# Kernel tuning notes

Hardware: AMD Instinct MI355X
Metric: run time of the kernel (lower is better)

Reference implementation:

```python
"""Two layers of a hybrid bidirectional diffusion / flow-matching trunk with the context as an un-noised prefix.

Group (i), context pass: x_prompt (BATCH, SEQ, D_MODEL) context tokens, modulated by c_ctx, read only context tokens.
Group (ii), denoising step: x_sample (DEC_BATCH, DEC_SEQ, D_MODEL) latent tokens on a grid GRID_W wide, modulated by
c (DEC_BATCH, D_MODEL). They read their own latent tokens plus the cached context tensors of PAST_LEN context tokens.

Even layers: MLA (8 heads) and bidirectional chunkwise retention (4 heads) as parallel head groups.
Odd layers: differential attention (4 heads) and bidirectional RWKV-7 time mixing (8 heads) as parallel head groups.
Every layer is followed by a gated ConvFFN. adaLN shift/scale/gate on every sub-layer.
N_EVEN = (DEPTH + 1) // 2 and N_ODD = DEPTH // 2 (both 1 here).

Cache / state inputs (leading dim DEC_BATCH):
  cache_mla_ckv   (DEC_BATCH, N_EVEN, PAST_LEN, MLA_KV_RANK)          RMS-normed compressed KV latent
  cache_mla_krope (DEC_BATCH, N_EVEN, PAST_LEN, MLA_ROPE)             decoupled rotary key (context: no rotation)
  state_ret       (DEC_BATCH, N_EVEN, 2, RET_HEADS, RET_DK, RET_DV)   final context retention state [fwd, bwd]
  cache_diff_k    (DEC_BATCH, N_ODD, PAST_LEN, DIFF_HEADS, 2, DIFF_DH) QK-normed context keys of both maps
  cache_diff_v    (DEC_BATCH, N_ODD, PAST_LEN, DIFF_HEADS, 2*DIFF_DH)  context values
  state_rwkv      (DEC_BATCH, N_ODD, 2, RWKV_HEADS, RWKV_HS, RWKV_HS)  final context RWKV-7 state [fwd, bwd], (value, key)

Returned tuple:
  (y_prompt (BATCH, SEQ, D_MODEL), y_sample (DEC_BATCH, DEC_SEQ, D_MODEL),
   new_mla_ckv (BATCH, N_EVEN, SEQ, MLA_KV_RANK), new_mla_krope (BATCH, N_EVEN, SEQ, MLA_ROPE),
   new_state_ret (BATCH, N_EVEN, 2, RET_HEADS, RET_DK, RET_DV),
   new_diff_k (BATCH, N_ODD, SEQ, DIFF_HEADS, 2, DIFF_DH), new_diff_v (BATCH, N_ODD, SEQ, DIFF_HEADS, 2*DIFF_DH),
   new_state_rwkv (BATCH, N_ODD, 2, RWKV_HEADS, RWKV_HS, RWKV_HS))
"""
import math
import numpy as np
import jax, jax.numpy as jnp
from jax import lax

D_MODEL = 1024
BATCH = 16
SEQ = 256
DEPTH = 2
DEC_BATCH = 2
DEC_SEQ = 1024
PAST_LEN = 512

GRID_W = 64
Q_BLOCK = 128
EPS = 1e-6
ROPE_BASE = 10000.0

MLA_HEADS = 8
MLA_Q_RANK = 256
MLA_KV_RANK = 128
MLA_NOPE = 64
MLA_ROPE = 32
MLA_V = 64
MLA_QK = MLA_NOPE + MLA_ROPE
RET_HEADS = 4
RET_DK = 64
RET_DV = 128
RET_CHUNK = 64
DIFF_HEADS = 4
DIFF_DH = 64
DIFF_W = DIFF_HEADS * 2 * DIFF_DH
RWKV_HEADS = 8
RWKV_HS = 64
RWKV_W = RWKV_HEADS * RWKV_HS
RWKV_W_LORA = 64
RWKV_A_LORA = 64
RWKV_G_LORA = 128
D_FF = 2816

EVEN_SIZES = (MLA_Q_RANK, MLA_KV_RANK, MLA_ROPE, RET_HEADS * RET_DK, RET_HEADS * RET_DK, RET_HEADS * RET_DV, RET_HEADS * RET_DV)
EVEN_IN = sum(EVEN_SIZES)
RWKV_SIZES = (RWKV_W, RWKV_W, RWKV_W, RWKV_W_LORA, RWKV_W_LORA, RWKV_A_LORA, RWKV_A_LORA, RWKV_G_LORA)
RWKV_IN = sum(RWKV_SIZES)
ODD_SIZES = (DIFF_W, DIFF_W, DIFF_W, RWKV_IN)
ODD_IN = sum(ODD_SIZES)


def rms_norm(x, g):
    xf = x.astype(jnp.float32)
    y = xf * lax.rsqrt(jnp.mean(jnp.square(xf), axis=-1, keepdims=True) + EPS)
    return (y * g.astype(jnp.float32)).astype(x.dtype)


def split_cols(x, sizes):
    idx = np.cumsum(sizes)[:-1].tolist()
    return jnp.split(x, idx, axis=-1)


def modulation(cond, ada_w, ada_b):
    m = (jax.nn.silu(cond) @ ada_w + ada_b)[:, None, :]
    return jnp.split(m, 6, axis=-1)


def axial_rope(row, col, rot_dim):
    n_freq = rot_dim // 4
    inv = ROPE_BASE ** (-jnp.arange(n_freq, dtype=jnp.float32) / n_freq)
    ang = jnp.concatenate([row.astype(jnp.float32)[:, None] * inv, col.astype(jnp.float32)[:, None] * inv], -1)
    return jnp.cos(ang), jnp.sin(ang)


def apply_rope(x, cos, sin):
    shape = (x.shape[1],) + (1,) * (x.ndim - 3) + (cos.shape[-1],)
    cos, sin = cos.reshape(shape), sin.reshape(shape)
    xf = x.astype(jnp.float32)
    x1, x2 = xf[..., 0::2], xf[..., 1::2]
    out = jnp.stack([x1 * cos - x2 * sin, x1 * sin + x2 * cos], -1).reshape(x.shape)
    return out.astype(x.dtype)


def rope_tail(x, cos, sin):
    r = 2 * cos.shape[-1]
    return jnp.concatenate([x[..., :-r], apply_rope(x[..., -r:], cos, sin)], -1)


def centred_neighbours(x):
    xp = jnp.pad(x, ((0, 0), (1, 1), (0, 0)))
    return 0.5 * (xp[:, :-2] + xp[:, 2:])


def dwconv3(x, w, b):
    xp = jnp.pad(x, ((0, 0), (1, 1), (0, 0)))
    return xp[:, :-2] * w[0] + x * w[1] + xp[:, 2:] * w[2] + b


def attend_blocks(q, k, v):
    b, nq, h, dq = q.shape
    nb = nq // Q_BLOCK
    scale = dq ** -0.5
    qb = jnp.moveaxis(q.reshape(b, nb, Q_BLOCK, h, dq), 1, 0)

    def one_block(qi):
        s = jnp.einsum('bqhd,bkhd->bhqk', qi, k).astype(jnp.float32) * scale
        p = jax.nn.softmax(s, axis=-1).astype(v.dtype)
        return jnp.einsum('bhqk,bkhe->bqhe', p, v)

    o = lax.map(one_block, qb)
    return jnp.moveaxis(o, 0, 1).reshape(b, nq, h, v.shape[-1])


def diff_attend_blocks(q, k, v, lam):
    b, nq, h, _, d = q.shape
    nb = nq // Q_BLOCK
    scale = d ** -0.5
    qb = jnp.moveaxis(q.reshape(b, nb, Q_BLOCK, h, 2, d), 1, 0)

    def one_block(qi):
        s = jnp.einsum('bqhcd,bkhcd->bchqk', qi, k).astype(jnp.float32) * scale
        p = jax.nn.softmax(s, axis=-1)
        w = (p[:, 0] - lam * p[:, 1]).astype(v.dtype)
        return jnp.einsum('bhqk,bkhe->bqhe', w, v)

    o = lax.map(one_block, qb)
    return jnp.moveaxis(o, 0, 1).reshape(b, nq, h, v.shape[-1])


def retention_chunks(q, k, v, log_g, s0):
    b, n, h, _ = q.shape
    dv = v.shape[-1]
    nc = n // RET_CHUNK

    def chunks(t):
        return jnp.moveaxis(t.astype(jnp.float32).reshape(b, nc, RET_CHUNK, h, t.shape[-1]), 1, 0)

    pos = jnp.arange(RET_CHUNK, dtype=jnp.float32)
    diff = pos[:, None] - pos[None, :]
    intra = jnp.where(diff >= 0, jnp.exp(log_g[:, None, None] * jnp.maximum(diff, 0.0)), 0.0)
    q_dec = jnp.exp(log_g[None, :] * (pos[:, None] + 1.0))
    k_dec = jnp.exp(log_g[None, :] * (RET_CHUNK - 1.0 - pos[:, None]))
    c_dec = jnp.exp(log_g * RET_CHUNK)

    def step(state, inp):
        qc, kc, vc = inp
        scores = jnp.einsum('bihd,bjhd->bhij', qc, kc) * intra
        o = jnp.einsum('bhij,bjhe->bihe', scores, vc) + jnp.einsum('bihd,bhde->bihe', qc * q_dec[:, :, None], state)
        state = state * c_dec[:, None, None] + jnp.einsum('bjhd,bjhe->bhde', kc * k_dec[:, :, None], vc)
        return state, o

    state, o = lax.scan(step, s0.astype(jnp.float32), (chunks(q), chunks(k), chunks(v)))
    return jnp.moveaxis(o, 0, 1).reshape(b, n, h, dv), state


def retention_bidir(q, k, v, decay_logit, s0f, s0b):
    log_g = -jax.nn.softplus(-decay_logit.astype(jnp.float32))
    o_f, s_f = retention_chunks(q, k, v, log_g[0], s0f)
    o_b, s_b = retention_chunks(q[:, ::-1], k[:, ::-1], v[:, ::-1], log_g[1], s0b)
    return o_f + o_b[:, ::-1], s_f, s_b


def rwkv7_scan(r, decay, k, v, kk, a, s0):
    def step(state, inp):
        r_t, w_t, k_t, v_t, kk_t, a_t = inp
        sa = jnp.einsum('bhvk,bhk->bhv', state, kk_t)
        state = (state * w_t[:, :, None, :] - sa[..., None] * (kk_t * a_t)[:, :, None, :]
                 + v_t[..., None] * k_t[:, :, None, :])
        return state, jnp.einsum('bhvk,bhk->bhv', state, r_t)

    xs = tuple(jnp.moveaxis(t, 1, 0) for t in (r, decay, k, v, kk, a))
    state, y = lax.scan(step, s0.astype(jnp.float32), xs)
    return jnp.moveaxis(y, 0, 1), state


def rwkv_inputs(p, mu, w0, w_up, a0, a_up, g_up, k_k, k_a):
    b, n, _ = p.shape
    p = p + (centred_neighbours(p) - p) * mu
    r, k, v, wdf, wdb, adf, adb, gd = split_cols(p, RWKV_SIZES)
    hs = (b, n, RWKV_HEADS, RWKV_HS)
    r, k, v = (t.astype(jnp.float32).reshape(hs) for t in (r, k, v))
    kk = k * k_k.reshape(RWKV_HEADS, RWKV_HS)
    kk = kk * lax.rsqrt(jnp.sum(kk * kk, axis=-1, keepdims=True) + EPS)
    g = jax.nn.sigmoid(gd) @ g_up
    dirs = []
    for d, (wd, ad) in enumerate(((wdf, adf), (wdb, adb))):
        pre = (w0[d] + jnp.tanh(wd) @ w_up[d]).astype(jnp.float32)
        decay = jnp.exp(-jnp.exp(-jax.nn.softplus(-pre) - 0.5)).reshape(hs)
        a = jax.nn.sigmoid((a0[d] + ad @ a_up[d]).astype(jnp.float32)).reshape(hs)
        k_d = k * (1.0 + (a - 1.0) * k_a.reshape(RWKV_HEADS, RWKV_HS))
        dirs.append((decay, a, k_d))
    return r, v, kk, g, dirs


def rwkv_mix(rw, s0f, s0b, r_k, gn):
    r, v, kk, g, dirs = rw
    (w_f, a_f, k_f), (w_b, a_b, k_b) = dirs
    b, n = r.shape[:2]
    y_f, s_f = rwkv7_scan(r, w_f, k_f, v, kk, a_f, s0f)
    y_b, s_b = rwkv7_scan(r[:, ::-1], w_b[:, ::-1], k_b[:, ::-1], v[:, ::-1], kk[:, ::-1], a_b[:, ::-1], s0b)
    y = rms_norm(y_f + y_b[:, ::-1], gn.reshape(RWKV_HEADS, RWKV_HS))
    bonus = (jnp.sum(r * k_f * r_k, -1, keepdims=True) + jnp.sum(r * k_b * r_k, -1, keepdims=True)) * v
    return (y + bonus).reshape(b, n, RWKV_W) * g, s_f, s_b


def mla_keys_values(ckv, krope, w_ukv, kn):
    b, n, _ = ckv.shape
    kv = (ckv @ w_ukv).reshape(b, n, MLA_HEADS, MLA_NOPE + MLA_V)
    k_nope, v = kv[..., :MLA_NOPE], kv[..., MLA_NOPE:]
    k_rope = jnp.broadcast_to(krope[:, :, None, :], (b, n, MLA_HEADS, MLA_ROPE))
    return rms_norm(jnp.concatenate([k_nope, k_rope], -1), kn), v


def even_inputs(h, pe):
    w_in, q_norm, kv_norm, w_uq, w_ukv, qn, kn = pe[:7]
    b, n, _ = h.shape
    cq, ckv, krope, rq, rk, rv, rg = split_cols(h @ w_in, EVEN_SIZES)
    q = rms_norm((rms_norm(cq, q_norm) @ w_uq).reshape(b, n, MLA_HEADS, MLA_QK), qn)
    ckv = rms_norm(ckv, kv_norm)
    k, v = mla_keys_values(ckv, krope, w_ukv, kn)
    rq = rq.reshape(b, n, RET_HEADS, RET_DK)
    rk = rk.reshape(b, n, RET_HEADS, RET_DK) * (RET_DK ** -0.5)
    rv = rv.reshape(b, n, RET_HEADS, RET_DV)
    return q, k, v, ckv, krope, rq, rk, rv, rg


def even_output(mla_o, ret_o, rg, ret_gn, dtype):
    b, n = mla_o.shape[:2]
    ret = jax.nn.silu(rg) * rms_norm(ret_o, ret_gn.reshape(RET_HEADS, RET_DV)).reshape(b, n, -1)
    return jnp.concatenate([mla_o.reshape(b, n, -1).astype(dtype), ret.astype(dtype)], -1)


def even_context(h, pe):
    q, k, v, ckv, krope, rq, rk, rv, rg = even_inputs(h, pe)
    mla_o = attend_blocks(q, k, v)
    s0 = jnp.zeros((h.shape[0], RET_HEADS, RET_DK, RET_DV), jnp.float32)
    ret_o, s_f, s_b = retention_bidir(rq, rk, rv, pe[7], s0, s0)
    out = even_output(mla_o, ret_o, rg, pe[8], h.dtype)
    return out, ckv, krope, jnp.stack([s_f, s_b], 1).astype(h.dtype)


def even_latent(h, ckv_c, krope_c, st, pe, cos, sin):
    q, k, v, _, _, rq, rk, rv, rg = even_inputs(h, pe)
    q, k = rope_tail(q, cos, sin), rope_tail(k, cos, sin)
    k_c, v_c = mla_keys_values(ckv_c, krope_c, pe[4], pe[6])
    mla_o = attend_blocks(q, jnp.concatenate([k, k_c], 1), jnp.concatenate([v, v_c], 1))
    ret_o, _, _ = retention_bidir(rq, rk, rv, pe[7], st[:, 0], st[:, 1])
    return even_output(mla_o, ret_o, rg, pe[8], h.dtype)


def odd_inputs(h, po):
    w_in, qn, kn = po[:3]
    b, n, _ = h.shape
    dq, dk, dv, p = split_cols(h @ w_in, ODD_SIZES)
    q = rms_norm(dq.reshape(b, n, DIFF_HEADS, 2, DIFF_DH), qn)
    k = rms_norm(dk.reshape(b, n, DIFF_HEADS, 2, DIFF_DH), kn)
    v = dv.reshape(b, n, DIFF_HEADS, 2 * DIFF_DH)
    rw = rwkv_inputs(p, *po[5:13])
    return q, k, v, rw


def diff_lambda(lam_vec, lam_init):
    lv = lam_vec.astype(jnp.float32)
    return jnp.exp(jnp.sum(lv[0] * lv[1])) - jnp.exp(jnp.sum(lv[2] * lv[3])) + lam_init


def odd_output(diff_o, rw_o, diff_gn, lam_init, dtype):
    b, n = diff_o.shape[:2]
    d = rms_norm(diff_o, diff_gn.reshape(DIFF_HEADS, 2 * DIFF_DH)) * (1.0 - lam_init)
    return jnp.concatenate([d.reshape(b, n, -1).astype(dtype), rw_o.astype(dtype)], -1)


def odd_context(h, po, lam_init):
    q, k, v, rw = odd_inputs(h, po)
    diff_o = diff_attend_blocks(q, k, v, diff_lambda(po[3], lam_init))
    s0 = jnp.zeros((h.shape[0], RWKV_HEADS, RWKV_HS, RWKV_HS), jnp.float32)
    rw_o, s_f, s_b = rwkv_mix(rw, s0, s0, po[13], po[14])
    out = odd_output(diff_o, rw_o, po[4], lam_init, h.dtype)
    return out, k, v, jnp.stack([s_f, s_b], 1).astype(h.dtype)


def odd_latent(h, k_c, v_c, st, po, lam_init, cos, sin):
    q, k, v, rw = odd_inputs(h, po)
    q, k = apply_rope(q, cos, sin), apply_rope(k, cos, sin)
    diff_o = diff_attend_blocks(q, jnp.concatenate([k, k_c], 1), jnp.concatenate([v, v_c], 1),
                                diff_lambda(po[3], lam_init))
    rw_o, _, _ = rwkv_mix(rw, st[:, 0], st[:, 1], po[13], po[14])
    return odd_output(diff_o, rw_o, po[4], lam_init, h.dtype)


def conv_ffn(h, up, cw, cb, down):
    u = dwconv3(h @ up, cw, cb)
    a, b = jnp.split(u, 2, axis=-1)
    return (jax.nn.silu(a) * b) @ down


def setup_inputs(seed: int = 0) -> dict:
    key = jax.random.key(seed)
    kit = iter(jax.random.split(key, 64))

    def nrm(shape, s=1.0):
        return s * jax.random.normal(next(kit), shape, jnp.float32)

    def gain(shape):
        return 1.0 + 0.02 * jax.random.normal(next(kit), shape, jnp.float32)

    ne, no = (DEPTH + 1) // 2, DEPTH // 2
    d = D_MODEL
    eps = 2.0 ** (-5.0 - jnp.arange(RET_HEADS, dtype=jnp.float32))
    ret_base = jnp.log((1.0 - eps) / eps)
    conv_centre = jnp.zeros((3, 1), jnp.float32).at[1].set(1.0)
    return {
        'x_prompt': nrm((BATCH, SEQ, d)),
        'x_sample': nrm((DEC_BATCH, DEC_SEQ, d)),
        'cache_mla_ckv': nrm((DEC_BATCH, ne, PAST_LEN, MLA_KV_RANK)),
        'cache_mla_krope': nrm((DEC_BATCH, ne, PAST_LEN, MLA_ROPE)),
        'state_ret': nrm((DEC_BATCH, ne, 2, RET_HEADS, RET_DK, RET_DV)),
        'cache_diff_k': nrm((DEC_BATCH, no, PAST_LEN, DIFF_HEADS, 2, DIFF_DH)),
        'cache_diff_v': nrm((DEC_BATCH, no, PAST_LEN, DIFF_HEADS, 2 * DIFF_DH)),
        'state_rwkv': nrm((DEC_BATCH, no, 2, RWKV_HEADS, RWKV_HS, RWKV_HS), 0.3),
        'c': nrm((DEC_BATCH, d)),
        'c_ctx': nrm((d,)),
        'ada_w': nrm((DEPTH, d, 6 * d), 0.5 * d ** -0.5),
        'ada_b': nrm((DEPTH, 6 * d), 0.01),
        'norm_mix_g': gain((DEPTH, d)),
        'norm_ffn_g': gain((DEPTH, d)),
        'w_out': nrm((DEPTH, d, d), d ** -0.5),
        'ffn_up': nrm((DEPTH, d, 2 * D_FF), d ** -0.5),
        'ffn_conv_w': conv_centre + nrm((DEPTH, 3, 2 * D_FF), 0.3),
        'ffn_conv_b': nrm((DEPTH, 2 * D_FF), 0.01),
        'ffn_down': nrm((DEPTH, D_FF, d), D_FF ** -0.5),
        'a_w_in': nrm((ne, d, EVEN_IN), d ** -0.5),
        'mla_q_norm': gain((ne, MLA_Q_RANK)),
        'mla_kv_norm': gain((ne, MLA_KV_RANK)),
        'mla_w_uq': nrm((ne, MLA_Q_RANK, MLA_HEADS * MLA_QK), MLA_Q_RANK ** -0.5),
        'mla_w_ukv': nrm((ne, MLA_KV_RANK, MLA_HEADS * (MLA_NOPE + MLA_V)), MLA_KV_RANK ** -0.5),
        'mla_qn': gain((ne, MLA_QK)),
        'mla_kn': gain((ne, MLA_QK)),
        'ret_decay': ret_base + nrm((ne, 2, RET_HEADS), 0.1),
        'ret_gn': gain((ne, RET_HEADS * RET_DV)),
        'b_w_in': nrm((no, d, ODD_IN), d ** -0.5),
        'diff_qn': gain((no, DIFF_DH)),
        'diff_kn': gain((no, DIFF_DH)),
        'diff_lam': nrm((no, 4, DIFF_DH), 0.1),
        'diff_gn': gain((no, DIFF_W)),
        'rwkv_mu': jax.random.uniform(next(kit), (no, RWKV_IN), jnp.float32),
        'rwkv_w0': -2.0 + nrm((no, 2, RWKV_W)),
        'rwkv_w_up': nrm((no, 2, RWKV_W_LORA, RWKV_W), 0.5 * RWKV_W_LORA ** -0.5),
        'rwkv_a0': nrm((no, 2, RWKV_W), 0.5),
        'rwkv_a_up': nrm((no, 2, RWKV_A_LORA, RWKV_W), RWKV_A_LORA ** -0.5),
        'rwkv_g_up': nrm((no, RWKV_G_LORA, RWKV_W), RWKV_G_LORA ** -0.5),
        'rwkv_k_k': 0.85 + nrm((no, RWKV_W), 0.05),
        'rwkv_k_a': gain((no, RWKV_W)),
        'rwkv_r_k': nrm((no, RWKV_HEADS, RWKV_HS), 0.1),
        'rwkv_gn': gain((no, RWKV_W)),
    }


def reference(x_prompt, x_sample, cache_mla_ckv, cache_mla_krope, state_ret, cache_diff_k, cache_diff_v, state_rwkv,
              c, c_ctx, ada_w, ada_b, norm_mix_g, norm_ffn_g, w_out, ffn_up, ffn_conv_w, ffn_conv_b, ffn_down,
              a_w_in, mla_q_norm, mla_kv_norm, mla_w_uq, mla_w_ukv, mla_qn, mla_kn, ret_decay, ret_gn,
              b_w_in, diff_qn, diff_kn, diff_lam, diff_gn, rwkv_mu, rwkv_w0, rwkv_w_up, rwkv_a0, rwkv_a_up,
              rwkv_g_up, rwkv_k_k, rwkv_k_a, rwkv_r_k, rwkv_gn):
    n_lat = x_sample.shape[1]
    rows = n_lat // GRID_W
    t = jnp.arange(rows * GRID_W)
    row, col = t // GRID_W, t % GRID_W
    cos_m, sin_m = axial_rope(row, col, MLA_ROPE)
    cos_d, sin_d = axial_rope(row, col, DIFF_DH)
    cond_ctx = c_ctx[None, :]
    xc, xl = x_prompt, x_sample
    new_ckv, new_krope, new_ret, new_dk, new_dv, new_rwkv = [], [], [], [], [], []
    for l in range(DEPTH):
        sh_c, sc_c, ga_c, shf_c, scf_c, gf_c = modulation(cond_ctx, ada_w[l], ada_b[l])
        sh_l, sc_l, ga_l, shf_l, scf_l, gf_l = modulation(c, ada_w[l], ada_b[l])
        hc = rms_norm(xc, norm_mix_g[l]) * (1.0 + sc_c) + sh_c
        hl = rms_norm(xl, norm_mix_g[l]) * (1.0 + sc_l) + sh_l
        j = l // 2
        if l % 2 == 0:
            pe = (a_w_in[j], mla_q_norm[j], mla_kv_norm[j], mla_w_uq[j], mla_w_ukv[j], mla_qn[j], mla_kn[j],
                  ret_decay[j], ret_gn[j])
            oc, ckv, krope, st = even_context(hc, pe)
            ol = even_latent(hl, cache_mla_ckv[:, j], cache_mla_krope[:, j], state_ret[:, j], pe, cos_m, sin_m)
            new_ckv.append(ckv)
            new_krope.append(krope)
            new_ret.append(st)
        else:
            lam_init = 0.8 - 0.6 * math.exp(-0.3 * l)
            po = (b_w_in[j], diff_qn[j], diff_kn[j], diff_lam[j], diff_gn[j], rwkv_mu[j], rwkv_w0[j], rwkv_w_up[j],
                  rwkv_a0[j], rwkv_a_up[j], rwkv_g_up[j], rwkv_k_k[j], rwkv_k_a[j], rwkv_r_k[j], rwkv_gn[j])
            oc, k_new, v_new, st = odd_context(hc, po, lam_init)
            ol = odd_latent(hl, cache_diff_k[:, j], cache_diff_v[:, j], state_rwkv[:, j], po, lam_init, cos_d, sin_d)
            new_dk.append(k_new)
            new_dv.append(v_new)
            new_rwkv.append(st)
        xc = xc + ga_c * (oc @ w_out[l])
        xl = xl + ga_l * (ol @ w_out[l])
        hc = rms_norm(xc, norm_ffn_g[l]) * (1.0 + scf_c) + shf_c
        hl = rms_norm(xl, norm_ffn_g[l]) * (1.0 + scf_l) + shf_l
        xc = xc + gf_c * conv_ffn(hc, ffn_up[l], ffn_conv_w[l], ffn_conv_b[l], ffn_down[l])
        xl = xl + gf_l * conv_ffn(hl, ffn_up[l], ffn_conv_w[l], ffn_conv_b[l], ffn_down[l])
    return (xc, xl, jnp.stack(new_ckv, 1), jnp.stack(new_krope, 1), jnp.stack(new_ret, 1),
            jnp.stack(new_dk, 1), jnp.stack(new_dv, 1), jnp.stack(new_rwkv, 1))
```

## Files before the change

kernel.hip:

```cpp
#include <hip/hip_runtime.h>
#include <cstdio>
#include <cstdint>

#define LAS __attribute__((address_space(3)))
typedef unsigned short bf16_t;
typedef short bf16x8 __attribute__((ext_vector_type(8)));
typedef short bf16x4 __attribute__((ext_vector_type(4)));
typedef float f32x4 __attribute__((ext_vector_type(4)));
typedef float f32x2 __attribute__((ext_vector_type(2)));
typedef unsigned u32x2 __attribute__((ext_vector_type(2)));
typedef unsigned u32x4 __attribute__((ext_vector_type(4)));

#define REP_MASK 0u
#define ATT_REP 0
#define SCAN_REP 0
#ifndef CHUNKED_SCAN
#define CHUNKED_SCAN 1
#endif
#ifndef ONE_LAUNCH
#define ONE_LAUNCH 1
#endif

constexpr int NTHREADS = 512;
constexpr int LDS_BYTES = 144 * 1024;
constexpr int LDS_WORK = 1024;
constexpr int DM = 1024, NCTX = 4096, NLAT = 2048, NTOK = 6144, NKROW = 7168, DFF = 2816;
constexpr float EPS = 1e-6f;

constexpr size_t al256(size_t x) { return (x + 255) & ~(size_t)255; }
constexpr size_t WS_BAR = 0;
constexpr size_t WS_MOD = WS_BAR + 16384;
constexpr size_t WS_WAIN = al256(WS_MOD + 2 * 3 * 6144 * 4);
constexpr size_t WS_WUQ = WS_WAIN + (size_t)2048 * 1024 * 2;
constexpr size_t WS_WUKV = WS_WUQ + (size_t)768 * 256 * 2;
constexpr size_t WS_WOUT = WS_WUKV + (size_t)1024 * 128 * 2;
constexpr size_t WS_WUP = WS_WOUT + (size_t)2 * 1024 * 1024 * 2;
constexpr size_t WS_WDN = WS_WUP + (size_t)2 * 5632 * 1024 * 2;
constexpr size_t WS_WBIN = WS_WDN + (size_t)2 * 1024 * 2816 * 2;
constexpr size_t WS_WWUP = WS_WBIN + (size_t)3584 * 1024 * 2;
constexpr size_t WS_WAUP = WS_WWUP + (size_t)2 * 512 * 64 * 2;
constexpr size_t WS_WGUP = WS_WAUP + (size_t)2 * 512 * 64 * 2;
constexpr size_t WS_HB = WS_WGUP + (size_t)512 * 128 * 2;
constexpr size_t WS_OB = WS_HB + (size_t)NTOK * 1024 * 2;
constexpr size_t WS_BIG = WS_OB + (size_t)NTOK * 1024 * 2;
constexpr size_t WS_P0 = WS_BIG;
constexpr size_t WS_CQN = WS_P0 + (size_t)NTOK * 2048 * 4;
constexpr size_t WS_CKVN = WS_CQN + (size_t)NTOK * 256 * 2;
constexpr size_t WS_QRAW = WS_CKVN + (size_t)NKROW * 128 * 2;
constexpr size_t WS_KVRAW = WS_QRAW + (size_t)NTOK * 768 * 4;
constexpr size_t WS_Q0 = WS_KVRAW + (size_t)NKROW * 1024 * 4;
constexpr size_t WS_K0 = WS_Q0 + (size_t)NTOK * 768 * 2;
constexpr size_t WS_VT0 = WS_K0 + (size_t)NKROW * 768 * 2;
constexpr size_t WS_KVS = WS_VT0 + (size_t)NKROW * 512 * 2;
constexpr size_t WS_L0END = WS_KVS + (size_t)384 * 2 * 8192 * 4;
constexpr size_t WS_U = WS_BIG;
constexpr size_t WS_ACT = WS_U + (size_t)NTOK * 5632 * 2;
constexpr size_t WS_FFNEND = WS_ACT + (size_t)NTOK * 2816 * 2;
constexpr size_t WS_P1 = WS_BIG;
constexpr size_t WS_DEC = WS_BIG;
constexpr size_t WS_AA = WS_DEC + (size_t)2 * NTOK * 512 * 4;
constexpr size_t WS_GG = WS_AA + (size_t)2 * NTOK * 512 * 4;
constexpr size_t WS_YY = WS_GG + (size_t)NTOK * 512 * 4;
constexpr size_t WS_QD = WS_P1 + (size_t)NTOK * 3584 * 4;
constexpr size_t WS_KD = WS_QD + (size_t)NTOK * 512 * 2;
constexpr size_t WS_VDT = WS_KD + (size_t)NKROW * 512 * 2;
constexpr size_t WS_RR = WS_VDT + (size_t)NKROW * 512 * 2;
constexpr size_t WS_KR = WS_RR + (size_t)NTOK * 512 * 4;
constexpr size_t WS_VV = WS_KR + (size_t)NTOK * 512 * 4;
constexpr size_t WS_KK = WS_VV + (size_t)NTOK * 512 * 4;
constexpr size_t WS_TW = WS_KK + (size_t)NTOK * 512 * 4;
constexpr size_t WS_AD = WS_TW + (size_t)NTOK * 128 * 2;
constexpr size_t WS_SG = WS_AD + (size_t)NTOK * 128 * 2;
constexpr size_t WS_DO = WS_SG + (size_t)NTOK * 128 * 2;
constexpr size_t WS_BON = WS_DO + (size_t)NTOK * 1024 * 2;
constexpr size_t WS_L1END = WS_BON + (size_t)2 * NTOK * 8 * 4;
constexpr size_t cmax(size_t a, size_t b) { return a > b ? a : b; }
constexpr size_t WS_END = cmax(cmax(WS_L0END, WS_FFNEND), WS_L1END);
static_assert(WS_YY + (size_t)2 * NTOK * 512 * 4 <= WS_QD, "layer-1 overlay");
static_assert(WS_END <= (size_t)256 * 1024 * 1024, "workspace exceeds 256 MiB");

constexpr size_t OUT_X = 0;
constexpr size_t OUT_CKV = (size_t)NTOK * 1024;
constexpr size_t OUT_KROPE = OUT_CKV + (size_t)NCTX * 128;
constexpr size_t OUT_SRET = OUT_KROPE + (size_t)NCTX * 32;
constexpr size_t OUT_DK = OUT_SRET + (size_t)16 * 2 * 4 * 8192;
constexpr size_t OUT_DV = OUT_DK + (size_t)NCTX * 512;
constexpr size_t OUT_SRWKV = OUT_DV + (size_t)NCTX * 512;
constexpr size_t OUT_END = OUT_SRWKV + (size_t)16 * 2 * 8 * 4096;

struct Params {
    const float* in[43];
    float* out;
    unsigned char* ws;
    int ph_lo, ph_hi;
};

struct PRef {
    const LAS unsigned* w;
    __device__ __forceinline__ unsigned long long q(int i) const {
        const unsigned lo = (unsigned)__builtin_amdgcn_readfirstlane((int)w[2 * i]), hi = (unsigned)__builtin_amdgcn_readfirstlane((int)w[2 * i + 1]);
        return ((unsigned long long)hi << 32) | lo; }
    __device__ __forceinline__ const float* in(int k) const { return (const float*)(const __attribute__((address_space(1))) float*)q(k); }
    __device__ __forceinline__ float* out() const { return (float*)(__attribute__((address_space(1))) float*)q(43); }
    __device__ __forceinline__ unsigned char* ws() const { return (unsigned char*)(__attribute__((address_space(1))) unsigned char*)q(44); }
};

typedef __bf16 hwbf16x2 __attribute__((ext_vector_type(2)));
__device__ __forceinline__ unsigned pack2(float a, float b) { const f32x2 v = (f32x2){a, b}; return __builtin_bit_cast(unsigned, __builtin_convertvector(v, hwbf16x2)); }
__device__ __forceinline__ bf16_t f2bf(float f) { return (bf16_t)(pack2(f, 0.f) & 0xffffu); }
__device__ __forceinline__ float bf2f(unsigned b) { return __uint_as_float(b << 16); }
#define RDLANE(x, l) __int_as_float(__builtin_amdgcn_readlane(__float_as_int(x), (l)))
#define DPPF(x, ctrl) __int_as_float(__builtin_amdgcn_update_dpp(0, __float_as_int(x), (ctrl), 0xF, 0xF, true))
__device__ __forceinline__ float row16_sum(float v) {
    v += DPPF(v, 0xB1); v += DPPF(v, 0x4E); v += DPPF(v, 0x141); v += DPPF(v, 0x140); return v; }
__device__ __forceinline__ float oct_sum(float v) {
    v += DPPF(v, 0xB1); v += DPPF(v, 0x4E); v += DPPF(v, 0x141); return v; }
__device__ __forceinline__ float wave_sum(float v) {
    v = row16_sum(v);
    return (RDLANE(v, 0) + RDLANE(v, 16)) + (RDLANE(v, 32) + RDLANE(v, 48));
}
__device__ __forceinline__ float half_sum(float v, int lane) {
    v = row16_sum(v);
    const float a = RDLANE(v, 0) + RDLANE(v, 16), b = RDLANE(v, 32) + RDLANE(v, 48);
    return lane < 32 ? a : b;
}
__device__ __forceinline__ float sigmoidf_(float x) { return 1.0f / (1.0f + __expf(-x)); }
__device__ __forceinline__ float siluf_(float x) { return x * sigmoidf_(x); }
__device__ __forceinline__ float tanhf_(float x) { return 1.0f - 2.0f / (__expf(2.0f * x) + 1.0f); }
__device__ __forceinline__ int cond_of(int row) { return row < NCTX ? 0 : 1 + ((row - NCTX) >> 10); }

#define XB_TMO      128
#define XB_XCNT(j)  (256  + 64 * (j))
#define XB_XSUB(j)  (1280 + 64 * (j))
#define XB_XGEN(j)  (2304 + 64 * (j))
#define XB_TOP      3328
#define XB_TOPGEN   3392
#define XCD_BAR_WORDS 3456
#define UPDONE_WORD 3520
#define XB_SPIN_CAP (1u << 20)
__device__ __forceinline__ unsigned xb_ld(unsigned* p) { return __hip_atomic_load(p, __ATOMIC_RELAXED, __HIP_MEMORY_SCOPE_AGENT); }
__device__ __forceinline__ unsigned xb_add(unsigned* p, unsigned v) { return __hip_atomic_fetch_add(p, v, __ATOMIC_RELAXED, __HIP_MEMORY_SCOPE_AGENT); }
__device__ __forceinline__ unsigned xb_xcc_id() { return (unsigned)__builtin_amdgcn_s_getreg((3 << 11) | 20) & 0xFu; }
#define XB_SPIN(cond, bar) do { unsigned _sp = 0; while (cond) { __builtin_amdgcn_s_sleep(1); \
    if ((++_sp & 255u) == 0u) { if (xb_ld(&(bar)[XB_TMO])) break; if (_sp > XB_SPIN_CAP) { atomicAdd(&(bar)[XB_TMO], 1u); break; } } } } while (0)
struct XcdBarrier { unsigned* bar; unsigned x; volatile LAS unsigned* st; };
__device__ __forceinline__ XcdBarrier xcd_barrier_post(unsigned* bar, volatile LAS unsigned* st) {
    XcdBarrier b; b.bar = bar; b.x = xb_xcc_id(); b.st = st;
    if (threadIdx.x == 0) (void)xb_add(&bar[XB_XCNT(b.x)], 1u);
    return b;
}
__device__ __forceinline__ void xcd_barrier_complete(unsigned* bar, unsigned x, unsigned& nloc, unsigned& nx) {
    const unsigned G = gridDim.x * gridDim.y * gridDim.z;
    unsigned sum, cnt, mine, sp = 0u;
    for (;;) {
        sum = 0u; cnt = 0u; mine = 0u;
#pragma unroll
        for (unsigned j = 0; j < 16; ++j) { const unsigned c = xb_ld(&bar[XB_XCNT(j)]); sum += c; cnt += (c > 0u) ? 1u : 0u; mine = (j == x) ? c : mine; }
        if (sum == G) break;
        __builtin_amdgcn_s_sleep(1);
        if ((++sp & 255u) == 0u) { if (xb_ld(&bar[XB_TMO])) break; if (sp > XB_SPIN_CAP) { atomicAdd(&bar[XB_TMO], 1u); break; } }
    }
    nloc = mine > 0u ? mine : 1u; nx = cnt > 0u ? cnt : 1u;
}
__device__ __forceinline__ void xcd_barrier(const XcdBarrier& b) {
    asm volatile("s_waitcnt vmcnt(0)" ::: "memory");
    __syncthreads();
    if (threadIdx.x == 0) {
        unsigned* bar = b.bar;
        __builtin_amdgcn_s_waitcnt(0);
        unsigned nloc = b.st[0], nx = b.st[1];
        if (nloc == 0u) { xcd_barrier_complete(bar, b.x, nloc, nx); b.st[0] = nloc; b.st[1] = nx; }
        const unsigned old = xb_add(&bar[XB_XSUB(b.x)], 1u);
        const unsigned gen = old / nloc;
        if (old + 1u == (gen + 1u) * nloc) {
            __builtin_amdgcn_fence(__ATOMIC_RELEASE, "agent");
            asm volatile("s_waitcnt vmcnt(0)" ::: "memory");
            const unsigned og = xb_add(&bar[XB_TOP], 1u);
            const unsigned tg = og / nx;
            if (og + 1u == (tg + 1u) * nx) xb_add(&bar[XB_TOPGEN], 1u);
            else XB_SPIN(xb_ld(&bar[XB_TOPGEN]) == tg, bar);
            __builtin_amdgcn_fence(__ATOMIC_ACQUIRE, "agent");
            xb_add(&bar[XB_XGEN(b.x)], 1u);
            asm volatile("s_waitcnt vmcnt(0)" ::: "memory");
        } else {
            XB_SPIN(xb_ld(&bar[XB_XGEN(b.x)]) == gen, bar);
            __builtin_amdgcn_fence(__ATOMIC_ACQUIRE, "agent");
            asm volatile("s_waitcnt vmcnt(0)" ::: "memory");
        }
    }
    __syncthreads();
}

struct Frame {
    LAS unsigned char* lds;
    int tid, lane, wave, G, bid;
};
#define FOR_UNITS(u, n, rot) for (int u = (int)((F.bid + F.G - ((rot) % F.G)) % F.G); u < (n); u += F.G)

__device__ __forceinline__ int lds_byte(int r, int c) { const int st = (r >> 4) * 2 + (c >> 5), rr = r & 15, cc = c & 31, ob = rr * 64 + cc * 2; return st * 1024 + (ob ^ (((ob >> 9) & 1) << 5)); }
__device__ __forceinline__ void stage_rc(int b, int& R, int& C) { const int st = b / 1024, sb = b % 1024, swz = sb ^ (((sb >> 9) & 1) << 5); R = (st >> 1) * 16 + swz / 64; C = (st & 1) * 32 + (swz % 64) / 2; }

struct GemmDesc { const bf16_t* A; const bf16_t* Bt; int lda, ldb, M, N, K; };

typedef unsigned u32x4v __attribute__((ext_vector_type(4)));
__device__ __forceinline__ __amdgpu_buffer_rsrc_t wt_rsrc(void* base, size_t bytes) { return __builtin_amdgcn_make_buffer_rsrc(base, 0, (int)bytes, 0x00020000); }
__device__ __forceinline__ void wt_store16(const __amdgpu_buffer_rsrc_t r, size_t byte_off, u32x4 v) { __builtin_amdgcn_raw_buffer_store_b128(v, r, (int)byte_off, 0, 16); }
struct EpiF32 { float* C; int ldc, ncols;
    __device__ __forceinline__ void operator()(int r, int c, f32x4 v, int ks = 0) const { if (c < ncols) *(f32x4*)(C + (size_t)r * ldc + c) = v; } };
struct EpiF32WT { __amdgpu_buffer_rsrc_t R; int ldc;
    __device__ __forceinline__ void operator()(int r, int c, f32x4 v, int ks = 0) const { wt_store16(R, ((size_t)r * ldc + c) * 4, __builtin_bit_cast(u32x4, v)); } };
struct EpiBf16 { bf16_t* C; int ldc, ncols;
    __device__ __forceinline__ void e8(int r, int c, f32x4 v0, f32x4 v1, int ks = 0) const { u32x4 w; w.x = pack2(v0[0], v0[1]); w.y = pack2(v0[2], v0[3]); w.z = pack2(v1[0], v1[1]); w.w = pack2(v1[2], v1[3]); *(u32x4*)(C + (size_t)r * ldc + c) = w; }
    __device__ __forceinline__ void operator()(int r, int c, f32x4 v, int ks = 0) const { if (c < ncols) { u32x2 w; w.x = pack2(v[0], v[1]); w.y = pack2(v[2], v[3]); *(u32x2*)(C + (size_t)r * ldc + c) = w; } } };
struct EpiPart { bf16_t* C; size_t kstride;
    __device__ __forceinline__ void e8(int r, int c, f32x4 v0, f32x4 v1, int ks) const { u32x4 w; w.x = pack2(v0[0], v0[1]); w.y = pack2(v0[2], v0[3]); w.z = pack2(v1[0], v1[1]); w.w = pack2(v1[2], v1[3]);
        *(u32x4*)(C + (size_t)ks * kstride + (size_t)r * 1024 + c) = w; } };
struct EpiBf16WT { __amdgpu_buffer_rsrc_t R; int ldc;
    __device__ __forceinline__ void e8(int r, int c, f32x4 v0, f32x4 v1, int ks = 0) const { u32x4 w; w.x = pack2(v0[0], v0[1]); w.y = pack2(v0[2], v0[3]); w.z = pack2(v1[0], v1[1]); w.w = pack2(v1[2], v1[3]);
        wt_store16(R, ((size_t)r * ldc + c) * 2, w); } };
struct EpiPartWT { __amdgpu_buffer_rsrc_t R; size_t kstride;
    __device__ __forceinline__ void e8(int r, int c, f32x4 v0, f32x4 v1, int ks) const { u32x4 w; w.x = pack2(v0[0], v0[1]); w.y = pack2(v0[2], v0[3]); w.z = pack2(v1[0], v1[1]); w.w = pack2(v1[2], v1[3]);
        wt_store16(R, ((size_t)ks * kstride + (size_t)r * 1024 + c) * 2, w); } };
struct EpiResid { const float* xa; const float* xb; float* xo; const float* gate;
    __device__ __forceinline__ void operator()(int r, int c, f32x4 v, int ks = 0) const {
        const float* xs = r < NCTX ? xa + (size_t)r * 1024 : xb + (size_t)(r - NCTX) * 1024;
        const f32x4 x = *(const f32x4*)(xs + c); const f32x4 g = *(const f32x4*)(gate + cond_of(r) * 6144 + c);
        *(f32x4*)(xo + (size_t)r * 1024 + c) = x + g * v; } };
struct EpiDecay { float* C; const float* w0;
    __device__ __forceinline__ void operator()(int r, int c, f32x4 v, int ks = 0) const { const f32x4 b = *(const f32x4*)(w0 + c); f32x4 o;
#pragma unroll
        for (int j = 0; j < 4; ++j) o[j] = __expf(-0.60653065971f * sigmoidf_(b[j] + v[j]));
        *(f32x4*)(C + (size_t)r * 512 + c) = o; } };
struct EpiSigm { float* C; const float* a0;
    __device__ __forceinline__ void operator()(int r, int c, f32x4 v, int ks = 0) const { const f32x4 b = *(const f32x4*)(a0 + c); f32x4 o;
#pragma unroll
        for (int j = 0; j < 4; ++j) o[j] = sigmoidf_(b[j] + v[j]);
        *(f32x4*)(C + (size_t)r * 512 + c) = o; } };

template <class Epi>
__device__ __forceinline__ void gemm_s(const Frame& F, const GemmDesc g, const Epi& E, int rot, int ufirst = -1, int ustep = 0, int ulast = 0) {
    LAS unsigned char* lds = F.lds;
    const int tid = F.tid, wid = F.wave, lane = F.lane, wr = wid >> 2, wc = wid & 3, fr = lane & 15, fq = lane >> 4;
    const int nM = g.M / 128, nN = g.N / 128, nU = nM * nN, nt = g.K / 64;
    int R0, C0, R1, C1; stage_rc(tid * 16, R0, C0); stage_rc(tid * 16 + 8192, R1, C1);
    const int aoff = lds_byte(wr * 64 + fr, fq * 8), boff = lds_byte(wc * 32 + fr, fq * 8);
    const unsigned ldsw = (unsigned)wid * 1024u;
#define GS_STAGE(buf, t) do { \
        __builtin_amdgcn_global_load_lds((const unsigned*)(Ag + (size_t)R0 * g.lda + (t) * 64 + C0), (LAS unsigned*)(lds + (buf) * 32768 + ldsw), 16, 0, 0); \
        __builtin_amdgcn_global_load_lds((const unsigned*)(Ag + (size_t)R1 * g.lda + (t) * 64 + C1), (LAS unsigned*)(lds + (buf) * 32768 + ldsw + 8192), 16, 0, 0); \
        __builtin_amdgcn_global_load_lds((const unsigned*)(Bg + (size_t)R0 * g.ldb + (t) * 64 + C0), (LAS unsigned*)(lds + (buf) * 32768 + 16384 + ldsw), 16, 0, 0); \
        __builtin_amdgcn_global_load_lds((const unsigned*)(Bg + (size_t)R1 * g.ldb + (t) * 64 + C1), (LAS unsigned*)(lds + (buf) * 32768 + 16384 + ldsw + 8192), 16, 0, 0); } while (0)
    const int u0 = ufirst >= 0 ? ufirst : (int)((F.bid + F.G - (rot % F.G)) % F.G), us = ufirst >= 0 ? ustep : F.G, ue = ufirst >= 0 ? ulast : nU;
    for (int u = u0; u < ue; u += us) {
        const int pm = u % nM, pn = u / nM;
        const bf16_t* Ag = g.A + (size_t)(pm * 128) * g.lda; const bf16_t* Bg = g.Bt + (size_t)(pn * 128) * g.ldb;
        f32x4 acc[4][2];
#pragma unroll
        for (int m = 0; m < 4; ++m)
#pragma unroll
            for (int n = 0; n < 2; ++n) acc[m][n] = (f32x4){0.f, 0.f, 0.f, 0.f};
        GS_STAGE(0, 0);
        if (nt > 1) GS_STAGE(1, 1);
        int b = 0, bn = 2;
        for (int t = 0; t < nt; ++t) {
            if (t + 2 < nt) { GS_STAGE(bn, t + 2); asm volatile("s_waitcnt vmcnt(8)" ::: "memory"); }
            else if (t + 1 < nt) asm volatile("s_waitcnt vmcnt(4)" ::: "memory");
            else asm volatile("s_waitcnt vmcnt(0)" ::: "memory");
            __builtin_amdgcn_s_barrier(); asm volatile("" ::: "memory");
            bf16x8 Af[4][2], Bf[2][2];
#pragma unroll
            for (int m = 0; m < 4; ++m)
#pragma unroll
                for (int k = 0; k < 2; ++k) Af[m][k] = *(const LAS bf16x8*)(lds + b * 32768 + aoff + m * 2048 + k * 1024);
#pragma unroll
            for (int n = 0; n < 2; ++n)
#pragma unroll
                for (int k = 0; k < 2; ++k) Bf[n][k] = *(const LAS bf16x8*)(lds + b * 32768 + 16384 + boff + n * 2048 + k * 1024);
#pragma unroll
            for (int k = 0; k < 2; ++k)
#pragma unroll
                for (int m = 0; m < 4; ++m)
#pragma unroll
                    for (int n = 0; n < 2; ++n) acc[m][n] = __builtin_amdgcn_mfma_f32_16x16x32_bf16(Bf[n][k], Af[m][k], acc[m][n], 0, 0, 0);
            asm volatile("s_waitcnt lgkmcnt(0)" ::: "memory");
            __builtin_amdgcn_s_barrier(); asm volatile("" ::: "memory");
            b = b == 2 ? 0 : b + 1; bn = bn == 2 ? 0 : bn + 1;
        }
#pragma unroll
        for (int m = 0; m < 4; ++m)
#pragma unroll
            for (int n = 0; n < 2; ++n) E(pm * 128 + wr * 64 + m * 16 + fr, pn * 128 + wc * 32 + n * 16 + 4 * fq, acc[m][n]);
    }
#undef GS_STAGE
}

constexpr int HTB = 128 * 64 * 2;
struct BigDesc { const bf16_t* A; const bf16_t* Bt; int lda, ldb, nM, nN, nKS, Ksp; };
struct BUnit { int pm, pn, ks, hm; };
__device__ __forceinline__ bool big_next(const BigDesc& g, int i, int G, int c, BUnit& u) {
    const int nNp = g.nN * g.nKS, nwg = g.nM * nNp;
    const long L = (long)i * G + c; if (L >= nwg) return false;
    int wgid = (int)L; { const int q = nwg / 8, r = nwg % 8, xcd = wgid % 8, off = wgid / 8; wgid = (xcd < r ? xcd * (q + 1) : r * (q + 1) + (xcd - r) * q) + off; }
    const int nig = 8 * nNp, gid = wgid / nig, fm = gid * 8, gsz = (g.nM - fm) < 8 ? (g.nM - fm) : 8;
    u.pm = fm + ((wgid % nig) % gsz); const int pnp = (wgid % nig) / gsz; u.pn = pnp / g.nKS; u.ks = pnp % g.nKS; u.hm = -1; return true;
}
template <bool HALFTAIL>
__device__ __forceinline__ bool big_next_h(const BigDesc& g, int i, int G, int c, BUnit& u) {
    if constexpr (!HALFTAIL) return big_next(g, i, G, c, u);
    else {
        const int nwg = g.nM * g.nN * g.nKS, nfr = nwg / G, rem = nwg - nfr * G;
        if (i < nfr || 2 * rem > G) return big_next(g, i, G, c, u);
        if (i > nfr || c >= 2 * rem) return false;
        big_next(g, nfr, G, c >> 1, u); u.hm = c & 1; return true;
    }
}
__device__ __forceinline__ bool down_merged_unit(int i, int bid, BUnit& u) {
    if (i > 0 || (bid >= 112 && bid < 120)) return false;
    u.hm = -1;
    if (bid >= 120) { const int a = bid - 120, tl = a >> 1; u.ks = a & 1; u.pm = tl >> 2; u.pn = tl & 3; }
    else { const int tl = 68 + (bid >> 2); u.ks = bid & 3; u.pm = tl >> 2; u.pn = tl & 3; }
    return true;
}
__device__ __forceinline__ int down_merged_k0(int bid, int ks) { return bid >= 120 ? ks * 1408 : (ks == 0 ? 0 : (ks == 1 ? 12 : (ks == 2 ? 22 : 34))) * 64; }
__device__ __forceinline__ int down_merged_nt(int bid, int ks) { return bid >= 120 ? 22 : ((ks & 1) ? 10 : 12); }
__device__ __forceinline__ int perm32(int rho) { const int n = rho >> 4, i = rho & 15; return 8 * (i >> 2) + 4 * n + (i & 3); }
template <bool PERM, class Epi, bool HALFTAIL = false, int UMODE = 0>
__device__ __forceinline__ void gemm_big(const Frame& F, const BigDesc g, const Epi& E) {
    LAS unsigned char* lds = F.lds;
    const int tid = F.tid, wid = F.wave, lane = F.lane, wr = wid >> 2, wc = wid & 3, fr = lane & 15, fq = lane >> 4;
    unsigned voffA[2], voffB[2];
#pragma unroll
    for (int i = 0; i < 2; ++i) { int R, C; stage_rc(tid * 16 + i * 8192, R, C); const int Rb = PERM ? ((R & ~31) + perm32(R & 31)) : R; voffA[i] = (unsigned)(R * g.lda + C) * 2u; voffB[i] = (unsigned)(Rb * g.ldb + C) * 2u; }
    const size_t kstep = (size_t)(64 * 2);
    const size_t hstepA = (size_t)128 * g.lda * 2, hstepB = (size_t)128 * g.ldb * 2;
    const unsigned ldsw = (unsigned)wid * 1024u;
    const int aoff = lds_byte(wr * 64 + fr, fq * 8), boff = lds_byte(wc * 32 + fr, fq * 8);
#define PG8_SA(b, h) (((b) * 2 + (h)) * HTB)
#define PG8_SB(b, h) ((4 + (b) * 2 + (h)) * HTB)
#define PG8_STAGE(bufoff, gbase, voff) do { _Pragma("unroll") for (int _i = 0; _i < 2; ++_i) \
        __builtin_amdgcn_global_load_lds((const unsigned*)((const char*)(gbase) + (voff)[_i]), (LAS unsigned*)(lds + (bufoff) + ldsw + _i * 8192), 16, 0, 0); } while (0)
#define PG8_LDA(dst, b, h) do { _Pragma("unroll") for (int m = 0; m < 4; ++m) _Pragma("unroll") for (int k = 0; k < 2; ++k) dst[m][k] = *(const LAS bf16x8*)(lds + PG8_SA(b, h) + aoff + m * 2048 + k * 1024); } while (0)
#define PG8_LDB(dst, b, h) do { _Pragma("unroll") for (int n = 0; n < 2; ++n) _Pragma("unroll") for (int k = 0; k < 2; ++k) dst[n][k] = *(const LAS bf16x8*)(lds + PG8_SB(b, h) + boff + n * 2048 + k * 1024); } while (0)
#define PG8_MMA(ai, bj, At, Bt) do { __builtin_amdgcn_s_setprio(1); _Pragma("unroll") for (int m = 0; m < 4; ++m) _Pragma("unroll") for (int n = 0; n < 2; ++n) _Pragma("unroll") for (int k = 0; k < 2; ++k) \
        acc[ai][bj][m][n] = __builtin_amdgcn_mfma_f32_16x16x32_bf16(Bt[n][k], At[m][k], acc[ai][bj][m][n], 0, 0, 0); __builtin_amdgcn_s_setprio(0); } while (0)
#define PG8_WAIT_V(n) asm volatile("s_waitcnt vmcnt(" #n ")" ::: "memory")
#define PG8_WAIT_L(n) asm volatile("s_waitcnt lgkmcnt(" #n ")" ::: "memory")
#define PG8_BAR __builtin_amdgcn_s_barrier()
#define PG8_SCHED __builtin_amdgcn_sched_barrier(0)
#define PG8_K0(u) (UMODE == 1 ? down_merged_k0(F.bid, (u).ks) : (u).ks * g.Ksp)
#define PG8_UA(u) ((const char*)g.A + (size_t)(u).pm * 2 * hstepA + (size_t)PG8_K0(u) * 2)
#define PG8_UB(u) ((const char*)g.Bt + (size_t)((u).pn * 2 + (HALFTAIL && (u).hm > 0 ? 1 : 0)) * hstepB + (size_t)PG8_K0(u) * 2)
#define PG8_NEXT(i, u) (UMODE == 1 ? down_merged_unit(i, F.bid, u) : big_next_h<HALFTAIL>(g, i, F.G, F.bid, u))
#define PG8_UH(u) ((HALFTAIL && (u).hm >= 0) ? (size_t)0 : hstepB)
    BUnit cur, nxt; int ui = 0;
    if (!PG8_NEXT(0, cur)) return;
    f32x4 acc[2][2][4][2];
#pragma unroll
    for (int a = 0; a < 2; ++a)
#pragma unroll
        for (int b = 0; b < 2; ++b)
#pragma unroll
            for (int m = 0; m < 4; ++m)
#pragma unroll
                for (int n = 0; n < 2; ++n) acc[a][b][m][n] = (f32x4){0.f, 0.f, 0.f, 0.f};
    bf16x8 At[4][2], B0[2][2], B1[2][2];
    const char* cA = PG8_UA(cur); const char* cB = PG8_UB(cur); size_t cH = PG8_UH(cur);
    PG8_STAGE(PG8_SB(0, 0), cB, voffB); PG8_STAGE(PG8_SB(0, 1), cB + cH, voffB); PG8_STAGE(PG8_SA(0, 0), cA, voffA); PG8_STAGE(PG8_SA(0, 1), cA + hstepA, voffA);
    if (wr == 1) PG8_BAR;
    PG8_WAIT_V(2); PG8_BAR;
    PG8_STAGE(PG8_SB(1, 0), cB + kstep, voffB); PG8_STAGE(PG8_SA(1, 0), cA + kstep, voffA); PG8_STAGE(PG8_SB(1, 1), cB + cH + kstep, voffB);
    PG8_WAIT_V(6); PG8_BAR;
    for (;;) {
        const bool has_next = PG8_NEXT(ui + 1, nxt);
        const int nt = UMODE == 1 ? down_merged_nt(F.bid, cur.ks) : g.Ksp / 64;
        const char* nA = has_next ? PG8_UA(nxt) : cA; const char* nB = has_next ? PG8_UB(nxt) : cB; const size_t nH = has_next ? PG8_UH(nxt) : cH;
        const bool full = !HALFTAIL || cur.hm < 0;
        for (int t = 0; t < nt; t += 2) {
            const bool last = (t == nt - 2);
            const char* a1 = cA + (size_t)(t + 1) * kstep;
            const char* a2 = last ? nA : cA + (size_t)(t + 2) * kstep; const char* b2 = last ? nB : cB + (size_t)(t + 2) * kstep;
            const char* a3 = a2 + kstep; const char* b3 = b2 + kstep; const size_t h2 = last ? nH : cH;
            PG8_LDB(B0, 0, 0); PG8_LDB(B1, 0, 1); PG8_SCHED; PG8_LDA(At, 0, 0); PG8_STAGE(PG8_SA(1, 1), a1 + hstepA, voffA);
            PG8_WAIT_V(8); PG8_WAIT_L(0); PG8_BAR; PG8_MMA(0, 0, At, B0); if (full) PG8_MMA(0, 1, At, B1); PG8_BAR; PG8_SCHED;
            PG8_LDA(At, 0, 1); PG8_STAGE(PG8_SB(0, 0), b2, voffB); PG8_STAGE(PG8_SB(0, 1), b2 + h2, voffB); PG8_STAGE(PG8_SA(0, 0), a2, voffA);
            PG8_WAIT_V(8); PG8_WAIT_L(0); PG8_BAR; PG8_MMA(1, 0, At, B0); if (full) PG8_MMA(1, 1, At, B1); PG8_BAR; PG8_SCHED;
            PG8_LDB(B0, 1, 0); PG8_LDB(B1, 1, 1); PG8_SCHED; PG8_LDA(At, 1, 0); PG8_STAGE(PG8_SA(0, 1), a2 + hstepA, voffA);
            PG8_WAIT_V(8); PG8_WAIT_L(0); PG8_BAR; PG8_MMA(0, 0, At, B0); if (full) PG8_MMA(0, 1, At, B1); PG8_BAR; PG8_SCHED;
            PG8_LDA(At, 1, 1); PG8_STAGE(PG8_SB(1, 0), b3, voffB); PG8_STAGE(PG8_SB(1, 1), b3 + h2, voffB); PG8_STAGE(PG8_SA(1, 0), a3, voffA);
            PG8_WAIT_V(8); PG8_WAIT_L(0); PG8_BAR; PG8_MMA(1, 0, At, B0); if (full) PG8_MMA(1, 1, At, B1); PG8_BAR; PG8_SCHED;
        }
        if (wr == 0) PG8_BAR;
        {
            const int row0 = cur.pm * 256 + wr * 64 + fr, col0 = cur.pn * 256 + (HALFTAIL && cur.hm > 0 ? 128 : 0) + wc * 32 + (PERM ? 8 : 4) * fq;
#pragma unroll
            for (int ai = 0; ai < 2; ++ai)
#pragma unroll
                for (int m = 0; m < 4; ++m)
#pragma unroll
                    for (int bj = 0; bj < 2; ++bj) {
                        if (bj == 1 && !full) continue;
                        if constexpr (PERM) E.e8(row0 + ai * 128 + m * 16, col0 + bj * 128, acc[ai][bj][m][0], acc[ai][bj][m][1], cur.ks);
                        else {
#pragma unroll
                            for (int n = 0; n < 2; ++n) E(row0 + ai * 128 + m * 16, col0 + bj * 128 + n * 16, acc[ai][bj][m][n], cur.ks);
                        }
                    }
        }
        if (!has_next) break;
#pragma unroll
        for (int a = 0; a < 2; ++a)
#pragma unroll
            for (int b = 0; b < 2; ++b)
#pragma unroll
                for (int m = 0; m < 4; ++m)
#pragma unroll
                    for (int n = 0; n < 2; ++n) acc[a][b][m][n] = (f32x4){0.f, 0.f, 0.f, 0.f};
        cur = nxt; cA = nA; cB = nB; cH = nH; ++ui;
        if (wr == 1) PG8_BAR;
    }
    PG8_WAIT_V(0);
    PG8_BAR;
#undef PG8_SA
#undef PG8_SB
#undef PG8_STAGE
#undef PG8_LDA
#undef PG8_LDB
#undef PG8_MMA
#undef PG8_WAIT_V
#undef PG8_WAIT_L
#undef PG8_BAR
#undef PG8_SCHED
#undef PG8_UA
#undef PG8_UB
#undef PG8_UH
#undef PG8_NEXT
#undef PG8_K0
}

__device__ __forceinline__ void upgate_tile(int pm, int& rowbase, int& vlo, int& vhi, bool& first, bool& last) {
    if (pm < 16) { rowbase = pm * 256; vlo = 0; vhi = 255; first = true; last = true; return; }
    const int s = (pm - 16) / 5, i = (pm - 16) % 5;
    const int start = i == 0 ? 0 : (i == 1 ? 254 : (i == 2 ? 508 : (i == 3 ? 762 : 768)));
    rowbase = NCTX + s * 1024 + start; first = i == 0; last = i == 4;
    vlo = i == 0 ? 0 : (i == 4 ? 249 : 1); vhi = i == 4 ? 255 : 254;
}
__device__ __forceinline__ void gemm_upgate(const Frame& F, const bf16_t* A, const bf16_t* Bt, const float* cw, const float* cb, bf16_t* ACT, const int mode) {
    LAS unsigned char* lds = F.lds;
    const int tid = F.tid, wid = F.wave, lane = F.lane, wr = wid >> 2, wc = wid & 3, fr = lane & 15, fq = lane >> 4;
    constexpr int K = 1024, nt = K / 64, UP = 528;
    BigDesc g{A, Bt, K, K, 26, 22, 1, K};
    unsigned voffA[2], voffB[2];
#pragma unroll
    for (int i = 0; i < 2; ++i) { int R, C; stage_rc(tid * 16 + i * 8192, R, C); voffA[i] = (unsigned)(R * K + C) * 2u; voffB[i] = voffA[i]; }
    const size_t kstep = (size_t)(64 * 2), hstep = (size_t)128 * K * 2;
    const unsigned ldsw = (unsigned)wid * 1024u;
    const int aoff = lds_byte(wr * 64 + fr, fq * 8), boff = lds_byte(wc * 32 + fr, fq * 8);
#define PG8_SA(b, h) (((b) * 2 + (h)) * HTB)
#define PG8_SB(b, h) ((4 + (b) * 2 + (h)) * HTB)
#define PG8_STAGE(bufoff, gbase, voff) do { _Pragma("unroll") for (int _i = 0; _i < 2; ++_i) \
        __builtin_amdgcn_global_load_lds((const unsigned*)((const char*)(gbase) + (voff)[_i]), (LAS unsigned*)(lds + (bufoff) + ldsw + _i * 8192), 16, 0, 0); } while (0)
#define PG8_LDA(dst, b, h) do { _Pragma("unroll") for (int m = 0; m < 4; ++m) _Pragma("unroll") for (int k = 0; k < 2; ++k) dst[m][k] = *(const LAS bf16x8*)(lds + PG8_SA(b, h) + aoff + m * 2048 + k * 1024); } while (0)
#define PG8_LDB(dst, b, h) do { _Pragma("unroll") for (int n = 0; n < 2; ++n) _Pragma("unroll") for (int k = 0; k < 2; ++k) dst[n][k] = *(const LAS bf16x8*)(lds + PG8_SB(b, h) + boff + n * 2048 + k * 1024); } while (0)
#define PG8_MMA(ai, bj, At, Bt_) do { __builtin_amdgcn_s_setprio(1); _Pragma("unroll") for (int m = 0; m < 4; ++m) _Pragma("unroll") for (int n = 0; n < 2; ++n) _Pragma("unroll") for (int k = 0; k < 2; ++k) \
        acc[ai][bj][m][n] = __builtin_amdgcn_mfma_f32_16x16x32_bf16(Bt_[n][k], At[m][k], acc[ai][bj][m][n], 0, 0, 0); __builtin_amdgcn_s_setprio(0); } while (0)
#define PG8_WAIT_V(n) asm volatile("s_waitcnt vmcnt(" #n ")" ::: "memory")
#define PG8_WAIT_L(n) asm volatile("s_waitcnt lgkmcnt(" #n ")" ::: "memory")
#define PG8_BAR __builtin_amdgcn_s_barrier()
#define PG8_SCHED __builtin_amdgcn_sched_barrier(0)
    for (int ui = 0;; ++ui) {
        BUnit cur;
        int hm = -1;
        if (mode == 0) {
            if (F.G == 256 && ui == 2) { if (F.bid >= 120 || !big_next(g, 2, F.G, F.bid >> 1, cur)) break; hm = F.bid & 1; }
            else if (!big_next(g, ui, F.G, F.bid, cur)) break;
        } else if (mode == 1) {
            if (ui >= 2) break;
            BigDesc g23 = g; g23.nM = 23;
            if (!big_next(g23, ui, 256, F.bid, cur)) { cur.pm = 23; cur.pn = ui * 256 + F.bid - 506; }
        } else {
            if (ui >= 1 || F.bid >= 120) break;
            const int j = (F.bid >> 1) + 6; cur.pm = 23 + j / 22; cur.pn = j % 22; hm = F.bid & 1;
        }
        unsigned voffBh[2];
#pragma unroll
        for (int i = 0; i < 2; ++i) { int R, C; stage_rc(tid * 16 + i * 8192, R, C); const int Rs = hm < 0 ? R : R + 64 * hm + (R >= 64 ? 64 : 0); voffBh[i] = (unsigned)(Rs * K + C) * 2u; }
        int rowbase; { int a_, b_; bool c_, d_; upgate_tile(cur.pm, rowbase, a_, b_, c_, d_); }
        f32x4 acc[2][2][4][2];
#pragma unroll
        for (int a = 0; a < 2; ++a)
#pragma unroll
            for (int b = 0; b < 2; ++b)
#pragma unroll
                for (int m = 0; m < 4; ++m)
#pragma unroll
                    for (int n = 0; n < 2; ++n) acc[a][b][m][n] = (f32x4){0.f, 0.f, 0.f, 0.f};
        bf16x8 At[4][2], B0[2][2], B1[2][2];
        const char* cA = (const char*)A + (size_t)rowbase * K * 2; const char* cB = (const char*)Bt + (size_t)cur.pn * 2 * hstep;
        PG8_STAGE(PG8_SB(0, 0), cB, voffBh); PG8_STAGE(PG8_SB(0, 1), cB + hstep, voffB); PG8_STAGE(PG8_SA(0, 0), cA, voffA); PG8_STAGE(PG8_SA(0, 1), cA + hstep, voffA);
        if (wr == 1) PG8_BAR;
        PG8_WAIT_V(2); PG8_BAR;
        PG8_STAGE(PG8_SB(1, 0), cB + kstep, voffBh); PG8_STAGE(PG8_SA(1, 0), cA + kstep, voffA); PG8_STAGE(PG8_SB(1, 1), cB + hstep + kstep, voffB);
        PG8_WAIT_V(6); PG8_BAR;
        for (int t = 0; t < nt; t += 2) {
            const bool last = (t == nt - 2);
            const char* a1 = cA + (size_t)(t + 1) * kstep;
            const char* a2 = last ? cA : cA + (size_t)(t + 2) * kstep; const char* b2 = last ? cB : cB + (size_t)(t + 2) * kstep;
            const char* a3 = a2 + kstep; const char* b3 = b2 + kstep;
            PG8_LDB(B0, 0, 0); PG8_LDB(B1, 0, 1); PG8_SCHED; PG8_LDA(At, 0, 0); PG8_STAGE(PG8_SA(1, 1), a1 + hstep, voffA);
            PG8_WAIT_V(8); PG8_WAIT_L(0); PG8_BAR; PG8_MMA(0, 0, At, B0); if (hm < 0) PG8_MMA(0, 1, At, B1); PG8_BAR; PG8_SCHED;
            PG8_LDA(At, 0, 1); PG8_STAGE(PG8_SB(0, 0), b2, voffBh); PG8_STAGE(PG8_SB(0, 1), b2 + hstep, voffB); PG8_STAGE(PG8_SA(0, 0), a2, voffA);
            PG8_WAIT_V(8); PG8_WAIT_L(0); PG8_BAR; PG8_MMA(1, 0, At, B0); if (hm < 0) PG8_MMA(1, 1, At, B1); PG8_BAR; PG8_SCHED;
            PG8_LDB(B0, 1, 0); PG8_LDB(B1, 1, 1); PG8_SCHED; PG8_LDA(At, 1, 0); PG8_STAGE(PG8_SA(0, 1), a2 + hstep, voffA);
            PG8_WAIT_V(8); PG8_WAIT_L(0); PG8_BAR; PG8_MMA(0, 0, At, B0); if (hm < 0) PG8_MMA(0, 1, At, B1); PG8_BAR; PG8_SCHED;
            PG8_LDA(At, 1, 1); PG8_STAGE(PG8_SB(1, 0), b3, voffBh); PG8_STAGE(PG8_SB(1, 1), b3 + hstep, voffB); PG8_STAGE(PG8_SA(1, 0), a3, voffA);
            PG8_WAIT_V(8); PG8_WAIT_L(0); PG8_BAR; PG8_MMA(1, 0, At, B0); if (hm < 0) PG8_MMA(1, 1, At, B1); PG8_BAR; PG8_SCHED;
        }
        if (wr == 0) PG8_BAR;
        PG8_WAIT_V(0); PG8_BAR;
        asm volatile("" ::: "memory");
#pragma unroll
        for (int ai = 0; ai < 2; ++ai)
#pragma unroll
            for (int m = 0; m < 4; ++m)
#pragma unroll
                for (int bj = 0; bj < 2; ++bj)
#pragma unroll
                    for (int n = 0; n < 2; ++n) {
                        if (bj == 1 && hm >= 0) continue;
                        const f32x4 v = acc[ai][bj][m][n]; u32x2 w; w.x = pack2(v[0], v[1]); w.y = pack2(v[2], v[3]);
                        *(LAS u32x2*)(lds + (ai * 128 + wr * 64 + m * 16 + fr) * UP + (bj * 128 + wc * 32 + n * 16 + 4 * fq) * 2) = w;
                    }
        __syncthreads();
        __builtin_amdgcn_sched_barrier(0);
        int vlo, vhi; { int rb_; bool c_, d_; upgate_tile(cur.pm, rb_, vlo, vhi, c_, d_); }
        {
            const int c = hm < 0 ? (tid & 15) * 8 : (tid & 7) * 8, r0 = hm < 0 ? (tid >> 4) * 8 : (tid >> 3) * 4, nrow = hm < 0 ? 8 : 4, boffc = hm < 0 ? 128 : 64;
            const int ca = cur.pn * 128 + (hm < 0 ? 0 : 64 * hm) + c, cbn = 2816 + ca;
            float wa[3][8], wb[3][8], ba8[8], bb8[8];
#pragma unroll
            for (int q = 0; q < 2; ++q) {
#pragma unroll
                for (int tp = 0; tp < 3; ++tp) {
                    const f32x4 x = *(const f32x4*)(cw + tp * 5632 + ca + q * 4), y = *(const f32x4*)(cw + tp * 5632 + cbn + q * 4);
#pragma unroll
                    for (int jj = 0; jj < 4; ++jj) { wa[tp][q * 4 + jj] = x[jj]; wb[tp][q * 4 + jj] = y[jj]; }
                }
                const f32x4 x = *(const f32x4*)(cb + ca + q * 4), y = *(const f32x4*)(cb + cbn + q * 4);
#pragma unroll
                for (int jj = 0; jj < 4; ++jj) { ba8[q * 4 + jj] = x[jj]; bb8[q * 4 + jj] = y[jj]; }
            }
            const bf16x8 z = (bf16x8){0, 0, 0, 0, 0, 0, 0, 0};
            bf16x8 ap, bp, ac, bc, an, bn;
            {
                const bool hp0 = r0 > 0;
                ap = hp0 ? *(const LAS bf16x8*)(lds + (r0 - 1) * UP + c * 2) : z; bp = hp0 ? *(const LAS bf16x8*)(lds + (r0 - 1) * UP + (boffc + c) * 2) : z;
                ac = *(const LAS bf16x8*)(lds + r0 * UP + c * 2); bc = *(const LAS bf16x8*)(lds + r0 * UP + (boffc + c) * 2);
            }
#pragma unroll 1
            for (int i = 0; i < nrow; ++i) {
                const int r = r0 + i;
                const bool hn = r < 255;
                an = hn ? *(const LAS bf16x8*)(lds + (r + 1) * UP + c * 2) : z; bn = hn ? *(const LAS bf16x8*)(lds + (r + 1) * UP + (boffc + c) * 2) : z;
                if (r >= vlo && r <= vhi) {
                    float ov[8];
#pragma unroll
                    for (int e = 0; e < 8; ++e) {
                        const float ua = bf2f((unsigned short)ap[e]) * wa[0][e] + bf2f((unsigned short)ac[e]) * wa[1][e] + bf2f((unsigned short)an[e]) * wa[2][e] + ba8[e];
                        const float ub = bf2f((unsigned short)bp[e]) * wb[0][e] + bf2f((unsigned short)bc[e]) * wb[1][e] + bf2f((unsigned short)bn[e]) * wb[2][e] + bb8[e];
                        ov[e] = siluf_(ua) * ub;
                    }
                    u32x4 w; w.x = pack2(ov[0], ov[1]); w.y = pack2(ov[2], ov[3]); w.z = pack2(ov[4], ov[5]); w.w = pack2(ov[6], ov[7]);
                    *(u32x4*)(ACT + (size_t)(rowbase + r) * 2816 + ca) = w;
                }
                ap = ac; bp = bc; ac = an; bc = bn;
            }
        }
        __syncthreads();
    }
#undef PG8_SA
#undef PG8_SB
#undef PG8_STAGE
#undef PG8_LDA
#undef PG8_LDB
#undef PG8_MMA
#undef PG8_WAIT_V
#undef PG8_WAIT_L
#undef PG8_BAR
#undef PG8_SCHED
}

struct CvtJob { const float* src; bf16_t* dst; int K, N, Npad, tiles, upperm; };
template <int NT>
__device__ __forceinline__ void cvt_run(const Frame& F, const CvtJob& j, int t0, int nb) {
    LAS float* tiles = (LAS float*)F.lds;
    const int tk = j.K / 64, tid = F.tid;
    const int r = tid >> 4, c4 = (tid & 15) * 4, n = tid >> 3, kq = (tid & 7) * 8;
    f32x4 v[NT][2];
#define CVT_LOAD(tb) do { _Pragma("unroll") for (int q = 0; q < NT; ++q) { const int t = (tb) + q * nb; \
        _Pragma("unroll") for (int i = 0; i < 2; ++i) { v[q][i] = (f32x4){0.f, 0.f, 0.f, 0.f}; \
            if (t < j.tiles) { const int k0 = (t % tk) * 64, n0 = (t / tk) * 64; if (n0 + c4 < j.N) v[q][i] = *(const f32x4*)(j.src + (size_t)(k0 + r + 32 * i) * j.N + n0 + c4); } } } } while (0)
    CVT_LOAD(t0);
    for (int tb = t0; tb < j.tiles; tb += NT * nb) {
#pragma unroll
        for (int q = 0; q < NT; ++q)
#pragma unroll
            for (int i = 0; i < 2; ++i) { LAS float* tp = tiles + q * (64 * 65) + (r + 32 * i) * 65 + c4; tp[0] = v[q][i][0]; tp[1] = v[q][i][1]; tp[2] = v[q][i][2]; tp[3] = v[q][i][3]; }
        __syncthreads();
        CVT_LOAD(tb + NT * nb);
#pragma unroll
        for (int q = 0; q < NT; ++q) {
            const int t = tb + q * nb;
            if (t < j.tiles) {
                const int k0 = (t % tk) * 64, n0 = (t / tk) * 64;
                const LAS float* tile = tiles + q * (64 * 65);
                u32x4 w;
                w.x = pack2(tile[(kq + 0) * 65 + n], tile[(kq + 1) * 65 + n]); w.y = pack2(tile[(kq + 2) * 65 + n], tile[(kq + 3) * 65 + n]);
                w.z = pack2(tile[(kq + 4) * 65 + n], tile[(kq + 5) * 65 + n]); w.w = pack2(tile[(kq + 6) * 65 + n], tile[(kq + 7) * 65 + n]);
                const int drow = j.upperm ? (n0 < 2816 ? (n0 >> 7) * 256 + (n0 & 127) : ((n0 - 2816) >> 7) * 256 + 128 + ((n0 - 2816) & 127)) + n : n0 + n;
                *(u32x4*)(j.dst + (size_t)drow * j.K + k0 + kq) = w;
            }
        }
        __syncthreads();
    }
#undef CVT_LOAD
}

__device__ __forceinline__ void cvt_group(const Frame& F, const PRef& p, int group, int bfirst, int nb, int rot0) {
    if (F.bid < bfirst || F.bid >= bfirst + nb) return;
    unsigned char* ws = p.ws();
    const int vb = F.bid - bfirst;
    int rot = rot0;
#define CVT(srcp, dstoff, K_, N_, Npad_) do { CvtJob jb; jb.src = (srcp); jb.dst = (bf16_t*)(ws + (dstoff)); jb.K = (K_); jb.N = (N_); jb.Npad = (Npad_); jb.tiles = ((K_) / 64) * ((Npad_) / 64); jb.upperm = ((N_) == 5632); \
        cvt_run<4>(F, jb, (vb + nb - (rot % nb)) % nb, nb); rot += jb.tiles; } while (0)
    if (group == 0) {
        CVT(p.in(19), WS_WAIN, 1024, 1952, 2048);
        CVT(p.in(22), WS_WUQ, 256, 768, 768);
        CVT(p.in(23), WS_WUKV, 128, 1024, 1024);
    } else if (group == 1) {
        CVT(p.in(14), WS_WOUT, 1024, 1024, 1024);
        CVT(p.in(15), WS_WUP, 1024, 5632, 5632);
    } else if (group == 3) {
        CVT(p.in(18), WS_WDN, 2816, 1024, 1024);
    } else {
        CVT(p.in(28), WS_WBIN, 1024, 3456, 3584);
        CVT(p.in(14) + (size_t)1024 * 1024, WS_WOUT + (size_t)1024 * 1024 * 2, 1024, 1024, 1024);
        CVT(p.in(15) + (size_t)1024 * 5632, WS_WUP + (size_t)5632 * 1024 * 2, 1024, 5632, 5632);
        CVT(p.in(18) + (size_t)2816 * 1024, WS_WDN + (size_t)1024 * 2816 * 2, 2816, 1024, 1024);
        CVT(p.in(35), WS_WWUP, 64, 512, 512);
        CVT(p.in(35) + 64 * 512, WS_WWUP + 512 * 64 * 2, 64, 512, 512);
        CVT(p.in(37), WS_WAUP, 64, 512, 512);
        CVT(p.in(37) + 64 * 512, WS_WAUP + 512 * 64 * 2, 64, 512, 512);
        CVT(p.in(38), WS_WGUP, 128, 512, 512);
    }
#undef CVT
}
__device__ __forceinline__ void phase_prep(const Frame& F, const PRef& p) {
    unsigned char* ws = p.ws();
    {
        LAS float* sc = (LAS float*)F.lds;
        LAS float* red = sc + 3 * 1024;
        for (int i = F.tid; i < 3 * 1024; i += NTHREADS) {
            const int c = i >> 10, k = i & 1023;
            const float v = c == 0 ? p.in(9)[k] : p.in(8)[(c - 1) * 1024 + k];
            sc[i] = siluf_(v);
        }
        __syncthreads();
        float* mod = (float*)(ws + WS_MOD);
        FOR_UNITS(u, 192, 0) {
            const int l = u / 96, n0 = (u % 96) * 64, col = F.tid & 63, kg = F.tid >> 6;
            const float* w = p.in(10) + (size_t)l * 1024 * 6144 + (size_t)(kg * 128) * 6144 + n0 + col;
            float a0 = 0.f, a1 = 0.f, a2 = 0.f;
#pragma unroll 8
            for (int k = 0; k < 128; ++k) { const float wv = w[(size_t)k * 6144]; const int kk = kg * 128 + k; a0 += sc[kk] * wv; a1 += sc[1024 + kk] * wv; a2 += sc[2048 + kk] * wv; }
            red[(kg * 3 + 0) * 64 + col] = a0; red[(kg * 3 + 1) * 64 + col] = a1; red[(kg * 3 + 2) * 64 + col] = a2;
            __syncthreads();
            if (F.tid < 192) {
                const int c = F.tid >> 6, cc = F.tid & 63; float s = 0.f;
#pragma unroll
                for (int q = 0; q < 8; ++q) s += red[(q * 3 + c) * 64 + cc];
                mod[(size_t)(l * 3 + c) * 6144 + n0 + cc] = s + p.in(11)[l * 6144 + n0 + cc];
            }
            __syncthreads();
        }
    }
    cvt_group(F, p, 0, 0, F.G, 192);
}

__device__ __forceinline__ void phase_norm(const Frame& F, const float* xa, const float* xb, const bf16_t* part, const float* gate, float* xout,
                                           const float* g, const float* sc, const float* sh, bf16_t* hb, bool do_norm, const int q4row = NTOK) {
    const int nw = F.G * 8;
    for (int row = F.bid * 8 + F.wave; row < NTOK; row += nw) {
        const float* x = row < NCTX ? xa + (size_t)row * 1024 : xb + (size_t)(row - NCTX) * 1024;
        const int c = cond_of(row);
        f32x4 v[4]; float ss = 0.f;
#pragma unroll
        for (int i = 0; i < 4; ++i) {
            const int col = i * 256 + F.lane * 4;
            v[i] = *(const f32x4*)(x + col);
            if (part) {
                const u32x2 q0 = *(const u32x2*)(part + (size_t)row * 1024 + col), q1 = *(const u32x2*)(part + (size_t)NTOK * 1024 + (size_t)row * 1024 + col);
                f32x4 ps = (f32x4){bf2f(q0.x & 0xffffu) + bf2f(q1.x & 0xffffu), bf2f(q0.x >> 16) + bf2f(q1.x >> 16), bf2f(q0.y & 0xffffu) + bf2f(q1.y & 0xffffu), bf2f(q0.y >> 16) + bf2f(q1.y >> 16)};
                if (row >= q4row) {
                    const u32x2 q2 = *(const u32x2*)(part + (size_t)2 * NTOK * 1024 + (size_t)row * 1024 + col), q3 = *(const u32x2*)(part + (size_t)3 * NTOK * 1024 + (size_t)row * 1024 + col);
                    ps = ps + (f32x4){bf2f(q2.x & 0xffffu) + bf2f(q3.x & 0xffffu), bf2f(q2.x >> 16) + bf2f(q3.x >> 16), bf2f(q2.y & 0xffffu) + bf2f(q3.y & 0xffffu), bf2f(q2.y >> 16) + bf2f(q3.y >> 16)};
                }
                const f32x4 gt = *(const f32x4*)(gate + c * 6144 + col);
                v[i] = v[i] + gt * ps;
                *(f32x4*)(xout + (size_t)row * 1024 + col) = v[i];
            }
            ss += v[i][0] * v[i][0] + v[i][1] * v[i][1] + v[i][2] * v[i][2] + v[i][3] * v[i][3];
        }
        if (!do_norm) continue;
        ss = wave_sum(ss);
        const float rstd = rsqrtf(ss * (1.0f / 1024.0f) + EPS);
#pragma unroll
        for (int i = 0; i < 4; ++i) {
            const int col = i * 256 + F.lane * 4;
            const f32x4 gg = *(const f32x4*)(g + col), s1 = *(const f32x4*)(sc + c * 6144 + col), s0 = *(const f32x4*)(sh + c * 6144 + col);
            f32x4 h;
#pragma unroll
            for (int j = 0; j < 4; ++j) h[j] = v[i][j] * rstd * gg[j] * (1.0f + s1[j]) + s0[j];
            u32x2 w; w.x = pack2(h[0], h[1]); w.y = pack2(h[2], h[3]);
            *(u32x2*)(hb + (size_t)row * 1024 + col) = w;
        }
    }
}

__device__ __forceinline__ void seq_of_unit384(int u, int& s, int& c, int& h, int& tok0, int& nc) {
    if (u < 256) { s = u >> 4; c = (u >> 2) & 3; h = u & 3; tok0 = s * 256 + c * 64; nc = 4; }
    else { const int v = u - 256; s = 16 + (v >> 6); c = (v >> 2) & 15; h = v & 3; tok0 = NCTX + (s - 16) * 1024 + c * 64; nc = 16; }
}
__device__ __forceinline__ void phase_l0_tok(const Frame& F, const PRef& p) {
    unsigned char* ws = p.ws();
    const float* P = (const float*)(ws + WS_P0);
    bf16_t* cqn = (bf16_t*)(ws + WS_CQN); bf16_t* ckvn = (bf16_t*)(ws + WS_CKVN);
    const int nw = F.G * 8;
    for (int row = F.bid * 8 + F.wave; row < NKROW; row += nw) {
        if (row < NTOK) {
            const float* pr = P + (size_t)row * 2048;
            const f32x4 q = *(const f32x4*)(pr + F.lane * 4);
            float ss = wave_sum(q[0] * q[0] + q[1] * q[1] + q[2] * q[2] + q[3] * q[3]);
            float rstd = rsqrtf(ss * (1.0f / 256.0f) + EPS);
            const f32x4 gq = *(const f32x4*)(p.in(20) + F.lane * 4);
            u32x2 w; w.x = pack2(q[0] * rstd * gq[0], q[1] * rstd * gq[1]); w.y = pack2(q[2] * rstd * gq[2], q[3] * rstd * gq[3]);
            *(u32x2*)(cqn + (size_t)row * 256 + F.lane * 4) = w;
            const f32x2 kv = *(const f32x2*)(pr + 256 + F.lane * 2);
            ss = wave_sum(kv[0] * kv[0] + kv[1] * kv[1]);
            rstd = rsqrtf(ss * (1.0f / 128.0f) + EPS);
            const f32x2 gk = *(const f32x2*)(p.in(21) + F.lane * 2);
            const float o0 = kv[0] * rstd * gk[0], o1 = kv[1] * rstd * gk[1];
            *(unsigned*)(ckvn + (size_t)row * 128 + F.lane * 2) = pack2(o0, o1);
            if (row < NCTX) {
                *(f32x2*)(p.out() + OUT_CKV + (size_t)row * 128 + F.lane * 2) = (f32x2){o0, o1};
                if (F.lane < 32) p.out()[OUT_KROPE + (size_t)row * 32 + F.lane] = pr[384 + F.lane];
            }
        } else {
            const int i = row - NTOK;
            const f32x2 kv = *(const f32x2*)(p.in(2) + (size_t)i * 128 + F.lane * 2);
            *(unsigned*)(ckvn + (size_t)row * 128 + F.lane * 2) = pack2(kv[0], kv[1]);
        }
    }
    {
        LAS unsigned char* L = F.lds;
        constexpr int KPI = 160, VPI = 288, O_KF = 0, O_KB = 64 * KPI, O_V = 2 * 64 * KPI;
        float* KVS = (float*)(ws + WS_KVS);
        const int tid = F.tid, w = F.wave, fr = F.lane & 15, fq = F.lane >> 4;
        FOR_UNITS(u, 384, 0) {
            int s, c, h, tok0, nc; seq_of_unit384(u, s, c, h, tok0, nc);
            const float lgf = __logf(sigmoidf_(p.in(26)[h])), lgb = __logf(sigmoidf_(p.in(26)[4 + h]));
            {
                const int row = tid >> 3, ch = tid & 7;
                const float* pr = P + (size_t)(tok0 + row) * 2048;
                const f32x4 k0 = *(const f32x4*)(pr + 672 + h * 64 + ch * 8), k1 = *(const f32x4*)(pr + 672 + h * 64 + ch * 8 + 4);
                f32x4 vv[4];
#pragma unroll
                for (int i = 0; i < 4; ++i) vv[i] = *(const f32x4*)(pr + 928 + h * 128 + ch * 16 + i * 4);
                const float df = 0.125f * __expf(lgf * (float)(63 - row)), db = 0.125f * __expf(lgb * (float)row);
                u32x4 t;
                t.x = pack2(k0[0] * df, k0[1] * df); t.y = pack2(k0[2] * df, k0[3] * df); t.z = pack2(k1[0] * df, k1[1] * df); t.w = pack2(k1[2] * df, k1[3] * df); *(LAS u32x4*)(L + O_KF + row * KPI + ch * 16) = t;
                t.x = pack2(k0[0] * db, k0[1] * db); t.y = pack2(k0[2] * db, k0[3] * db); t.z = pack2(k1[0] * db, k1[1] * db); t.w = pack2(k1[2] * db, k1[3] * db); *(LAS u32x4*)(L + O_KB + row * KPI + ch * 16) = t;
#pragma unroll
                for (int i = 0; i < 2; ++i) { t.x = pack2(vv[2 * i][0], vv[2 * i][1]); t.y = pack2(vv[2 * i][2], vv[2 * i][3]); t.z = pack2(vv[2 * i + 1][0], vv[2 * i + 1][1]); t.w = pack2(vv[2 * i + 1][2], vv[2 * i + 1][3]);
                    *(LAS u32x4*)(L + O_V + row * VPI + ch * 32 + i * 16) = t; }
            }
            __syncthreads();
            bf16x8 Bf[2];
#pragma unroll
            for (int ks = 0; ks < 2; ++ks) {
                const LAS unsigned char* vp = L + O_V + (32 * ks + 8 * fq + (fr >> 2)) * VPI + (w * 16 + 4 * (fr & 3)) * 2;
                const bf16x4 v0 = __builtin_amdgcn_ds_read_tr16_b64_v4i16((LAS bf16x4*)vp), v1 = __builtin_amdgcn_ds_read_tr16_b64_v4i16((LAS bf16x4*)(vp + 4 * VPI));
                bf16x8 x; x[0] = v0[0]; x[1] = v0[1]; x[2] = v0[2]; x[3] = v0[3]; x[4] = v1[0]; x[5] = v1[1]; x[6] = v1[2]; x[7] = v1[3]; Bf[ks] = x;
            }
            float* o = KVS + (size_t)u * 2 * 8192;
#pragma unroll
            for (int d = 0; d < 2; ++d)
#pragma unroll
                for (int et = 0; et < 4; ++et) {
                    f32x4 a = (f32x4){0.f, 0.f, 0.f, 0.f};
#pragma unroll
                    for (int ks = 0; ks < 2; ++ks) {
                        const LAS unsigned char* kp = L + (d ? O_KB : O_KF) + (32 * ks + 8 * fq + (fr >> 2)) * KPI + (et * 16 + 4 * (fr & 3)) * 2;
                        const bf16x4 v0 = __builtin_amdgcn_ds_read_tr16_b64_v4i16((LAS bf16x4*)kp), v1 = __builtin_amdgcn_ds_read_tr16_b64_v4i16((LAS bf16x4*)(kp + 4 * KPI));
                        bf16x8 x; x[0] = v0[0]; x[1] = v0[1]; x[2] = v0[2]; x[3] = v0[3]; x[4] = v1[0]; x[5] = v1[1]; x[6] = v1[2]; x[7] = v1[3];
                        a = __builtin_amdgcn_mfma_f32_16x16x32_bf16(x, Bf[ks], a, 0, 0, 0);
                    }
#pragma unroll
                    for (int r = 0; r < 4; ++r) o[d * 8192 + (et * 16 + 4 * fq + r) * 128 + w * 16 + fr] = a[r];
                }
            __syncthreads();
        }
    }
}

__device__ __forceinline__ void phase_l0_prefix(const Frame& F, const PRef& p, int rot) {
    float* KVS = (float*)(p.ws() + WS_KVS);
    FOR_UNITS(u, 576, rot) {
        const int qd = u & 3, d = (u >> 2) & 1, h = (u >> 3) & 3, s = u >> 5;
        const int nc = s < 16 ? 4 : 16;
        const int ubase = s < 16 ? s * 16 + h : 256 + (s - 16) * 64 + h;
        const float g64 = __expf(64.0f * __logf(sigmoidf_(p.in(26)[d * 4 + h])));
        const int i = qd * 2048 + F.tid * 4;
        float* base = KVS + (size_t)ubase * 16384 + d * 8192 + i;
        f32x4 kv[16];
#pragma unroll
        for (int c = 0; c < 16; ++c) if (c < nc) kv[c] = *(const f32x4*)(base + (size_t)c * 4 * 16384);
        f32x4 S = (f32x4){0.f, 0.f, 0.f, 0.f};
        if (s >= 16) S = *(const f32x4*)(p.in(4) + (size_t)(((s - 16) * 2 + d) * 4 + h) * 8192 + i);
        if (d == 0) {
#pragma unroll
            for (int c = 0; c < 16; ++c) if (c < nc) { *(f32x4*)(base + (size_t)c * 4 * 16384) = S; S = S * g64 + kv[c]; }
        } else {
#pragma unroll
            for (int c = 15; c >= 0; --c) if (c < nc) { *(f32x4*)(base + (size_t)c * 4 * 16384) = S; S = S * g64 + kv[c]; }
        }
        if (s < 16) *(f32x4*)(p.out() + OUT_SRET + (size_t)((s * 2 + d) * 4 + h) * 8192 + i) = S;
    }
}

__device__ __forceinline__ size_t vt_base(int kr, int nheads, int dv, int& nkeys, int& key) {
    if (kr < NCTX) { nkeys = 256; key = kr & 255; return (size_t)(kr >> 8) * nheads * dv * 256; }
    const int v = kr - NCTX; const int b = v / 1536; nkeys = 1536; key = v - b * 1536;
    return (size_t)16 * nheads * dv * 256 + (size_t)b * nheads * dv * 1536;
}
__device__ __forceinline__ void phase_l0_qkv(const Frame& F, const PRef& p) {
    unsigned char* ws = p.ws();
    const float* P = (const float*)(ws + WS_P0); const float* QR = (const float*)(ws + WS_QRAW); const float* KVR = (const float*)(ws + WS_KVRAW);
    bf16_t* Q = (bf16_t*)(ws + WS_Q0); bf16_t* K = (bf16_t*)(ws + WS_K0); bf16_t* VT = (bf16_t*)(ws + WS_VT0);
    const int nw = F.G * 8, lane = F.lane;
    const float qscale = 0.10206207261596577f;
    for (int row = F.bid * 8 + F.wave; row < NKROW; row += nw) {
        const bool istok = row < NTOK, lat = istok && row >= NCTX;
        float cs = 1.f, sn = 0.f;
        if (lat && lane >= 32 && lane < 48) {
            const int t = (row - NCTX) & 1023, a = lane - 32;
            const float pos = a < 8 ? (float)(t >> 6) : (float)(t & 63);
            const float inv = __powf(10000.0f, -(float)(a & 7) * 0.125f);
            const float ang = pos * inv; cs = __cosf(ang); sn = __sinf(ang);
        }
        int kr;
        if (row < NCTX) kr = row; else if (row < NTOK) { const int v = row - NCTX; kr = NCTX + (v >> 10) * 1536 + (v & 1023); }
        else { const int i = row - NTOK; kr = NCTX + (i >> 9) * 1536 + 1024 + (i & 511); }
        const float* krope = istok ? P + (size_t)row * 2048 + 384 : p.in(3) + (size_t)(row - NTOK) * 32;
        f32x2 qv[8], kv2[8]; float vv[8];
        f32x2 kro = (f32x2){0.f, 0.f};
        if (lane >= 32 && lane < 48) kro = *(const f32x2*)(krope + 2 * (lane - 32));
#pragma unroll
        for (int h = 0; h < 8; ++h) {
            qv[h] = (f32x2){0.f, 0.f};
            if (istok && lane < 48) qv[h] = *(const f32x2*)(QR + (size_t)row * 768 + h * 96 + 2 * lane);
            kv2[h] = kro;
            if (lane < 32) kv2[h] = *(const f32x2*)(KVR + (size_t)row * 1024 + h * 128 + 2 * lane);
            vv[h] = KVR[(size_t)row * 1024 + h * 128 + 64 + lane];
        }
        f32x2 gq = (f32x2){0.f, 0.f}, gk = (f32x2){0.f, 0.f};
        if (lane < 48) { gq = *(const f32x2*)(p.in(24) + 2 * lane); gk = *(const f32x2*)(p.in(25) + 2 * lane); }
#pragma unroll
        for (int h = 0; h < 8; ++h) {
            if (istok) {
                float x1 = qv[h][0], x2 = qv[h][1];
                const float rstd = rsqrtf(wave_sum(x1 * x1 + x2 * x2) * (1.0f / 96.0f) + EPS);
                if (lane < 48) {
                    x1 = x1 * rstd * gq[0]; x2 = x2 * rstd * gq[1];
                    const float y1 = x1 * cs - x2 * sn, y2 = x1 * sn + x2 * cs;
                    *(unsigned*)(Q + (size_t)row * 768 + h * 96 + 2 * lane) = pack2(y1 * qscale, y2 * qscale);
                }
            }
            {
                float x1 = kv2[h][0], x2 = kv2[h][1];
                const float rstd = rsqrtf(wave_sum(x1 * x1 + x2 * x2) * (1.0f / 96.0f) + EPS);
                if (lane < 48) {
                    x1 = x1 * rstd * gk[0]; x2 = x2 * rstd * gk[1];
                    const float y1 = x1 * cs - x2 * sn, y2 = x1 * sn + x2 * cs;
                    *(unsigned*)(K + (size_t)kr * 768 + h * 96 + 2 * lane) = pack2(y1, y2);
                }
            }
            VT[(size_t)kr * 512 + h * 64 + lane] = f2bf(vv[h]);
        }
    }
}

template <int DQK, int DV, int NC, int NQT>
struct AttnState { f32x4 O[NC][DV / 16][NQT]; float l[NC][NQT]; };

template <int DQK, int DV, int NC, int NQT>
__device__ __forceinline__ void attn_wave(const bf16_t* __restrict__ Q, const bf16_t* __restrict__ K, const bf16_t* __restrict__ Vt,
                                          int qtok0, int krow0, int nkeys, int hh0  , int lane, AttnState<DQK, DV, NC, NQT>& st) {
    constexpr int NS = DQK / 32, NE = DV / 16, RS = 8 * DQK;
// ... 234 lines not shown
                t.x = pack2(q0[0] * db, q0[1] * db); t.y = pack2(q0[2] * db, q0[3] * db); t.z = pack2(q1[0] * db, q1[1] * db); t.w = pack2(q1[2] * db, q1[3] * db); *(LAS u32x4*)(L + O_QB + so) = t;
                t.x = pack2(k0[0] * 0.125f, k0[1] * 0.125f); t.y = pack2(k0[2] * 0.125f, k0[3] * 0.125f); t.z = pack2(k1[0] * 0.125f, k1[1] * 0.125f); t.w = pack2(k1[2] * 0.125f, k1[3] * 0.125f); *(LAS u32x4*)(L + O_K + so) = t;
                const int vo = row * VPI + ch * 32;
#pragma unroll
                for (int i = 0; i < 2; ++i) {
                    t.x = pack2(vv[2 * i][0], vv[2 * i][1]); t.y = pack2(vv[2 * i][2], vv[2 * i][3]); t.z = pack2(vv[2 * i + 1][0], vv[2 * i + 1][1]); t.w = pack2(vv[2 * i + 1][2], vv[2 * i + 1][3]); *(LAS u32x4*)(L + O_V + vo + i * 16) = t;
                    t.x = pack2(sf[2 * i][0], sf[2 * i][1]); t.y = pack2(sf[2 * i][2], sf[2 * i][3]); t.z = pack2(sf[2 * i + 1][0], sf[2 * i + 1][1]); t.w = pack2(sf[2 * i + 1][2], sf[2 * i + 1][3]); *(LAS u32x4*)(L + O_SF + vo + i * 16) = t;
                    t.x = pack2(sb[2 * i][0], sb[2 * i][1]); t.y = pack2(sb[2 * i][2], sb[2 * i][3]); t.z = pack2(sb[2 * i + 1][0], sb[2 * i + 1][1]); t.w = pack2(sb[2 * i + 1][2], sb[2 * i + 1][3]); *(LAS u32x4*)(L + O_SB + vo + i * 16) = t;
                }
            }
            __syncthreads();
            {
                const int jt = w >> 1;
                bf16x8 Kf[2];
#pragma unroll
                for (int ks = 0; ks < 2; ++ks) { const int row = jt * 16 + fr; Kf[ks] = *(const LAS bf16x8*)(L + O_K + row * 128 + (((4 * ks + fq) ^ (row & 7)) << 4)); }
#pragma unroll
                for (int t2 = 0; t2 < 2; ++t2) {
                    const int it = (w & 1) * 2 + t2, irow = it * 16 + fr;
                    f32x4 d = (f32x4){0.f, 0.f, 0.f, 0.f};
#pragma unroll
                    for (int ks = 0; ks < 2; ++ks) { const bf16x8 Qf_ = *(const LAS bf16x8*)(L + O_Q + irow * 128 + (((4 * ks + fq) ^ (irow & 7)) << 4)); d = __builtin_amdgcn_mfma_f32_16x16x32_bf16(Kf[ks], Qf_, d, 0, 0, 0); }
                    float wv[4];
#pragma unroll
                    for (int r = 0; r < 4; ++r) { const int j = jt * 16 + 4 * fq + r; float dec = 0.f; if (j <= irow) dec += __expf(lgf * (float)(irow - j)); if (j >= irow) dec += __expf(lgb * (float)(j - irow)); wv[r] = d[r] * dec; }
                    u32x2 t; t.x = pack2(wv[0], wv[1]); t.y = pack2(wv[2], wv[3]);
                    *(LAS u32x2*)(L + O_W + irow * 128 + (((2 * jt + (fq >> 1)) ^ (irow & 7)) << 4) + (fq & 1) * 8) = t;
                }
            }
            __syncthreads();
            f32x4 acc[4];
#pragma unroll
            for (int it = 0; it < 4; ++it) acc[it] = (f32x4){0.f, 0.f, 0.f, 0.f};
            {
                bf16x8 Af[3][2];
#pragma unroll
                for (int a = 0; a < 3; ++a)
#pragma unroll
                    for (int ks = 0; ks < 2; ++ks) {
                        const LAS unsigned char* vp = L + (a == 0 ? O_V : (a == 1 ? O_SF : O_SB)) + (32 * ks + 8 * fq + (fr >> 2)) * VPI + (w * 16 + 4 * (fr & 3)) * 2;
                        const bf16x4 v0 = __builtin_amdgcn_ds_read_tr16_b64_v4i16((LAS bf16x4*)vp), v1 = __builtin_amdgcn_ds_read_tr16_b64_v4i16((LAS bf16x4*)(vp + 4 * VPI));
                        bf16x8 x; x[0] = v0[0]; x[1] = v0[1]; x[2] = v0[2]; x[3] = v0[3]; x[4] = v1[0]; x[5] = v1[1]; x[6] = v1[2]; x[7] = v1[3];
                        Af[a][ks] = x;
                    }
#pragma unroll
                for (int it = 0; it < 4; ++it) {
                    const int irow = it * 16 + fr;
#pragma unroll
                    for (int ks = 0; ks < 2; ++ks) {
                        const int so = irow * 128 + (((4 * ks + fq) ^ (irow & 7)) << 4);
                        const bf16x8 bw = *(const LAS bf16x8*)(L + O_W + so), bqf = *(const LAS bf16x8*)(L + O_QF + so), bqb = *(const LAS bf16x8*)(L + O_QB + so);
                        acc[it] = __builtin_amdgcn_mfma_f32_16x16x32_bf16(Af[0][ks], bw, acc[it], 0, 0, 0);
                        acc[it] = __builtin_amdgcn_mfma_f32_16x16x32_bf16(Af[1][ks], bqf, acc[it], 0, 0, 0);
                        acc[it] = __builtin_amdgcn_mfma_f32_16x16x32_bf16(Af[2][ks], bqb, acc[it], 0, 0, 0);
                    }
                }
            }
            LAS float* red = (LAS float*)(L + O_RED);
#pragma unroll
            for (int it = 0; it < 4; ++it) {
                float ss = acc[it][0] * acc[it][0] + acc[it][1] * acc[it][1] + acc[it][2] * acc[it][2] + acc[it][3] * acc[it][3];
                ss += __shfl_xor(ss, 16); ss += __shfl_xor(ss, 32);
                if (fq == 0) red[w * 64 + it * 16 + fr] = ss;
            }
            __syncthreads();
            {
                const f32x4 gn = *(const f32x4*)(p.in(27) + h * 128 + w * 16 + 4 * fq);
#pragma unroll
                for (int it = 0; it < 4; ++it) {
                    const int i = it * 16 + fr, tok = tok0 + i;
                    float ss = 0.f;
#pragma unroll
                    for (int q = 0; q < 8; ++q) ss += red[q * 64 + i];
                    const float rstd = rsqrtf(ss * (1.0f / 128.0f) + EPS);
                    const f32x4 rg = *(const f32x4*)(P + (size_t)tok * 2048 + 1440 + h * 128 + w * 16 + 4 * fq);
                    u32x2 t; t.x = pack2(siluf_(rg[0]) * acc[it][0] * rstd * gn[0], siluf_(rg[1]) * acc[it][1] * rstd * gn[1]);
                    t.y = pack2(siluf_(rg[2]) * acc[it][2] * rstd * gn[2], siluf_(rg[3]) * acc[it][3] * rstd * gn[3]);
                    *(u32x2*)(OB + (size_t)tok * 1024 + 512 + h * 128 + w * 16 + 4 * fq) = t;
                }
            }
            __syncthreads();
        }
    }
}

__device__ __forceinline__ void phase_gate(const Frame& F, const PRef& p, int l) {
    const bf16_t* U = (const bf16_t*)(p.ws() + WS_U); bf16_t* ACT = (bf16_t*)(p.ws() + WS_ACT);
    const float* cw = p.in(16) + (size_t)l * 3 * 5632; const float* cb = p.in(17) + (size_t)l * 5632;
    const int gt = F.bid * NTHREADS + F.tid, ngt = F.G * NTHREADS;
    const int cg = gt % 352, tslot = gt / 352, nslot = ngt / 352;
    if (tslot >= nslot) return;
    const int c0 = cg * 8;
    float w0[2][8], w1[2][8], w2[2][8], bb[2][8];
#pragma unroll
    for (int half = 0; half < 2; ++half) {
        const int col = c0 + half * 2816;
#pragma unroll
        for (int q = 0; q < 2; ++q) {
            const f32x4 a = *(const f32x4*)(cw + col + q * 4), b = *(const f32x4*)(cw + 5632 + col + q * 4), c = *(const f32x4*)(cw + 2 * 5632 + col + q * 4), d = *(const f32x4*)(cb + col + q * 4);
#pragma unroll
            for (int j = 0; j < 4; ++j) { w0[half][q * 4 + j] = a[j]; w1[half][q * 4 + j] = b[j]; w2[half][q * 4 + j] = c[j]; bb[half][q * 4 + j] = d[j]; }
        }
    }
    bf16x8 cx[2][3], nx[2][3];
#define GATE_LOAD(dst, tok_) do { const int t_ = (tok_) < NCTX ? ((tok_) & 255) : (((tok_) - NCTX) & 1023), n_ = (tok_) < NCTX ? 256 : 1024; \
        const bf16x8 z_ = (bf16x8){0, 0, 0, 0, 0, 0, 0, 0}; \
        _Pragma("unroll") for (int half = 0; half < 2; ++half) { const bf16_t* up_ = U + (size_t)(tok_) * 5632 + c0 + half * 2816; \
            dst[half][1] = *(const bf16x8*)up_; dst[half][0] = t_ > 0 ? *(const bf16x8*)(up_ - 5632) : z_; dst[half][2] = t_ < n_ - 1 ? *(const bf16x8*)(up_ + 5632) : z_; } } while (0)
    if (tslot < NTOK) GATE_LOAD(cx, tslot);
    for (int tok = tslot; tok < NTOK; tok += nslot) {
        if (tok + nslot < NTOK) GATE_LOAD(nx, tok + nslot);
        float u2[2][8];
#pragma unroll
        for (int half = 0; half < 2; ++half)
#pragma unroll
            for (int j = 0; j < 8; ++j)
                u2[half][j] = bf2f((unsigned short)cx[half][0][j]) * w0[half][j] + bf2f((unsigned short)cx[half][1][j]) * w1[half][j] + bf2f((unsigned short)cx[half][2][j]) * w2[half][j] + bb[half][j];
        u32x4 w;
        w.x = pack2(siluf_(u2[0][0]) * u2[1][0], siluf_(u2[0][1]) * u2[1][1]); w.y = pack2(siluf_(u2[0][2]) * u2[1][2], siluf_(u2[0][3]) * u2[1][3]);
        w.z = pack2(siluf_(u2[0][4]) * u2[1][4], siluf_(u2[0][5]) * u2[1][5]); w.w = pack2(siluf_(u2[0][6]) * u2[1][6], siluf_(u2[0][7]) * u2[1][7]);
        *(u32x4*)(ACT + (size_t)tok * 2816 + c0) = w;
#pragma unroll
        for (int half = 0; half < 2; ++half)
#pragma unroll
            for (int q = 0; q < 3; ++q) cx[half][q] = nx[half][q];
    }
#undef GATE_LOAD
}

__device__ __forceinline__ void phase_l1_tok(const Frame& F, const PRef& p) {
    unsigned char* ws = p.ws();
    const float* P = (const float*)(ws + WS_P1);
    bf16_t* QD = (bf16_t*)(ws + WS_QD); bf16_t* KD = (bf16_t*)(ws + WS_KD); bf16_t* VDT = (bf16_t*)(ws + WS_VDT);
    float* RR = (float*)(ws + WS_RR); float* KR = (float*)(ws + WS_KR); float* VV = (float*)(ws + WS_VV); float* KK = (float*)(ws + WS_KK);
    bf16_t* TW = (bf16_t*)(ws + WS_TW); bf16_t* AD = (bf16_t*)(ws + WS_AD); bf16_t* SG = (bf16_t*)(ws + WS_SG);
    const int nw = F.G * 8, lane = F.lane;
    const float* mu = p.in(33);
    for (int row = F.bid * 8 + F.wave; row < NKROW; row += nw) {
        const bool istok = row < NTOK, lat = istok && row >= NCTX;
        int kr;
        if (row < NCTX) kr = row; else if (row < NTOK) { const int v = row - NCTX; kr = NCTX + (v >> 10) * 1536 + (v & 1023); }
        else { const int i = row - NTOK; kr = NCTX + (i >> 9) * 1536 + 1024 + (i & 511); }
        if (!istok) {
            const int i = row - NTOK;
#pragma unroll
            for (int j = 0; j < 8; ++j) {
                const int col = j * 64 + lane;
                KD[(size_t)kr * 512 + col] = f2bf(p.in(5)[(size_t)i * 512 + col]);
                VDT[(size_t)kr * 512 + col] = f2bf(p.in(6)[(size_t)i * 512 + col]);
            }
            continue;
        }
        const float* pr = P + (size_t)row * 3584;
        float cs = 1.f, sn = 0.f;
        if (lat) {
            const int t = (row - NCTX) & 1023, a = lane & 31;
            const float pos = a < 16 ? (float)(t >> 6) : (float)(t & 63);
            const float inv = __powf(10000.0f, -(float)(a & 15) * 0.0625f);
            const float ang = pos * inv; cs = __cosf(ang); sn = __sinf(ang);
        }
        {
            const int pi = lane & 31;
            f32x2 qv[4], kv[4];
#pragma unroll
            for (int pass = 0; pass < 4; ++pass) { const int vec = pass * 2 + (lane >> 5); qv[pass] = *(const f32x2*)(pr + vec * 64 + 2 * pi); kv[pass] = *(const f32x2*)(pr + 512 + vec * 64 + 2 * pi); }
            const f32x2 gq = *(const f32x2*)(p.in(29) + 2 * pi), gk = *(const f32x2*)(p.in(30) + 2 * pi);
#pragma unroll
            for (int pass = 0; pass < 4; ++pass) {
                const int vec = pass * 2 + (lane >> 5);
                {
                    const f32x2 v = qv[pass];
                    const float rstd = rsqrtf(half_sum(v[0] * v[0] + v[1] * v[1], lane) * (1.0f / 64.0f) + EPS);
                    const float x1 = v[0] * rstd * gq[0], x2 = v[1] * rstd * gq[1];
                    *(unsigned*)(QD + (size_t)row * 512 + vec * 64 + 2 * pi) = pack2((x1 * cs - x2 * sn) * 0.125f, (x1 * sn + x2 * cs) * 0.125f);
                }
                {
                    const f32x2 v = kv[pass];
                    const float rstd = rsqrtf(half_sum(v[0] * v[0] + v[1] * v[1], lane) * (1.0f / 64.0f) + EPS);
                    const float x1 = v[0] * rstd * gk[0], x2 = v[1] * rstd * gk[1];
                    if (row < NCTX) *(f32x2*)(p.out() + OUT_DK + (size_t)row * 512 + vec * 64 + 2 * pi) = (f32x2){x1, x2};
                    *(unsigned*)(KD + (size_t)kr * 512 + vec * 64 + 2 * pi) = pack2(x1 * cs - x2 * sn, x1 * sn + x2 * cs);
                }
            }
        }
#pragma unroll
        for (int j = 0; j < 8; ++j) {
            const int col = j * 64 + lane; const float v = pr[1024 + col];
            if (row < NCTX) p.out()[OUT_DV + (size_t)row * 512 + col] = v;
            VDT[(size_t)kr * 512 + col] = f2bf(v);
        }
        const int t = row < NCTX ? (row & 255) : ((row - NCTX) & 1023), n = row < NCTX ? 256 : 1024;
        const bool hp = t > 0, hn = t < n - 1;
        const float* pp = pr + 1536;
        const float* pn = pp + 3584; const float* pv = pp - 3584;
#define SHIFT4(col) ({ const f32x4 _c = *(const f32x4*)(pp + (col)); const f32x4 _p = hp ? *(const f32x4*)(pv + (col)) : (f32x4){0.f, 0.f, 0.f, 0.f}; \
            const f32x4 _n = hn ? *(const f32x4*)(pn + (col)) : (f32x4){0.f, 0.f, 0.f, 0.f}; const f32x4 _m = *(const f32x4*)(mu + (col)); _c + (0.5f * (_p + _n) - _c) * _m; })
        {
            const size_t o = (size_t)row * 512 + lane * 8;
            const f32x4 r0 = SHIFT4(lane * 8), r1 = SHIFT4(lane * 8 + 4);
            *(f32x4*)(RR + o) = r0; *(f32x4*)(RR + o + 4) = r1;
            const f32x4 k0 = SHIFT4(512 + lane * 8), k1 = SHIFT4(512 + lane * 8 + 4);
            *(f32x4*)(KR + o) = k0; *(f32x4*)(KR + o + 4) = k1;
            const f32x4 v0 = SHIFT4(1024 + lane * 8), v1 = SHIFT4(1024 + lane * 8 + 4);
            *(f32x4*)(VV + o) = v0; *(f32x4*)(VV + o + 4) = v1;
            const f32x4 kk0 = k0 * *(const f32x4*)(p.in(39) + lane * 8), kk1 = k1 * *(const f32x4*)(p.in(39) + lane * 8 + 4);
            float ss = (kk0[0] * kk0[0] + kk0[1] * kk0[1]) + (kk0[2] * kk0[2] + kk0[3] * kk0[3]) + (kk1[0] * kk1[0] + kk1[1] * kk1[1]) + (kk1[2] * kk1[2] + kk1[3] * kk1[3]);
            ss = oct_sum(ss);
            const float rn = rsqrtf(ss + EPS);
            *(f32x4*)(KK + o) = kk0 * rn; *(f32x4*)(KK + o + 4) = kk1 * rn;
        }
        {
            const f32x4 a = SHIFT4(1536 + lane * 4);
            u32x2 w;
            if (lane < 32) { w.x = pack2(tanhf_(a[0]), tanhf_(a[1])); w.y = pack2(tanhf_(a[2]), tanhf_(a[3])); *(u32x2*)(TW + (size_t)row * 128 + lane * 4) = w; }
            else { w.x = pack2(a[0], a[1]); w.y = pack2(a[2], a[3]); *(u32x2*)(AD + (size_t)row * 128 + (lane - 32) * 4) = w; }
            if (lane < 32) { const f32x4 g = SHIFT4(1792 + lane * 4); w.x = pack2(sigmoidf_(g[0]), sigmoidf_(g[1])); w.y = pack2(sigmoidf_(g[2]), sigmoidf_(g[3])); *(u32x2*)(SG + (size_t)row * 128 + lane * 4) = w; }
        }
#define SHIFTED(col) 0
#undef SHIFTED
    }
}

constexpr int SC_T = 16;
constexpr int SC_BUF = 2 * SC_T * 6 * 64;
__device__ __forceinline__ void phase_l1_mix(const Frame& F, const PRef& p) {
    unsigned char* ws = p.ws();
    const bf16_t* Q = (const bf16_t*)(ws + WS_QD); const bf16_t* K = (const bf16_t*)(ws + WS_KD); const bf16_t* VT = (const bf16_t*)(ws + WS_VDT);
    AttnOutBf16 ao{(bf16_t*)(ws + WS_DO), 1024};
    float gq = 0.f, gk = 0.f;
    for (int i = 0; i < 64; ++i) { gq = fmaxf(gq, fabsf(p.in(29)[i])); gk = fmaxf(gk, fabsf(p.in(30)[i])); }
    const float shift = 8.0f * gq * gk;
    for (int slot = 0; slot * F.G < 512; ++slot) { const int u = F.G == 256 ? attn_unit_xcd(F.bid, slot) : F.bid + slot * F.G; if (u < 512) attn_block<64, 128, 4>(F, Q, K, VT, ao, u, shift); }
}

__device__ __forceinline__ float dpp_xor1(float x) { return __int_as_float(__builtin_amdgcn_update_dpp(0, __float_as_int(x), 0xB1, 0xF, 0xF, true)); }
__device__ __forceinline__ float dpp_xor2(float x) { return __int_as_float(__builtin_amdgcn_update_dpp(0, __float_as_int(x), 0x4E, 0xF, 0xF, true)); }
#define VFMA(d, a, b, c) asm("v_fma_f32 %0, %1, %2, %3" : "=v"(d) : "v"(a), "v"(b), "v"(c))
#define VFMAN(d, a, b, c) asm("v_fma_f32 %0, -%1, %2, %3" : "=v"(d) : "v"(a), "v"(b), "v"(c))
#define VMUL(d, a, b) asm("v_mul_f32 %0, %1, %2" : "=v"(d) : "v"(a), "v"(b))
#define VADD(d, a, b) asm("v_add_f32 %0, %1, %2" : "=v"(d) : "v"(a), "v"(b))
#define QUAD_SUM_ASM(x) asm("s_nop 1\n\tv_add_f32_dpp %0, %0, %0 quad_perm:[1,0,3,2] row_mask:0xf bank_mask:0xf bound_ctrl:1\n\ts_nop 1\n\t" \
    "v_add_f32_dpp %0, %0, %0 quad_perm:[2,3,0,1] row_mask:0xf bank_mask:0xf bound_ctrl:1" : "+v"(x))
#define ROW16_SUM_ASM(x) asm("s_nop 1\n\tv_add_f32_dpp %0, %0, %0 quad_perm:[1,0,3,2] row_mask:0xf bank_mask:0xf bound_ctrl:1\n\ts_nop 1\n\t" \
    "v_add_f32_dpp %0, %0, %0 quad_perm:[2,3,0,1] row_mask:0xf bank_mask:0xf bound_ctrl:1\n\ts_nop 1\n\t" \
    "v_add_f32_dpp %0, %0, %0 row_half_mirror row_mask:0xf bank_mask:0xf bound_ctrl:1\n\ts_nop 1\n\t" \
    "v_add_f32_dpp %0, %0, %0 row_mirror row_mask:0xf bank_mask:0xf bound_ctrl:1" : "+v"(x))
constexpr int SREC = 400;
template <int KPL> struct ScanVecs { f32x4 w[KPL / 4], kka[KPL / 4], kd[KPL / 4], kk[KPL / 4], r[KPL / 4]; float v, c1, c2; };
template <int KPL>
__device__ __forceinline__ void scan_load(ScanVecs<KPL>& x, const LAS float* v6, int koff, int row) {
#pragma unroll
    for (int q = 0; q < KPL / 4; ++q) {
        x.w[q] = *(const LAS f32x4*)(v6 + 0 * 64 + koff + q * 4); x.kka[q] = *(const LAS f32x4*)(v6 + 1 * 64 + koff + q * 4); x.kd[q] = *(const LAS f32x4*)(v6 + 2 * 64 + koff + q * 4);
        x.kk[q] = *(const LAS f32x4*)(v6 + 3 * 64 + koff + q * 4); x.r[q] = *(const LAS f32x4*)(v6 + 4 * 64 + koff + q * 4);
    }
    x.v = v6[5 * 64 + row]; x.c1 = v6[384]; x.c2 = v6[385];
}
template <int MODE>
__device__ __forceinline__ void scan_unit(const Frame& F, const PRef& p, int unit) {
    constexpr int T = 32, NSTEPS = MODE == 0 ? 1024 : 256, BUF = T * SREC, NCHUNK = NSTEPS / T;
    constexpr int KPL = MODE == 0 ? 4 : 16, NQ = KPL / 4;
    unsigned char* ws = p.ws();
    const float* RR = (const float*)(ws + WS_RR); const float* KR = (const float*)(ws + WS_KR); const float* VV = (const float*)(ws + WS_VV); const float* KK = (const float*)(ws + WS_KK);
    const float* DEC = (const float*)(ws + WS_DEC); const float* AA = (const float*)(ws + WS_AA);
    float* YY = (float*)(ws + WS_YY);
    const float* k_a = p.in(40);
    LAS float* sb = (LAS float*)F.lds;
    const int lane = F.lane;
    const bool loader = F.wave >= 4;
    const bool compute = F.wave < 4;
    const int cid = MODE == 0 ? (unit >> 2) : unit;
    const int cb = cid >> 4, chh = (cid >> 1) & 7, cd = cid & 1;
    const int cbase = MODE == 0 ? NCTX + cb * 1024 : cb * 256;
    if (loader) {
        const int lt = F.tid - 256;
        f32x4 pa[2][6], pb[2][6];
        const f32x4 ka4 = *(const f32x4*)(k_a + chh * 64 + (lt & 15) * 4), rk4 = *(const f32x4*)(p.in(41) + chh * 64 + (lt & 15) * 4);
        float* BON = (float*)(ws + WS_BON) + (size_t)cd * NTOK * 8 + chh;
        const bool wbon = MODE == 1 || (unit & 3) == 0;
#define SC_LOAD(pre, chunk) do { _Pragma("unroll") for (int it = 0; it < 2; ++it) { const int item = it * 256 + lt; const int stp = item >> 4, k = (item & 15) * 4; \
            const int j_ = (chunk) * T + stp; const int tok = cbase + (cd ? NSTEPS - 1 - j_ : j_); const size_t o_ = (size_t)tok * 512 + chh * 64 + k; \
            pre[it][0] = *(const f32x4*)(DEC + (size_t)cd * NTOK * 512 + o_); pre[it][1] = *(const f32x4*)(AA + (size_t)cd * NTOK * 512 + o_); pre[it][2] = *(const f32x4*)(KR + o_); \
            pre[it][3] = *(const f32x4*)(KK + o_); pre[it][4] = *(const f32x4*)(RR + o_); pre[it][5] = *(const f32x4*)(VV + o_); } } while (0)
#define SC_WRITE(pre, buf, chunk) do { _Pragma("unroll") for (int it = 0; it < 2; ++it) { const int item = it * 256 + lt; const int stp = item >> 4, k = (item & 15) * 4; \
            const f32x4 a_ = pre[it][1], kk_ = pre[it][3], r_ = pre[it][4], w_ = pre[it][0]; LAS float* d_ = sb + (buf) * BUF + stp * SREC + k; \
            const f32x4 bb_ = kk_ * a_, kd_ = pre[it][2] * (1.0f + (a_ - 1.0f) * ka4); \
            *(LAS f32x4*)(d_) = w_; *(LAS f32x4*)(d_ + 64) = bb_; *(LAS f32x4*)(d_ + 128) = kd_; *(LAS f32x4*)(d_ + 192) = kk_; \
            *(LAS f32x4*)(d_ + 256) = w_ * r_; *(LAS f32x4*)(d_ + 320) = pre[it][5]; \
            const f32x4 p1_ = bb_ * r_, p2_ = kd_ * r_; const float c1_ = row16_sum((p1_[0] + p1_[1]) + (p1_[2] + p1_[3])), c2_ = row16_sum((p2_[0] + p2_[1]) + (p2_[2] + p2_[3])); \
            const f32x4 p3_ = p2_ * rk4; const float c3_ = row16_sum((p3_[0] + p3_[1]) + (p3_[2] + p3_[3])); \
            if ((lt & 15) == 0) { LAS float* e_ = sb + (buf) * BUF + stp * SREC + 384; e_[0] = c1_; e_[1] = c2_; \
                if (wbon) { const int j2_ = (chunk) * T + stp; BON[(size_t)(cbase + (cd ? NSTEPS - 1 - j2_ : j2_)) * 8] = c3_; } } } } while (0)
        SC_LOAD(pa, 0); SC_LOAD(pb, 1); SC_WRITE(pa, 0, 0); SC_LOAD(pa, 2);
        __syncthreads();
        for (int cnk = 0; cnk < NCHUNK; cnk += 2) {
            if (cnk + 1 < NCHUNK) { SC_WRITE(pb, (cnk + 1) & 1, cnk + 1); if (cnk + 3 < NCHUNK) SC_LOAD(pb, cnk + 3); }
            __syncthreads();
            if (cnk + 2 < NCHUNK) { SC_WRITE(pa, (cnk + 2) & 1, cnk + 2); if (cnk + 4 < NCHUNK) SC_LOAD(pa, cnk + 4); }
            __syncthreads();
        }
#undef SC_LOAD
#undef SC_WRITE
    } else if (compute) {
        const int row = MODE == 0 ? (unit & 3) * 16 + F.wave * 4 + (lane >> 4) : F.wave * 16 + (lane >> 2);
        const int kq = MODE == 0 ? (lane & 15) : (lane & 3), koff = kq * KPL;
        f32x4 S[NQ];
        if (MODE == 0) {
            const float* s0 = p.in(7) + (size_t)(((cb * 2 + cd) * 8 + chh) * 64 + row) * 64 + koff;
#pragma unroll
            for (int q = 0; q < NQ; ++q) S[q] = *(const f32x4*)(s0 + q * 4);
        } else {
#pragma unroll
            for (int q = 0; q < NQ; ++q) S[q] = (f32x4){0.f, 0.f, 0.f, 0.f};
        }
        __syncthreads();
        float* yp = YY + (size_t)cd * NTOK * 512 + chh * 64 + row;
        for (int cnk = 0; cnk < NCHUNK; ++cnk) {
            const LAS float* bufp = sb + (cnk & 1) * BUF;
            ScanVecs<KPL> cur, nxt;
            scan_load<KPL>(cur, bufp, koff, row);
#pragma unroll 2
            for (int stp = 0; stp < T; ++stp) {
                scan_load<KPL>(nxt, bufp + (stp + 1 < T ? stp + 1 : stp) * SREC, koff, row);
                const int j_ = cnk * T + stp; const int tok = cbase + (cd ? NSTEPS - 1 - j_ : j_);
                f32x4 a4 = S[0] * cur.kk[0], y4 = S[0] * cur.r[0];
#pragma unroll
                for (int q = 1; q < NQ; ++q) { a4 = a4 + S[q] * cur.kk[q]; y4 = y4 + S[q] * cur.r[q]; }
                float sa = (a4[0] + a4[1]) + (a4[2] + a4[3]), ys = (y4[0] + y4[1]) + (y4[2] + y4[3]);
                if (MODE == 0) {
                    sa += DPPF(sa, 0xB1); ys += DPPF(ys, 0xB1); sa += DPPF(sa, 0x4E); ys += DPPF(ys, 0x4E);
                    sa += DPPF(sa, 0x141); ys += DPPF(ys, 0x141); sa += DPPF(sa, 0x140); ys += DPPF(ys, 0x140);
                } else { sa += DPPF(sa, 0xB1); ys += DPPF(ys, 0xB1); sa += DPPF(sa, 0x4E); ys += DPPF(ys, 0x4E); }
                const float vr = cur.v;
#pragma unroll
                for (int q = 0; q < NQ; ++q) S[q] = S[q] * cur.w[q] + (vr * cur.kd[q] - sa * cur.kka[q]);
                if (kq == 0) yp[(size_t)tok * 512] = ys - sa * cur.c1 + vr * cur.c2;
                cur = nxt;
            }
            __syncthreads();
        }
        if (MODE == 1) {
            float* so = p.out() + OUT_SRWKV + (size_t)(((cb * 2 + cd) * 8 + chh) * 64 + row) * 64 + koff;
#pragma unroll
            for (int q = 0; q < NQ; ++q) *(f32x4*)(so + q * 4) = S[q];
        }
    } else {
        __syncthreads();
        for (int cnk = 0; cnk < NCHUNK; ++cnk) __syncthreads();
    }
}
constexpr int CI_AP = 0, CI_RH = 2304, CI_BT = 4608, CI_KT = 7168, CI_MP = 9728, CI_PP = 10368, CI_GL = 11520, CI_VT = 11776, CI_SZ = 14336;
constexpr int CS_AH = 0, CS_BH = 2304, CS_KH = 4608, CS_SZ = 6912;
constexpr int CS_NM = CS_BH, CS_TM = CS_BH + 1024, CS_MM = CS_BH + 2048;
constexpr int CIMG0 = 0, CSCR0 = 8 * CI_SZ;
static_assert(CSCR0 + 4 * CS_SZ <= LDS_BYTES - LDS_WORK, "chunked scan LDS");
constexpr size_t WS_GIMG2 = WS_WUP;
constexpr size_t WS_GIMG = WS_HB;
static_assert((size_t)32 * 12 * 4 * CI_SZ <= (size_t)2 * NTOK * 1024 * 2, "hand-off images do not fit HB + OB");
constexpr int SCAN_FLAG_WORD = 3584;
template <int MODE, int ROLE>
__device__ __forceinline__ void scanc_unit(const Frame& F, const PRef& p, int cid, int hid = 0) {
    constexpr int NSTEPS = MODE == 0 ? 1024 : 256, NCH = NSTEPS / 16, NG = NCH / 4;
    unsigned char* ws = p.ws();
    const float* RR = (const float*)(ws + WS_RR); const float* KR = (const float*)(ws + WS_KR); const float* VV = (const float*)(ws + WS_VV); const float* KK = (const float*)(ws + WS_KK);
    const float* DEC = (const float*)(ws + WS_DEC); const float* AA = (const float*)(ws + WS_AA);
    float* YY = (float*)(ws + WS_YY);
    LAS unsigned char* L = F.lds;
    const int lane = F.lane, fr = lane & 15, g = lane >> 4, w = F.wave;
    const int cb = cid >> 4, chh = (cid >> 1) & 7, cd = cid & 1;
    const int cbase = MODE == 0 ? NCTX + cb * 1024 : cb * 256;
#define TOK_OF(step) (cbase + (cd ? NSTEPS - 1 - (step) : (step)))
    unsigned* hflag = (unsigned*)(ws + WS_BAR) + SCAN_FLAG_WORD + cid * 16;
    unsigned char* gimg = ws + WS_GIMG + (size_t)cid * 12 * 4 * CI_SZ;
    unsigned char* gimg2 = ws + WS_GIMG2 + (size_t)cid * 4 * 4 * CI_SZ;
    const __amdgpu_buffer_rsrc_t grs = wt_rsrc(gimg, (size_t)12 * 4 * CI_SZ), grs2 = wt_rsrc(gimg2, (size_t)4 * 4 * CI_SZ);
    if (w >= 4 || ROLE == 2) {
        if (ROLE == 2 && w < 4) {
            for (int grp = hid; grp < NG; grp += 3) {
                __syncthreads();
                for (int i = F.tid; i < 4 * CI_SZ / 16; i += NTHREADS) wt_store16(grp < 12 ? grs : grs2, (size_t)(grp < 12 ? grp : grp - 12) * 4 * CI_SZ + (size_t)i * 16, *(const LAS u32x4*)(L + CIMG0 + (size_t)i * 16));
                asm volatile("s_waitcnt vmcnt(0)" ::: "memory");
                __syncthreads();
                if (F.tid == 0) __hip_atomic_store(hflag + grp, 1u, __ATOMIC_RELAXED, __HIP_MEMORY_SCOPE_AGENT);
                __syncthreads();
            }
            return;
        }
        const int j = w - 4, k = lane;
        if constexpr (ROLE == 1) {
            u32x4 pf[CI_SZ / 16 / 64];
            unsigned known = 0u;
#define RUN_FETCH(grp_) do { const int g_ = (grp_); \
                if (!((known >> g_) & 1u)) { unsigned sp = 0; for (;;) { const unsigned fl = lane < 16 ? __hip_atomic_load(hflag + lane, __ATOMIC_RELAXED, __HIP_MEMORY_SCOPE_AGENT) : 0u; \
                    known = (unsigned)__builtin_amdgcn_ballot_w64(fl != 0u) & 0xffffu; if (((known >> g_) & 1u) || ++sp > (1u << 22)) break; __builtin_amdgcn_s_sleep(2); } } \
                asm volatile("" ::: "memory"); \
                _Pragma("unroll") for (int i = 0; i < CI_SZ / 16 / 64; ++i)        \
                    pf[i] = __builtin_bit_cast(u32x4, __builtin_amdgcn_raw_buffer_load_b128(g_ < 12 ? grs : grs2, (int)(((size_t)(g_ < 12 ? g_ : g_ - 12) * 4 + j) * CI_SZ + (size_t)(i * 64 + lane) * 16), 0, 16)); } while (0)
            RUN_FETCH(0);
            for (int grp = 0; grp < NG; ++grp) {
                LAS unsigned char* IM = L + CIMG0 + ((grp & 1) * 4 + j) * CI_SZ;
#pragma unroll
                for (int i = 0; i < CI_SZ / 16 / 64; ++i) *(LAS u32x4*)(IM + (size_t)(i * 64 + lane) * 16) = pf[i];
                if (grp + 1 < NG) RUN_FETCH(grp + 1);
                __syncthreads();
            }
            __syncthreads();
#undef RUN_FETCH
            return;
        }
        LAS unsigned char* SC = L + CSCR0 + j * CS_SZ;
        const float ka = p.in(40)[chh * 64 + k];
        const size_t colo = (size_t)chh * 64 + k;
        const float* decp = DEC + (size_t)cd * NTOK * 512; const float* aap = AA + (size_t)cd * NTOK * 512;
        float rw[16], rkk[16], ra[16], rkr[16], rr[16], rv[16];
#define PREP_LOAD(chunk) do { _Pragma("unroll") for (int t = 0; t < 16; ++t) { const size_t o_ = (size_t)TOK_OF((chunk) * 16 + t) * 512 + colo; \
            rw[t] = decp[o_]; rkk[t] = KK[o_]; ra[t] = aap[o_]; rkr[t] = KR[o_]; rr[t] = RR[o_]; rv[t] = VV[o_]; } } while (0)
        PREP_LOAD(ROLE == 2 ? hid * 4 + j : j);
        for (int grp = (ROLE == 2 ? hid : 0); grp < NG; grp += (ROLE == 2 ? 3 : 1)) {
            LAS unsigned char* IM = L + CIMG0 + ((ROLE == 2 ? 0 : (grp & 1) * 4) + j) * CI_SZ;
            float ah[16]; float G = 1.0f;
#pragma unroll
            for (int t2 = 0; t2 < 8; ++t2) {
                float bh2[2], kh2[2];
#pragma unroll
                for (int u = 0; u < 2; ++u) {
                    const int t = 2 * t2 + u;
                    const float bb = rkk[t] * ra[t], kd = rkr[t] * (1.0f + (ra[t] - 1.0f) * ka);
                    ah[t] = -rkk[t] * G;
                    G *= rw[t];
                    const float inv = __builtin_amdgcn_rcpf(G);
                    const float bh = bb * inv, kh = kd * inv, rh = rr[t] * G;
                    bh2[u] = bh; kh2[u] = kh;
                    *(LAS bf16_t*)(SC + CS_AH + t * 144 + k * 2) = f2bf(ah[t]);
                    *(LAS bf16_t*)(SC + CS_BH + t * 144 + k * 2) = f2bf(bh);
                    *(LAS bf16_t*)(SC + CS_KH + t * 144 + k * 2) = f2bf(kh);
                    *(LAS bf16_t*)(IM + CI_RH + t * 144 + k * 2) = f2bf(rh);
                }
                *(LAS unsigned*)(IM + CI_BT + k * 40 + t2 * 4) = pack2(bh2[0], bh2[1]);
                *(LAS unsigned*)(IM + CI_KT + k * 40 + t2 * 4) = pack2(kh2[0], kh2[1]);
                *(LAS unsigned*)(IM + CI_VT + k * 40 + t2 * 4) = pack2(rv[2 * t2], rv[2 * t2 + 1]);
            }
            *(LAS float*)(IM + CI_GL + k * 4) = G;
            { const int ng_ = grp + (ROLE == 0 ? 1 : 3); if (ng_ < NG) PREP_LOAD(ng_ * 4 + j); }
            f32x4 dN = (f32x4){0.f, 0.f, 0.f, 0.f}, dM = dN, dPb = dN, dPk = dN;
#pragma unroll
            for (int s = 0; s < 2; ++s) {
                const int fo = fr * 144 + (4 * s + g) * 16;
                const bf16x8 fa = *(const LAS bf16x8*)(SC + CS_AH + fo), fb = *(const LAS bf16x8*)(SC + CS_BH + fo), fk = *(const LAS bf16x8*)(SC + CS_KH + fo), frh = *(const LAS bf16x8*)(IM + CI_RH + fo);
                dN = __builtin_amdgcn_mfma_f32_16x16x32_bf16(fa, fb, dN, 0, 0, 0); dM = __builtin_amdgcn_mfma_f32_16x16x32_bf16(fa, fk, dM, 0, 0, 0);
                dPb = __builtin_amdgcn_mfma_f32_16x16x32_bf16(frh, fb, dPb, 0, 0, 0); dPk = __builtin_amdgcn_mfma_f32_16x16x32_bf16(frh, fk, dPk, 0, 0, 0);
            }
#pragma unroll
            for (int r = 0; r < 4; ++r) {
                const int t = 4 * g + r;
                *(LAS float*)(SC + CS_MM + (t * 16 + fr) * 4) = fr < t ? dM[r] : 0.f;
                *(LAS bf16_t*)(IM + CI_PP + t * 72 + fr * 2) = f2bf(fr <= t ? dPb[r] : 0.f);
                *(LAS bf16_t*)(IM + CI_PP + t * 72 + (16 + fr) * 2) = f2bf(fr <= t ? dPk[r] : 0.f);
            }
            float Tc[16];
            Tc[0] = fr == 0 ? 1.0f : 0.f;
#pragma unroll
            for (int i = 1; i < 16; ++i) {
                float s0_ = fr == i ? 1.0f : 0.f, s1_ = 0.f;
#pragma unroll
                for (int jj = 0; jj < i; ++jj) {
                    const float nij = RDLANE(dN[i & 3], jj + 16 * (i >> 2));
                    if (jj & 1) s1_ += nij * Tc[jj]; else s0_ += nij * Tc[jj];
                }
                Tc[i] = s0_ + s1_;
            }
            if (g == 0) {
#pragma unroll
                for (int i = 0; i < 16; ++i) *(LAS float*)(SC + CS_TM + (i * 16 + fr) * 4) = Tc[i];
            }
#pragma unroll
            for (int i = 0; i < 16; ++i) {
                float s0_ = 0.f, s1_ = 0.f;
#pragma unroll
                for (int jj = 0; jj <= i; ++jj) { const float tij = RDLANE(Tc[i], jj); if (jj & 1) s1_ += tij * ah[jj]; else s0_ += tij * ah[jj]; }
                *(LAS bf16_t*)(IM + CI_AP + i * 144 + k * 2) = f2bf(s0_ + s1_);
            }
            {
                const int i = lane >> 2, j4 = (lane & 3) * 4;
                f32x4 macc = (f32x4){0.f, 0.f, 0.f, 0.f};
#pragma unroll
                for (int t = 0; t < 16; ++t) macc += *(const LAS f32x4*)(SC + CS_MM + (t * 16 + j4) * 4) * *(const LAS float*)(SC + CS_TM + (i * 16 + t) * 4);
                u32x2 pk; pk.x = pack2(macc[0], macc[1]); pk.y = pack2(macc[2], macc[3]);
                *(LAS u32x2*)(IM + CI_MP + i * 40 + j4 * 2) = pk;
            }
            if (ROLE == 2) {
                __syncthreads();
                for (int i = F.tid; i < 4 * CI_SZ / 16; i += NTHREADS) wt_store16(grp < 12 ? grs : grs2, (size_t)(grp < 12 ? grp : grp - 12) * 4 * CI_SZ + (size_t)i * 16, *(const LAS u32x4*)(L + CIMG0 + (size_t)i * 16));
                asm volatile("s_waitcnt vmcnt(0)" ::: "memory");
                __syncthreads();
                __syncthreads();
                continue;
            }
            __syncthreads();
        }
        if (ROLE == 2) return;
        __syncthreads();
#undef PREP_LOAD
    } else {
        f32x4 S[4];
        if (MODE == 0) {
            const float* s0 = p.in(7) + (size_t)(((cb * 2 + cd) * 8 + chh) * 64 + 16 * w + fr) * 64;
#pragma unroll
            for (int kt = 0; kt < 4; ++kt) S[kt] = *(const f32x4*)(s0 + 16 * kt + 4 * g);
        } else {
#pragma unroll
            for (int kt = 0; kt < 4; ++kt) S[kt] = (f32x4){0.f, 0.f, 0.f, 0.f};
        }
        float* yp = YY + (size_t)cd * NTOK * 512 + chh * 64 + 16 * w + fr;
        __syncthreads();
        for (int grp = 0; grp < NG; ++grp) {
#pragma unroll 2
            for (int c4 = 0; c4 < 4; ++c4) {
                const LAS unsigned char* IM = L + CIMG0 + ((grp & 1) * 4 + c4) * CI_SZ;
                u32x2 oa[2][2], orh[2][2], obt[4], okt[4]; f32x4 ogl[4];
#pragma unroll
                for (int s = 0; s < 2; ++s) {
                    oa[s][0] = *(const LAS u32x2*)(IM + CI_AP + fr * 144 + (32 * s + 4 * g) * 2); oa[s][1] = *(const LAS u32x2*)(IM + CI_AP + fr * 144 + (32 * s + 16 + 4 * g) * 2);
                    orh[s][0] = *(const LAS u32x2*)(IM + CI_RH + fr * 144 + (32 * s + 4 * g) * 2); orh[s][1] = *(const LAS u32x2*)(IM + CI_RH + fr * 144 + (32 * s + 16 + 4 * g) * 2);
                }
                const u32x2 vq = *(const LAS u32x2*)(IM + CI_VT + (16 * w + fr) * 40 + g * 8);
                const u32x2 m0 = *(const LAS u32x2*)(IM + CI_MP + fr * 40 + g * 8);
                const u32x2 p0 = *(const LAS u32x2*)(IM + CI_PP + fr * 72 + g * 8), p1 = *(const LAS u32x2*)(IM + CI_PP + fr * 72 + 32 + g * 8);
#pragma unroll
                for (int kt = 0; kt < 4; ++kt) {
                    obt[kt] = *(const LAS u32x2*)(IM + CI_BT + (16 * kt + fr) * 40 + g * 8); okt[kt] = *(const LAS u32x2*)(IM + CI_KT + (16 * kt + fr) * 40 + g * 8);
                    ogl[kt] = *(const LAS f32x4*)(IM + CI_GL + (16 * kt + 4 * g) * 4);
                }
                bf16x8 Sp[2];
#pragma unroll
                for (int s = 0; s < 2; ++s) { u32x4 pk; pk.x = pack2(S[2 * s][0], S[2 * s][1]); pk.y = pack2(S[2 * s][2], S[2 * s][3]); pk.z = pack2(S[2 * s + 1][0], S[2 * s + 1][1]); pk.w = pack2(S[2 * s + 1][2], S[2 * s + 1][3]); Sp[s] = __builtin_bit_cast(bf16x8, pk); }
                f32x4 U = (f32x4){0.f, 0.f, 0.f, 0.f}, Y = U;
#pragma unroll
                for (int s = 0; s < 2; ++s) {
                    U = __builtin_amdgcn_mfma_f32_16x16x32_bf16(__builtin_bit_cast(bf16x8, (u32x4){oa[s][0].x, oa[s][0].y, oa[s][1].x, oa[s][1].y}), Sp[s], U, 0, 0, 0);
                    Y = __builtin_amdgcn_mfma_f32_16x16x32_bf16(__builtin_bit_cast(bf16x8, (u32x4){orh[s][0].x, orh[s][0].y, orh[s][1].x, orh[s][1].y}), Sp[s], Y, 0, 0, 0);
                }
                U = __builtin_amdgcn_mfma_f32_16x16x32_bf16(__builtin_bit_cast(bf16x8, (u32x4){m0.x, m0.y, 0u, 0u}), __builtin_bit_cast(bf16x8, (u32x4){vq.x, vq.y, vq.x, vq.y}), U, 0, 0, 0);
                u32x4 uvk; uvk.x = pack2(U[0], U[1]); uvk.y = pack2(U[2], U[3]); uvk.z = vq.x; uvk.w = vq.y;
                const bf16x8 UV = __builtin_bit_cast(bf16x8, uvk);
#pragma unroll
                for (int kt = 0; kt < 4; ++kt) {
                    const f32x4 acc = __builtin_amdgcn_mfma_f32_16x16x32_bf16(__builtin_bit_cast(bf16x8, (u32x4){obt[kt].x, obt[kt].y, okt[kt].x, okt[kt].y}), UV, S[kt], 0, 0, 0);
                    S[kt] = acc * ogl[kt];
                }
                Y = __builtin_amdgcn_mfma_f32_16x16x32_bf16(__builtin_bit_cast(bf16x8, (u32x4){p0.x, p0.y, p1.x, p1.y}), UV, Y, 0, 0, 0);
                const int step0 = (grp * 4 + c4) * 16 + 4 * g;
#pragma unroll
                for (int r = 0; r < 4; ++r) yp[(size_t)TOK_OF(step0 + r) * 512] = Y[r];
            }
            __syncthreads();
        }
        if (MODE == 1) {
            float* so = p.out() + OUT_SRWKV + (size_t)(((cb * 2 + cd) * 8 + chh) * 64 + 16 * w + fr) * 64;
#pragma unroll
            for (int kt = 0; kt < 4; ++kt) *(f32x4*)(so + 16 * kt + 4 * g) = S[kt];
        }
    }
#undef TOK_OF
}
__device__ __forceinline__ void phase_l1_scanc(const Frame& F, const PRef& p) {
    if (F.G > 128) {
        if (F.bid < 32) scanc_unit<0, 1>(F, p, F.bid);
        else if (F.bid < 128) scanc_unit<0, 2>(F, p, (F.bid - 32) & 31, (F.bid - 32) >> 5);
        else for (int u = F.bid - 128; u < 256; u += F.G - 128) scanc_unit<1, 0>(F, p, u);
    } else { FOR_UNITS(u, 288, 0) { if (u < 32) scanc_unit<0, 0>(F, p, u); else scanc_unit<1, 0>(F, p, u - 32); } }
}
__device__ __forceinline__ void phase_l1_scan(const Frame& F, const PRef& p) {
    const int half = F.G / 2;
    if (F.bid < half) {
        for (int u = F.bid; u < 128; u += half) { const int xcd = u & 7, idx = u >> 3; scan_unit<0>(F, p, (((idx >> 2) * 8 + xcd) << 2) | (idx & 3)); }
    } else {
        for (int u = F.bid - half; u < 256; u += F.G - half) scan_unit<1>(F, p, u);
    }
}

__device__ __forceinline__ void phase_l1_comb(const Frame& F, const PRef& p) {
    unsigned char* ws = p.ws();
    const float* RR = (const float*)(ws + WS_RR); const float* KR = (const float*)(ws + WS_KR); const float* VV = (const float*)(ws + WS_VV);
    const float* AA = (const float*)(ws + WS_AA); const float* GG = (const float*)(ws + WS_GG); const float* YY = (const float*)(ws + WS_YY);
    bf16_t* OB = (bf16_t*)(ws + WS_OB);
    const int nw = F.G * 8, lane = F.lane;
    const bf16_t* DO = (const bf16_t*)(ws + WS_DO);
    const float lam_init = 0.8f - 0.6f * 0.74081822068171788f;
    const float lam = __expf(wave_sum(p.in(31)[lane] * p.in(31)[64 + lane])) - __expf(wave_sum(p.in(31)[128 + lane] * p.in(31)[192 + lane])) + lam_init;
    for (int row = F.bid * 8 + F.wave; row < NTOK; row += nw) {
#pragma unroll
        for (int h = 0; h < 4; ++h) {
            const unsigned a = *(const unsigned*)(DO + (size_t)row * 1024 + (2 * h) * 128 + 2 * lane), b = *(const unsigned*)(DO + (size_t)row * 1024 + (2 * h + 1) * 128 + 2 * lane);
            const float d0 = bf2f(a & 0xffffu) - lam * bf2f(b & 0xffffu), d1 = bf2f(a >> 16) - lam * bf2f(b >> 16);
            const float rstd = rsqrtf(wave_sum(d0 * d0 + d1 * d1) * (1.0f / 128.0f) + EPS) * (1.0f - lam_init);
            const f32x2 gn = *(const f32x2*)(p.in(32) + h * 128 + 2 * lane);
            *(unsigned*)(OB + (size_t)row * 1024 + h * 128 + 2 * lane) = pack2(d0 * rstd * gn[0], d1 * rstd * gn[1]);
        }
        const size_t o = (size_t)row * 512 + lane * 8;
        const f32x4 yf0 = *(const f32x4*)(YY + o), yf1 = *(const f32x4*)(YY + o + 4), yb0 = *(const f32x4*)(YY + (size_t)NTOK * 512 + o), yb1 = *(const f32x4*)(YY + (size_t)NTOK * 512 + o + 4);
        const f32x4 v0 = *(const f32x4*)(VV + o), v1 = *(const f32x4*)(VV + o + 4), g0 = *(const f32x4*)(GG + o), g1 = *(const f32x4*)(GG + o + 4);
        const f32x4 n0 = *(const f32x4*)(p.in(42) + lane * 8), n1 = *(const f32x4*)(p.in(42) + lane * 8 + 4);
        const float* BON = (const float*)(ws + WS_BON);
#if CHUNKED_SCAN
        float bs = 0.f;
        {
            const f32x4 r0 = *(const f32x4*)(RR + o), r1 = *(const f32x4*)(RR + o + 4), k0 = *(const f32x4*)(KR + o), k1 = *(const f32x4*)(KR + o + 4);
            const f32x4 af0 = *(const f32x4*)(AA + o), af1 = *(const f32x4*)(AA + o + 4), ab0 = *(const f32x4*)(AA + (size_t)NTOK * 512 + o), ab1 = *(const f32x4*)(AA + (size_t)NTOK * 512 + o + 4);
            const f32x4 ka0 = *(const f32x4*)(p.in(40) + lane * 8), ka1 = *(const f32x4*)(p.in(40) + lane * 8 + 4), rk0 = *(const f32x4*)(p.in(41) + lane * 8), rk1 = *(const f32x4*)(p.in(41) + lane * 8 + 4);
            const f32x4 t0 = r0 * rk0 * k0 * (2.0f + (af0 + ab0 - 2.0f) * ka0), t1 = r1 * rk1 * k1 * (2.0f + (af1 + ab1 - 2.0f) * ka1);
            bs = oct_sum((t0[0] + t0[1]) + (t0[2] + t0[3]) + (t1[0] + t1[1]) + (t1[2] + t1[3]));
        }
#else
        const float bs = BON[(size_t)row * 8 + (lane >> 3)] + BON[(size_t)NTOK * 8 + (size_t)row * 8 + (lane >> 3)];
#endif
        const f32x4 y0 = yf0 + yb0, y1 = yf1 + yb1;
        float ss = (y0[0] * y0[0] + y0[1] * y0[1]) + (y0[2] * y0[2] + y0[3] * y0[3]) + (y1[0] * y1[0] + y1[1] * y1[1]) + (y1[2] * y1[2] + y1[3] * y1[3]);
        ss = oct_sum(ss);
        const float rstd = rsqrtf(ss * (1.0f / 64.0f) + EPS);
        const f32x4 o0 = (y0 * rstd * n0 + bs * v0) * g0, o1 = (y1 * rstd * n1 + bs * v1) * g1;
        u32x4 w; w.x = pack2(o0[0], o0[1]); w.y = pack2(o0[2], o0[3]); w.z = pack2(o1[0], o1[1]); w.w = pack2(o1[2], o1[3]);
        *(u32x4*)(OB + (size_t)row * 1024 + 512 + lane * 8) = w;
    }
}

constexpr int NPHASE = 26;
#ifndef PH_ONLY
#define PH_ONLY -1
#endif
#if ONE_LAUNCH
#define SEAM() xcd_barrier(bar)
#else
#define SEAM() do {} while (0)
#endif
#define IN(k) (lo <= (k) && (k) < hi && (PH_ONLY < 0 || (k) == PH_ONLY))
#define END(k) do { if (IN((k) + 1)) SEAM(); } while (0)
#ifndef REP_MASK
#define REP_MASK 0u
#endif
#define REPS(k) for (int rep_ = 0; rep_ < 1 + (int)(((unsigned)REP_MASK >> (k)) & 1u); ++rep_, __syncthreads())

constexpr size_t WS_PARTA = WS_BIG;
constexpr size_t WS_PARTD = WS_U;
static_assert(WS_PARTD + (size_t)2 * NTOK * 1024 * 4 <= WS_ACT, "down-projection slabs overlap ACT");
template <int l>
__device__ __forceinline__ void layer_phases(const Frame& F, const PRef& p, const int lo, const int hi, const XcdBarrier bar) {
    constexpr int pb = 1 + l * 12;
    if (IN(pb + 0)) { REPS(pb + 0) {
        unsigned char* ws = p.ws(); const float* ml = (const float*)(ws + WS_MOD) + (size_t)l * 3 * 6144;
        if (l == 0) phase_norm(F, p.in(0), p.in(1), nullptr, nullptr, nullptr, p.in(12), ml + 1024, ml + 0, (bf16_t*)(ws + WS_HB), true);
        else { float* xbuf = p.out(); phase_norm(F, xbuf, xbuf + (size_t)NCTX * 1024, (const bf16_t*)(ws + WS_PARTD), (const float*)(ws + WS_MOD) + 5120, xbuf, p.in(12) + 1024, ml + 1024, ml + 0, (bf16_t*)(ws + WS_HB), true); }
        } END(pb + 0); }
    if (IN(pb + 1)) { REPS(pb + 1) {
        unsigned char* ws = p.ws();
        if (l == 0) { BigDesc g{(const bf16_t*)(ws + WS_HB), (const bf16_t*)(ws + WS_WAIN), 1024, 1024, 24, 8, 1, 1024}; EpiF32WT E{wt_rsrc(ws + WS_P0, (size_t)NTOK * 2048 * 4), 2048}; gemm_big<false>(F, g, E); if (F.G == 256) cvt_group(F, p, 1, 192, 64, 0); else cvt_group(F, p, 1, 0, F.G, 0); }
        else {
            BigDesc g{(const bf16_t*)(ws + WS_HB), (const bf16_t*)(ws + WS_WBIN), 1024, 1024, 24, 14, 1, 1024}; EpiF32WT E{wt_rsrc(ws + WS_P1, (size_t)NTOK * 3584 * 4), 3584}; gemm_big<false, EpiF32WT, true>(F, g, E);
        }
        } END(pb + 1);
    }
    if (IN(pb + 2)) { REPS(pb + 2) { if (l == 0) phase_l0_tok(F, p); else phase_l1_tok(F, p); } END(pb + 2); }
    if (IN(pb + 3)) { REPS(pb + 3) {
        unsigned char* ws = p.ws();
        if (l == 0) {
            { GemmDesc g{(const bf16_t*)(ws + WS_CQN), (const bf16_t*)(ws + WS_WUQ), 256, 256, NTOK, 768, 256}; EpiF32 E{(float*)(ws + WS_QRAW), 768, 768}; gemm_s(F, g, E, 0); }
            { GemmDesc g{(const bf16_t*)(ws + WS_CKVN), (const bf16_t*)(ws + WS_WUKV), 128, 128, NKROW, 1024, 128}; EpiF32 E{(float*)(ws + WS_KVRAW), 1024, 1024}; gemm_s(F, g, E, 48 * 6); }
            phase_l0_prefix(F, p, 48 * 6 + 56 * 8);
        } else {
            const bf16_t* TW = (const bf16_t*)(ws + WS_TW); const bf16_t* AD = (const bf16_t*)(ws + WS_AD); const bf16_t* SG = (const bf16_t*)(ws + WS_SG);
            float* DEC = (float*)(ws + WS_DEC); float* AA = (float*)(ws + WS_AA);
            { GemmDesc g{TW, (const bf16_t*)(ws + WS_WWUP), 128, 64, NTOK, 512, 64}; EpiDecay E{DEC, p.in(34)}; gemm_s(F, g, E, 0); }
            { GemmDesc g{TW + 64, (const bf16_t*)(ws + WS_WWUP) + 512 * 64, 128, 64, NTOK, 512, 64}; EpiDecay E{DEC + (size_t)NTOK * 512, p.in(34) + 512}; gemm_s(F, g, E, 192); }
            { GemmDesc g{AD, (const bf16_t*)(ws + WS_WAUP), 128, 64, NTOK, 512, 64}; EpiSigm E{AA, p.in(36)}; gemm_s(F, g, E, 384); }
            { GemmDesc g{AD + 64, (const bf16_t*)(ws + WS_WAUP) + 512 * 64, 128, 64, NTOK, 512, 64}; EpiSigm E{AA + (size_t)NTOK * 512, p.in(36) + 512}; gemm_s(F, g, E, 576); }
            { GemmDesc g{SG, (const bf16_t*)(ws + WS_WGUP), 128, 128, NTOK, 512, 128}; EpiF32 E{(float*)(ws + WS_GG), 512, 512}; gemm_s(F, g, E, 768); }
            phase_l1_mix(F, p);
        }
        } END(pb + 3);
    }
    if (l == 0 && IN(pb + 4)) { REPS(pb + 4) { phase_l0_qkv(F, p); } END(pb + 4); }
    if (IN(pb + 5)) { REPS(pb + 5) { if (l == 0) phase_l0_mix(F, p); else {
#if CHUNKED_SCAN
            phase_l1_scanc(F, p);
#else
            phase_l1_scan(F, p);
#endif
        } } END(pb + 5); }
    if (l == 1 && IN(pb + 6)) { REPS(pb + 6) { phase_l1_comb(F, p); } END(pb + 6); }
    if (IN(pb + 7)) { REPS(pb + 7) {
        unsigned char* ws = p.ws();
        BigDesc g{(const bf16_t*)(ws + WS_OB), (const bf16_t*)(ws + WS_WOUT) + (size_t)l * 1024 * 1024, 1024, 1024, 24, 4, 2, 512};
        EpiPartWT E{wt_rsrc(ws + WS_PARTA, (size_t)2 * NTOK * 1024 * 2), (size_t)NTOK * 1024}; gemm_big<true>(F, g, E);
        if (l == 0) { if (F.G == 256) cvt_group(F, p, 3, 192, 64, 0); else cvt_group(F, p, 3, 0, F.G, 0); }
        } END(pb + 7);
    }
    if (IN(pb + 8)) { REPS(pb + 8) {
        unsigned char* ws = p.ws(); const float* ml = (const float*)(ws + WS_MOD) + (size_t)l * 3 * 6144; float* xbuf = p.out();
        const float* xa = l == 0 ? p.in(0) : xbuf; const float* xb = l == 0 ? p.in(1) : xbuf + (size_t)NCTX * 1024;
        phase_norm(F, xa, xb, (const bf16_t*)(ws + WS_PARTA), ml + 2048, xbuf, p.in(13) + l * 1024, ml + 4096, ml + 3072, (bf16_t*)(ws + WS_HB), true); } END(pb + 8); }
    if (IN(pb + 9)) { REPS(pb + 9) {
        unsigned char* ws = p.ws();
        const bf16_t* wup = (const bf16_t*)(ws + WS_WUP) + (size_t)l * 5632 * 1024;
        gemm_upgate(F, (const bf16_t*)(ws + WS_HB), wup, p.in(16) + (size_t)l * 3 * 5632, p.in(17) + (size_t)l * 5632, (bf16_t*)(ws + WS_ACT), (l == 1 && F.G == 256) ? 1 : 0);
        } END(pb + 9);
    }
    if (IN(pb + 11)) { REPS(pb + 11) {
        unsigned char* ws = p.ws();
        BigDesc g{(const bf16_t*)(ws + WS_ACT), (const bf16_t*)(ws + WS_WDN) + (size_t)l * 1024 * 2816, 2816, 2816, 24, 4, 2, 1408};
        if (l == 1 && F.G == 256) {
            unsigned* updone = (unsigned*)(ws + WS_BAR) + UPDONE_WORD;
            if (F.bid < 120) {
                const bf16_t* wup = (const bf16_t*)(ws + WS_WUP) + (size_t)l * 5632 * 1024;
                gemm_upgate(F, (const bf16_t*)(ws + WS_HB), wup, p.in(16) + (size_t)l * 3 * 5632, p.in(17) + (size_t)l * 5632, (bf16_t*)(ws + WS_ACT), 2);
                asm volatile("s_waitcnt vmcnt(0)" ::: "memory");
                __syncthreads();
                if (F.tid == 0) {
                    __builtin_amdgcn_fence(__ATOMIC_RELEASE, "agent");
                    (void)xb_add(updone, 1u);
                    if (F.bid >= 64 && F.bid < 112) { XB_SPIN(xb_ld(updone) < 120u, (unsigned*)(ws + WS_BAR)); __builtin_amdgcn_fence(__ATOMIC_ACQUIRE, "agent"); }
                }
                __syncthreads();
            }
            EpiPartWT E{wt_rsrc(ws + WS_PARTD, (size_t)4 * NTOK * 1024 * 2), (size_t)NTOK * 1024}; gemm_big<true, EpiPartWT, false, 1>(F, g, E);
        } else {
            EpiPartWT E{wt_rsrc(ws + WS_PARTD, (size_t)2 * NTOK * 1024 * 2), (size_t)NTOK * 1024}; gemm_big<true>(F, g, E);
            if (l == 0) { if (F.G == 256) cvt_group(F, p, 2, 192, 64, 0); else cvt_group(F, p, 2, 0, F.G, 0); }
        }
        } END(pb + 11);
    }
}

__global__ void __launch_bounds__(NTHREADS, 2) fwd_kernel(Params kp) {
    extern __shared__ __attribute__((aligned(16))) unsigned char lds_raw[];
    Frame F;
    F.lds = (LAS unsigned char*)lds_raw + LDS_WORK;
    F.tid = threadIdx.x; F.lane = F.tid & 63; F.wave = __builtin_amdgcn_readfirstlane(F.tid >> 6); F.G = gridDim.x; F.bid = blockIdx.x;
    {
        LAS unsigned* pw = (LAS unsigned*)((LAS unsigned char*)lds_raw + 64);
        if (F.tid < (int)(sizeof(Params) / 4)) pw[F.tid] = ((const unsigned*)&kp)[F.tid];
        if (F.tid < 4) ((LAS unsigned*)((LAS unsigned char*)lds_raw))[F.tid] = 0u;
    }
    __syncthreads();
    PRef p; p.w = (const LAS unsigned*)((LAS unsigned char*)lds_raw + 64);
    const int lo = kp.ph_lo, hi = kp.ph_hi;
    XcdBarrier bar; bar.bar = nullptr; bar.x = 0; bar.st = nullptr;
#if ONE_LAUNCH
    bar = xcd_barrier_post((unsigned*)(p.ws() + WS_BAR), (volatile LAS unsigned*)((LAS unsigned char*)lds_raw));
#endif
#ifdef EXTRA_BARS
    for (int i_ = 0; i_ < EXTRA_BARS; ++i_) SEAM();
#endif
    if (IN(0)) { REPS(0) { phase_prep(F, p); } END(0); }
    layer_phases<0>(F, p, lo, hi, bar);
    layer_phases<1>(F, p, lo, hi, bar);
    if (IN(25)) {
        unsigned char* ws = p.ws(); float* xbuf = p.out();
        phase_norm(F, xbuf, xbuf + (size_t)NCTX * 1024, (const bf16_t*)(ws + WS_PARTD), (const float*)(ws + WS_MOD) + 3 * 6144 + 5120, xbuf, nullptr, nullptr, nullptr, nullptr, false, F.G == 256 ? 17 * 256 : NTOK);
    }
}

extern "C" void kernel_launch(void* const* d_in, const int* in_sizes, int n_in, void* d_out, int out_size, void* d_ws, size_t ws_size, hipStream_t stream) {
    static int grid = 0;
    if (grid == 0) {
        if (n_in != 43 || (size_t)out_size != OUT_END || ws_size < WS_END) { fprintf(stderr, "kernel_launch: unexpected shapes: n_in %d out %d ws %zu (need %zu)\n", n_in, out_size, ws_size, (size_t)WS_END); grid = -1; return; }
        int dev = 0, cus = 0, per_cu = 0;
        if (hipGetDevice(&dev) != hipSuccess || hipDeviceGetAttribute(&cus, hipDeviceAttributeMultiprocessorCount, dev) != hipSuccess) { grid = -1; return; }
        if (hipFuncSetAttribute((const void*)fwd_kernel, hipFuncAttributeMaxDynamicSharedMemorySize, LDS_BYTES) != hipSuccess) { fprintf(stderr, "kernel_launch: hipFuncSetAttribute failed\n"); grid = -1; return; }
        if (hipOccupancyMaxActiveBlocksPerMultiprocessor(&per_cu, (const void*)fwd_kernel, NTHREADS, LDS_BYTES) != hipSuccess || per_cu < 1) { fprintf(stderr, "kernel_launch: occupancy query says %d blocks per CU\n", per_cu); grid = -1; (void)hipGetLastError(); return; }
        grid = cus;
    }
    if (grid < 0) return;
    Params p{};
    for (int i = 0; i < 43; ++i) p.in[i] = (const float*)d_in[i];
    p.out = (float*)d_out; p.ws = (unsigned char*)d_ws;
#if ONE_LAUNCH
    (void)hipMemsetAsync((char*)d_ws + WS_BAR, 0, 16384, stream);
    p.ph_lo = 0; p.ph_hi = NPHASE;
    void* args[] = {&p};
    hipError_t e = hipLaunchCooperativeKernel((const void*)fwd_kernel, dim3(grid), dim3(NTHREADS), args, LDS_BYTES, stream);
    if (e != hipSuccess) fprintf(stderr, "cooperative launch failed: %s (grid %d)\n", hipGetErrorString(e), grid);
#else
    for (int ph = 0; ph < NPHASE; ++ph) {
        p.ph_lo = ph; p.ph_hi = ph + 1;
        hipLaunchKernelGGL(fwd_kernel, dim3(grid), dim3(NTHREADS), LDS_BYTES, stream, p);
    }
#endif
}
```

Before: 848.6 us.

## Overlap weight conversions, gate GEMM and epilogue loads with other phases

Bundles several independent changes to the persistent megakernel. Weight-conversion work for layer-1 FFN weights is moved into idle blocks during the layer-0 up/gate phase. The WAIN conversion loads are issued before the prep reduction, and the gate-up GEMM runs inside scan blocks that would otherwise sit idle. Smaller edits skip unused B-fragment LDS loads in half-tiles, interleave conv-weight loads with the LDS epilogue writes, use hardware reciprocal in sigmoid and tanh, and use buffer stores with setprio in the scan. Together these add branching on F.G==256 and more cross-phase coupling, and the rcp swap slightly changes numerics.

```diff
diff --git a/kernel.hip b/kernel.hip
--- a/kernel.hip
+++ b/kernel.hip
@@ -124,9 +124,9 @@
     const float a = RDLANE(v, 0) + RDLANE(v, 16), b = RDLANE(v, 32) + RDLANE(v, 48);
     return lane < 32 ? a : b;
 }
-__device__ __forceinline__ float sigmoidf_(float x) { return 1.0f / (1.0f + __expf(-x)); }
+__device__ __forceinline__ float sigmoidf_(float x) { return __builtin_amdgcn_rcpf(1.0f + __expf(-x)); }
 __device__ __forceinline__ float siluf_(float x) { return x * sigmoidf_(x); }
-__device__ __forceinline__ float tanhf_(float x) { return 1.0f - 2.0f / (__expf(2.0f * x) + 1.0f); }
+__device__ __forceinline__ float tanhf_(float x) { return 1.0f - 2.0f * __builtin_amdgcn_rcpf(__expf(2.0f * x) + 1.0f); }
 __device__ __forceinline__ int cond_of(int row) { return row < NCTX ? 0 : 1 + ((row - NCTX) >> 10); }
 
 #define XB_TMO      128
@@ -380,11 +380,11 @@
             const char* a1 = cA + (size_t)(t + 1) * kstep;
             const char* a2 = last ? nA : cA + (size_t)(t + 2) * kstep; const char* b2 = last ? nB : cB + (size_t)(t + 2) * kstep;
             const char* a3 = a2 + kstep; const char* b3 = b2 + kstep; const size_t h2 = last ? nH : cH;
-            PG8_LDB(B0, 0, 0); PG8_LDB(B1, 0, 1); PG8_SCHED; PG8_LDA(At, 0, 0); PG8_STAGE(PG8_SA(1, 1), a1 + hstepA, voffA);
+            PG8_LDB(B0, 0, 0); if (full) PG8_LDB(B1, 0, 1); PG8_SCHED; PG8_LDA(At, 0, 0); PG8_STAGE(PG8_SA(1, 1), a1 + hstepA, voffA);
             PG8_WAIT_V(8); PG8_WAIT_L(0); PG8_BAR; PG8_MMA(0, 0, At, B0); if (full) PG8_MMA(0, 1, At, B1); PG8_BAR; PG8_SCHED;
             PG8_LDA(At, 0, 1); PG8_STAGE(PG8_SB(0, 0), b2, voffB); PG8_STAGE(PG8_SB(0, 1), b2 + h2, voffB); PG8_STAGE(PG8_SA(0, 0), a2, voffA);
             PG8_WAIT_V(8); PG8_WAIT_L(0); PG8_BAR; PG8_MMA(1, 0, At, B0); if (full) PG8_MMA(1, 1, At, B1); PG8_BAR; PG8_SCHED;
-            PG8_LDB(B0, 1, 0); PG8_LDB(B1, 1, 1); PG8_SCHED; PG8_LDA(At, 1, 0); PG8_STAGE(PG8_SA(0, 1), a2 + hstepA, voffA);
+            PG8_LDB(B0, 1, 0); if (full) PG8_LDB(B1, 1, 1); PG8_SCHED; PG8_LDA(At, 1, 0); PG8_STAGE(PG8_SA(0, 1), a2 + hstepA, voffA);
             PG8_WAIT_V(8); PG8_WAIT_L(0); PG8_BAR; PG8_MMA(0, 0, At, B0); if (full) PG8_MMA(0, 1, At, B1); PG8_BAR; PG8_SCHED;
             PG8_LDA(At, 1, 1); PG8_STAGE(PG8_SB(1, 0), b3, voffB); PG8_STAGE(PG8_SB(1, 1), b3 + h2, voffB); PG8_STAGE(PG8_SA(1, 0), a3, voffA);
             PG8_WAIT_V(8); PG8_WAIT_L(0); PG8_BAR; PG8_MMA(1, 0, At, B0); if (full) PG8_MMA(1, 1, At, B1); PG8_BAR; PG8_SCHED;
@@ -506,11 +506,11 @@
             const char* a1 = cA + (size_t)(t + 1) * kstep;
             const char* a2 = last ? cA : cA + (size_t)(t + 2) * kstep; const char* b2 = last ? cB : cB + (size_t)(t + 2) * kstep;
             const char* a3 = a2 + kstep; const char* b3 = b2 + kstep;
-            PG8_LDB(B0, 0, 0); PG8_LDB(B1, 0, 1); PG8_SCHED; PG8_LDA(At, 0, 0); PG8_STAGE(PG8_SA(1, 1), a1 + hstep, voffA);
+            PG8_LDB(B0, 0, 0); if (hm < 0) PG8_LDB(B1, 0, 1); PG8_SCHED; PG8_LDA(At, 0, 0); PG8_STAGE(PG8_SA(1, 1), a1 + hstep, voffA);
             PG8_WAIT_V(8); PG8_WAIT_L(0); PG8_BAR; PG8_MMA(0, 0, At, B0); if (hm < 0) PG8_MMA(0, 1, At, B1); PG8_BAR; PG8_SCHED;
             PG8_LDA(At, 0, 1); PG8_STAGE(PG8_SB(0, 0), b2, voffBh); PG8_STAGE(PG8_SB(0, 1), b2 + hstep, voffB); PG8_STAGE(PG8_SA(0, 0), a2, voffA);
             PG8_WAIT_V(8); PG8_WAIT_L(0); PG8_BAR; PG8_MMA(1, 0, At, B0); if (hm < 0) PG8_MMA(1, 1, At, B1); PG8_BAR; PG8_SCHED;
-            PG8_LDB(B0, 1, 0); PG8_LDB(B1, 1, 1); PG8_SCHED; PG8_LDA(At, 1, 0); PG8_STAGE(PG8_SA(0, 1), a2 + hstep, voffA);
+            PG8_LDB(B0, 1, 0); if (hm < 0) PG8_LDB(B1, 1, 1); PG8_SCHED; PG8_LDA(At, 1, 0); PG8_STAGE(PG8_SA(0, 1), a2 + hstep, voffA);
             PG8_WAIT_V(8); PG8_WAIT_L(0); PG8_BAR; PG8_MMA(0, 0, At, B0); if (hm < 0) PG8_MMA(0, 1, At, B1); PG8_BAR; PG8_SCHED;
             PG8_LDA(At, 1, 1); PG8_STAGE(PG8_SB(1, 0), b3, voffBh); PG8_STAGE(PG8_SB(1, 1), b3 + hstep, voffB); PG8_STAGE(PG8_SA(1, 0), a3, voffA);
             PG8_WAIT_V(8); PG8_WAIT_L(0); PG8_BAR; PG8_MMA(1, 0, At, B0); if (hm < 0) PG8_MMA(1, 1, At, B1); PG8_BAR; PG8_SCHED;
@@ -518,37 +518,36 @@
         if (wr == 0) PG8_BAR;
         PG8_WAIT_V(0); PG8_BAR;
         asm volatile("" ::: "memory");
-#pragma unroll
-        for (int ai = 0; ai < 2; ++ai)
-#pragma unroll
-            for (int m = 0; m < 4; ++m)
-#pragma unroll
-                for (int bj = 0; bj < 2; ++bj)
-#pragma unroll
-                    for (int n = 0; n < 2; ++n) {
-                        if (bj == 1 && hm >= 0) continue;
-                        const f32x4 v = acc[ai][bj][m][n]; u32x2 w; w.x = pack2(v[0], v[1]); w.y = pack2(v[2], v[3]);
-                        *(LAS u32x2*)(lds + (ai * 128 + wr * 64 + m * 16 + fr) * UP + (bj * 128 + wc * 32 + n * 16 + 4 * fq) * 2) = w;
-                    }
-        __syncthreads();
+        int vlo, vhi; { int rb_; bool c_, d_; upgate_tile(cur.pm, rb_, vlo, vhi, c_, d_); }
+        const int c = hm < 0 ? (tid & 15) * 8 : (tid & 7) * 8, r0 = hm < 0 ? (tid >> 4) * 8 : (tid >> 3) * 4, nrow = hm < 0 ? 8 : 4, boffc = hm < 0 ? 128 : 64;
+        const int ca = cur.pn * 128 + (hm < 0 ? 0 : 64 * hm) + c, cbn = 2816 + ca;
+        float wa[3][8], wb[3][8], ba8[8], bb8[8];
+#define UW_HALF(ai) do { _Pragma("unroll") for (int m = 0; m < 4; ++m) _Pragma("unroll") for (int bj = 0; bj < 2; ++bj) _Pragma("unroll") for (int n = 0; n < 2; ++n) { \
+            if (bj == 1 && hm >= 0) continue; \
+            const f32x4 v = acc[ai][bj][m][n]; u32x2 w; w.x = pack2(v[0], v[1]); w.y = pack2(v[2], v[3]); \
+            *(LAS u32x2*)(lds + ((ai) * 128 + wr * 64 + m * 16 + fr) * UP + (bj * 128 + wc * 32 + n * 16 + 4 * fq) * 2) = w; } } while (0)
+        UW_HALF(0);
         __builtin_amdgcn_sched_barrier(0);
-        int vlo, vhi; { int rb_; bool c_, d_; upgate_tile(cur.pm, rb_, vlo, vhi, c_, d_); }
+#pragma unroll
+        for (int q = 0; q < 2; ++q) {
+#pragma unroll
+            for (int tp = 0; tp < 3; ++tp) {
+                const f32x4 x = *(const f32x4*)(cw + tp * 5632 + ca + q * 4), y = *(const f32x4*)(cw + tp * 5632 + cbn + q * 4);
+#pragma unroll
+                for (int jj = 0; jj < 4; ++jj) { wa[tp][q * 4 + jj] = x[jj]; wb[tp][q * 4 + jj] = y[jj]; }
+            }
+            const f32x4 x = *(const f32x4*)(cb + ca + q * 4), y = *(const f32x4*)(cb + cbn + q * 4);
+#pragma unroll
+            for (int jj = 0; jj < 4; ++jj) { ba8[q * 4 + jj] = x[jj]; bb8[q * 4 + jj] = y[jj]; }
+        }
+        __builtin_amdgcn_sched_barrier(0);
+        UW_HALF(1);
+#undef UW_HALF
         {
-            const int c = hm < 0 ? (tid & 15) * 8 : (tid & 7) * 8, r0 = hm < 0 ? (tid >> 4) * 8 : (tid >> 3) * 4, nrow = hm < 0 ? 8 : 4, boffc = hm < 0 ? 128 : 64;
-            const int ca = cur.pn * 128 + (hm < 0 ? 0 : 64 * hm) + c, cbn = 2816 + ca;
-            float wa[3][8], wb[3][8], ba8[8], bb8[8];
-#pragma unroll
-            for (int q = 0; q < 2; ++q) {
-#pragma unroll
-                for (int tp = 0; tp < 3; ++tp) {
-                    const f32x4 x = *(const f32x4*)(cw + tp * 5632 + ca + q * 4), y = *(const f32x4*)(cw + tp * 5632 + cbn + q * 4);
-#pragma unroll
-                    for (int jj = 0; jj < 4; ++jj) { wa[tp][q * 4 + jj] = x[jj]; wb[tp][q * 4 + jj] = y[jj]; }
-                }
-                const f32x4 x = *(const f32x4*)(cb + ca + q * 4), y = *(const f32x4*)(cb + cbn + q * 4);
-#pragma unroll
-                for (int jj = 0; jj < 4; ++jj) { ba8[q * 4 + jj] = x[jj]; bb8[q * 4 + jj] = y[jj]; }
-            }
+            __builtin_amdgcn_sched_barrier(0);
+            asm volatile("s_waitcnt lgkmcnt(0)" ::: "memory");
+            __builtin_amdgcn_s_barrier();
+            __builtin_amdgcn_sched_barrier(0);
             const bf16x8 z = (bf16x8){0, 0, 0, 0, 0, 0, 0, 0};
             bf16x8 ap, bp, ac, bc, an, bn;
             {
@@ -556,7 +555,7 @@
                 ap = hp0 ? *(const LAS bf16x8*)(lds + (r0 - 1) * UP + c * 2) : z; bp = hp0 ? *(const LAS bf16x8*)(lds + (r0 - 1) * UP + (boffc + c) * 2) : z;
                 ac = *(const LAS bf16x8*)(lds + r0 * UP + c * 2); bc = *(const LAS bf16x8*)(lds + r0 * UP + (boffc + c) * 2);
             }
-#pragma unroll 1
+#pragma unroll 4
             for (int i = 0; i < nrow; ++i) {
                 const int r = r0 + i;
                 const bool hn = r < 255;
@@ -575,7 +574,9 @@
                 ap = ac; bp = bc; ac = an; bc = bn;
             }
         }
-        __syncthreads();
+        asm volatile("s_waitcnt lgkmcnt(0)" ::: "memory");
+        __builtin_amdgcn_s_barrier();
+        asm volatile("" ::: "memory");
     }
 #undef PG8_SA
 #undef PG8_SB
@@ -590,39 +591,58 @@
 }
 
 struct CvtJob { const float* src; bf16_t* dst; int K, N, Npad, tiles, upperm; };
+template <int NT> struct CvtRegs { f32x4 v[NT][2]; };
+template <int NT>
+__device__ __forceinline__ void cvt_issue(const Frame& F, const CvtJob& j, int tb, int nb, CvtRegs<NT>& R) {
+    const int tk = j.K / 64, r = F.tid >> 4, c4 = (F.tid & 15) * 4;
+#pragma unroll
+    for (int q = 0; q < NT; ++q) {
+        const int t = tb + q * nb;
+#pragma unroll
+        for (int i = 0; i < 2; ++i) {
+            R.v[q][i] = (f32x4){0.f, 0.f, 0.f, 0.f};
+            if (t < j.tiles) { const int k0 = (t % tk) * 64, n0 = (t / tk) * 64; if (n0 + c4 < j.N) R.v[q][i] = *(const f32x4*)(j.src + (size_t)(k0 + r + 32 * i) * j.N + n0 + c4); }
+        }
+    }
+}
+template <int NT>
+__device__ __forceinline__ void cvt_to_lds(const Frame& F, const CvtRegs<NT>& R) {
+    LAS float* tiles = (LAS float*)F.lds;
+    const int r = F.tid >> 4, c4 = (F.tid & 15) * 4;
+#pragma unroll
+    for (int q = 0; q < NT; ++q)
+#pragma unroll
+        for (int i = 0; i < 2; ++i) { LAS float* tp = tiles + q * (64 * 65) + (r + 32 * i) * 65 + c4; tp[0] = R.v[q][i][0]; tp[1] = R.v[q][i][1]; tp[2] = R.v[q][i][2]; tp[3] = R.v[q][i][3]; }
+}
+template <int NT>
+__device__ __forceinline__ void cvt_store(const Frame& F, const CvtJob& j, int tb, int nb) {
+    const LAS float* tiles = (const LAS float*)F.lds;
+    const int tk = j.K / 64, n = F.tid >> 3, kq = (F.tid & 7) * 8;
+#pragma unroll
+    for (int q = 0; q < NT; ++q) {
+        const int t = tb + q * nb;
+        if (t < j.tiles) {
+            const int k0 = (t % tk) * 64, n0 = (t / tk) * 64;
+            const LAS float* tile = tiles + q * (64 * 65);
+            u32x4 w;
+            w.x = pack2(tile[(kq + 0) * 65 + n], tile[(kq + 1) * 65 + n]); w.y = pack2(tile[(kq + 2) * 65 + n], tile[(kq + 3) * 65 + n]);
+            w.z = pack2(tile[(kq + 4) * 65 + n], tile[(kq + 5) * 65 + n]); w.w = pack2(tile[(kq + 6) * 65 + n], tile[(kq + 7) * 65 + n]);
+            const int drow = j.upperm ? (n0 < 2816 ? (n0 >> 7) * 256 + (n0 & 127) : ((n0 - 2816) >> 7) * 256 + 128 + ((n0 - 2816) & 127)) + n : n0 + n;
+            *(u32x4*)(j.dst + (size_t)drow * j.K + k0 + kq) = w;
+        }
+    }
+}
 template <int NT>
 __device__ __forceinline__ void cvt_run(const Frame& F, const CvtJob& j, int t0, int nb) {
-    LAS float* tiles = (LAS float*)F.lds;
-    const int tk = j.K / 64, tid = F.tid;
-    const int r = tid >> 4, c4 = (tid & 15) * 4, n = tid >> 3, kq = (tid & 7) * 8;
-    f32x4 v[NT][2];
-#define CVT_LOAD(tb) do { _Pragma("unroll") for (int q = 0; q < NT; ++q) { const int t = (tb) + q * nb; \
-        _Pragma("unroll") for (int i = 0; i < 2; ++i) { v[q][i] = (f32x4){0.f, 0.f, 0.f, 0.f}; \
-            if (t < j.tiles) { const int k0 = (t % tk) * 64, n0 = (t / tk) * 64; if (n0 + c4 < j.N) v[q][i] = *(const f32x4*)(j.src + (size_t)(k0 + r + 32 * i) * j.N + n0 + c4); } } } } while (0)
-    CVT_LOAD(t0);
+    CvtRegs<NT> R;
+    cvt_issue<NT>(F, j, t0, nb, R);
     for (int tb = t0; tb < j.tiles; tb += NT * nb) {
-#pragma unroll
-        for (int q = 0; q < NT; ++q)
-#pragma unroll
-            for (int i = 0; i < 2; ++i) { LAS float* tp = tiles + q * (64 * 65) + (r + 32 * i) * 65 + c4; tp[0] = v[q][i][0]; tp[1] = v[q][i][1]; tp[2] = v[q][i][2]; tp[3] = v[q][i][3]; }
+        cvt_to_lds<NT>(F, R);
         __syncthreads();
-        CVT_LOAD(tb + NT * nb);
-#pragma unroll
-        for (int q = 0; q < NT; ++q) {
-            const int t = tb + q * nb;
-            if (t < j.tiles) {
-                const int k0 = (t % tk) * 64, n0 = (t / tk) * 64;
-                const LAS float* tile = tiles + q * (64 * 65);
-                u32x4 w;
-                w.x = pack2(tile[(kq + 0) * 65 + n], tile[(kq + 1) * 65 + n]); w.y = pack2(tile[(kq + 2) * 65 + n], tile[(kq + 3) * 65 + n]);
-                w.z = pack2(tile[(kq + 4) * 65 + n], tile[(kq + 5) * 65 + n]); w.w = pack2(tile[(kq + 6) * 65 + n], tile[(kq + 7) * 65 + n]);
-                const int drow = j.upperm ? (n0 < 2816 ? (n0 >> 7) * 256 + (n0 & 127) : ((n0 - 2816) >> 7) * 256 + 128 + ((n0 - 2816) & 127)) + n : n0 + n;
-                *(u32x4*)(j.dst + (size_t)drow * j.K + k0 + kq) = w;
-            }
-        }
+        cvt_issue<NT>(F, j, tb + NT * nb, nb, R);
+        cvt_store<NT>(F, j, tb, nb);
         __syncthreads();
     }
-#undef CVT_LOAD
 }
 
 __device__ __forceinline__ void cvt_group(const Frame& F, const PRef& p, int group, int bfirst, int nb, int rot0) {
@@ -632,8 +652,8 @@
     int rot = rot0;
 #define CVT(srcp, dstoff, K_, N_, Npad_) do { CvtJob jb; jb.src = (srcp); jb.dst = (bf16_t*)(ws + (dstoff)); jb.K = (K_); jb.N = (N_); jb.Npad = (Npad_); jb.tiles = ((K_) / 64) * ((Npad_) / 64); jb.upperm = ((N_) == 5632); \
         cvt_run<4>(F, jb, (vb + nb - (rot % nb)) % nb, nb); rot += jb.tiles; } while (0)
-    if (group == 0) {
-        CVT(p.in(19), WS_WAIN, 1024, 1952, 2048);
+    if (group == 0 || group == 5) {
+        if (group == 0) CVT(p.in(19), WS_WAIN, 1024, 1952, 2048); else rot += 512;
         CVT(p.in(22), WS_WUQ, 256, 768, 768);
         CVT(p.in(23), WS_WUKV, 128, 1024, 1024);
     } else if (group == 1) {
@@ -642,10 +662,17 @@
     } else if (group == 3) {
         CVT(p.in(18), WS_WDN, 2816, 1024, 1024);
     } else {
+        if (group == 4) {
+            CVT(p.in(15) + (size_t)1024 * 5632, WS_WUP + (size_t)5632 * 1024 * 2, 1024, 5632, 5632);
+            CVT(p.in(18) + (size_t)2816 * 1024, WS_WDN + (size_t)1024 * 2816 * 2, 2816, 1024, 1024);
+            return;
+        }
         CVT(p.in(28), WS_WBIN, 1024, 3456, 3584);
         CVT(p.in(14) + (size_t)1024 * 1024, WS_WOUT + (size_t)1024 * 1024 * 2, 1024, 1024, 1024);
-        CVT(p.in(15) + (size_t)1024 * 5632, WS_WUP + (size_t)5632 * 1024 * 2, 1024, 5632, 5632);
-        CVT(p.in(18) + (size_t)2816 * 1024, WS_WDN + (size_t)1024 * 2816 * 2, 2816, 1024, 1024);
+        if (F.G != 256) {
+            CVT(p.in(15) + (size_t)1024 * 5632, WS_WUP + (size_t)5632 * 1024 * 2, 1024, 5632, 5632);
+            CVT(p.in(18) + (size_t)2816 * 1024, WS_WDN + (size_t)1024 * 2816 * 2, 2816, 1024, 1024);
+        }
         CVT(p.in(35), WS_WWUP, 64, 512, 512);
         CVT(p.in(35) + 64 * 512, WS_WWUP + 512 * 64 * 2, 64, 512, 512);
         CVT(p.in(37), WS_WAUP, 64, 512, 512);
@@ -656,6 +683,10 @@
 }
 __device__ __forceinline__ void phase_prep(const Frame& F, const PRef& p) {
     unsigned char* ws = p.ws();
+    CvtJob ja; ja.src = p.in(19); ja.dst = (bf16_t*)(ws + WS_WAIN); ja.K = 1024; ja.N = 1952; ja.Npad = 2048; ja.tiles = 16 * 32; ja.upperm = 0;
+    const int ta0 = (F.bid + F.G - (192 % F.G)) % F.G;
+    CvtRegs<2> RA;
+    if (F.G == 256) cvt_issue<2>(F, ja, ta0, F.G, RA);
     {
         LAS float* sc = (LAS float*)F.lds;
         LAS float* red = sc + 3 * 1024;
@@ -683,7 +714,13 @@
             __syncthreads();
         }
     }
-    cvt_group(F, p, 0, 0, F.G, 192);
+    if (F.G == 256) {
+        cvt_to_lds<2>(F, RA);
+        __syncthreads();
+        cvt_store<2>(F, ja, ta0, F.G);
+        __syncthreads();
+        cvt_group(F, p, 5, 0, F.G, 192);
+    } else cvt_group(F, p, 0, 0, F.G, 192);
 }
 
 __device__ __forceinline__ void phase_norm(const Frame& F, const float* xa, const float* xb, const bf16_t* part, const float* gate, float* xout,
@@ -739,12 +776,14 @@
         if (row < NTOK) {
             const float* pr = P + (size_t)row * 2048;
             const f32x4 q = *(const f32x4*)(pr + F.lane * 4);
+            const f32x2 kv = *(const f32x2*)(pr + 256 + F.lane * 2);
+            float kro = 0.f; if (row < NCTX && F.lane < 32) kro = pr[384 + F.lane];
+            asm volatile("" ::: "memory");
             float ss = wave_sum(q[0] * q[0] + q[1] * q[1] + q[2] * q[2] + q[3] * q[3]);
             float rstd = rsqrtf(ss * (1.0f / 256.0f) + EPS);
             const f32x4 gq = *(const f32x4*)(p.in(20) + F.lane * 4);
             u32x2 w; w.x = pack2(q[0] * rstd * gq[0], q[1] * rstd * gq[1]); w.y = pack2(q[2] * rstd * gq[2], q[3] * rstd * gq[3]);
             *(u32x2*)(cqn + (size_t)row * 256 + F.lane * 4) = w;
-            const f32x2 kv = *(const f32x2*)(pr + 256 + F.lane * 2);
             ss = wave_sum(kv[0] * kv[0] + kv[1] * kv[1]);
             rstd = rsqrtf(ss * (1.0f / 128.0f) + EPS);
             const f32x2 gk = *(const f32x2*)(p.in(21) + F.lane * 2);
@@ -752,7 +791,7 @@
             *(unsigned*)(ckvn + (size_t)row * 128 + F.lane * 2) = pack2(o0, o1);
             if (row < NCTX) {
                 *(f32x2*)(p.out() + OUT_CKV + (size_t)row * 128 + F.lane * 2) = (f32x2){o0, o1};
-                if (F.lane < 32) p.out()[OUT_KROPE + (size_t)row * 32 + F.lane] = pr[384 + F.lane];
+                if (F.lane < 32) p.out()[OUT_KROPE + (size_t)row * 32 + F.lane] = kro;
             }
         } else {
             const int i = row - NTOK;
@@ -1293,19 +1332,36 @@
             continue;
         }
         const float* pr = P + (size_t)row * 3584;
+        const int pi = lane & 31;
+        f32x2 qv[4], kv[4];
+#pragma unroll
+        for (int pass = 0; pass < 4; ++pass) { const int vec = pass * 2 + (lane >> 5); qv[pass] = *(const f32x2*)(pr + vec * 64 + 2 * pi); kv[pass] = *(const f32x2*)(pr + 512 + vec * 64 + 2 * pi); }
+        float vd[8];
+#pragma unroll
+        for (int j = 0; j < 8; ++j) vd[j] = pr[1024 + j * 64 + lane];
+        const int t = row < NCTX ? (row & 255) : ((row - NCTX) & 1023), n = row < NCTX ? 256 : 1024;
+        const bool hp = t > 0, hn = t < n - 1;
+        const float* pp = pr + 1536;
+        const float* pn = pp + 3584; const float* pv = pp - 3584;
+#define SHIFT4(col) ({ const f32x4 _c = *(const f32x4*)(pp + (col)); const f32x4 _p = hp ? *(const f32x4*)(pv + (col)) : (f32x4){0.f, 0.f, 0.f, 0.f}; \
+            const f32x4 _n = hn ? *(const f32x4*)(pn + (col)) : (f32x4){0.f, 0.f, 0.f, 0.f}; const f32x4 _m = *(const f32x4*)(mu + (col)); _c + (0.5f * (_p + _n) - _c) * _m; })
+        const f32x4 r0 = SHIFT4(lane * 8), r1 = SHIFT4(lane * 8 + 4);
+        const f32x4 k0 = SHIFT4(512 + lane * 8), k1 = SHIFT4(512 + lane * 8 + 4);
+        const f32x4 v0 = SHIFT4(1024 + lane * 8), v1 = SHIFT4(1024 + lane * 8 + 4);
+        const f32x4 la = SHIFT4(1536 + lane * 4);
+        f32x4 lg = (f32x4){0.f, 0.f, 0.f, 0.f};
+        if (lane < 32) lg = SHIFT4(1792 + lane * 4);
+        const f32x4 kw0 = *(const f32x4*)(p.in(39) + lane * 8), kw1 = *(const f32x4*)(p.in(39) + lane * 8 + 4);
+        const f32x2 gq = *(const f32x2*)(p.in(29) + 2 * pi), gk = *(const f32x2*)(p.in(30) + 2 * pi);
+        asm volatile("" ::: "memory");
         float cs = 1.f, sn = 0.f;
         if (lat) {
-            const int t = (row - NCTX) & 1023, a = lane & 31;
-            const float pos = a < 16 ? (float)(t >> 6) : (float)(t & 63);
+            const int tt = (row - NCTX) & 1023, a = lane & 31;
+            const float pos = a < 16 ? (float)(tt >> 6) : (float)(tt & 63);
             const float inv = __powf(10000.0f, -(float)(a & 15) * 0.0625f);
             const float ang = pos * inv; cs = __cosf(ang); sn = __sinf(ang);
         }
         {
-            const int pi = lane & 31;
-            f32x2 qv[4], kv[4];
-#pragma unroll
-            for (int pass = 0; pass < 4; ++pass) { const int vec = pass * 2 + (lane >> 5); qv[pass] = *(const f32x2*)(pr + vec * 64 + 2 * pi); kv[pass] = *(const f32x2*)(pr + 512 + vec * 64 + 2 * pi); }
-            const f32x2 gq = *(const f32x2*)(p.in(29) + 2 * pi), gk = *(const f32x2*)(p.in(30) + 2 * pi);
 #pragma unroll
             for (int pass = 0; pass < 4; ++pass) {
                 const int vec = pass * 2 + (lane >> 5);
@@ -1326,37 +1382,28 @@
         }
 #pragma unroll
         for (int j = 0; j < 8; ++j) {
-            const int col = j * 64 + lane; const float v = pr[1024 + col];
+            const int col = j * 64 + lane; const float v = vd[j];
             if (row < NCTX) p.out()[OUT_DV + (size_t)row * 512 + col] = v;
             VDT[(size_t)kr * 512 + col] = f2bf(v);
         }
-        const int t = row < NCTX ? (row & 255) : ((row - NCTX) & 1023), n = row < NCTX ? 256 : 1024;
-        const bool hp = t > 0, hn = t < n - 1;
-        const float* pp = pr + 1536;
-        const float* pn = pp + 3584; const float* pv = pp - 3584;
-#define SHIFT4(col) ({ const f32x4 _c = *(const f32x4*)(pp + (col)); const f32x4 _p = hp ? *(const f32x4*)(pv + (col)) : (f32x4){0.f, 0.f, 0.f, 0.f}; \
-            const f32x4 _n = hn ? *(const f32x4*)(pn + (col)) : (f32x4){0.f, 0.f, 0.f, 0.f}; const f32x4 _m = *(const f32x4*)(mu + (col)); _c + (0.5f * (_p + _n) - _c) * _m; })
         {
             const size_t o = (size_t)row * 512 + lane * 8;
-            const f32x4 r0 = SHIFT4(lane * 8), r1 = SHIFT4(lane * 8 + 4);
             *(f32x4*)(RR + o) = r0; *(f32x4*)(RR + o + 4) = r1;
-            const f32x4 k0 = SHIFT4(512 + lane * 8), k1 = SHIFT4(512 + lane * 8 + 4);
             *(f32x4*)(KR + o) = k0; *(f32x4*)(KR + o + 4) = k1;
-            const f32x4 v0 = SHIFT4(1024 + lane * 8), v1 = SHIFT4(1024 + lane * 8 + 4);
             *(f32x4*)(VV + o) = v0; *(f32x4*)(VV + o + 4) = v1;
-            const f32x4 kk0 = k0 * *(const f32x4*)(p.in(39) + lane * 8), kk1 = k1 * *(const f32x4*)(p.in(39) + lane * 8 + 4);
+            const f32x4 kk0 = k0 * kw0, kk1 = k1 * kw1;
             float ss = (kk0[0] * kk0[0] + kk0[1] * kk0[1]) + (kk0[2] * kk0[2] + kk0[3] * kk0[3]) + (kk1[0] * kk1[0] + kk1[1] * kk1[1]) + (kk1[2] * kk1[2] + kk1[3] * kk1[3]);
             ss = oct_sum(ss);
             const float rn = rsqrtf(ss + EPS);
             *(f32x4*)(KK + o) = kk0 * rn; *(f32x4*)(KK + o + 4) = kk1 * rn;
         }
         {
-            const f32x4 a = SHIFT4(1536 + lane * 4);
             u32x2 w;
-            if (lane < 32) { w.x = pack2(tanhf_(a[0]), tanhf_(a[1])); w.y = pack2(tanhf_(a[2]), tanhf_(a[3])); *(u32x2*)(TW + (size_t)row * 128 + lane * 4) = w; }
-            else { w.x = pack2(a[0], a[1]); w.y = pack2(a[2], a[3]); *(u32x2*)(AD + (size_t)row * 128 + (lane - 32) * 4) = w; }
-            if (lane < 32) { const f32x4 g = SHIFT4(1792 + lane * 4); w.x = pack2(sigmoidf_(g[0]), sigmoidf_(g[1])); w.y = pack2(sigmoidf_(g[2]), sigmoidf_(g[3])); *(u32x2*)(SG + (size_t)row * 128 + lane * 4) = w; }
-        }
+            if (lane < 32) { w.x = pack2(tanhf_(la[0]), tanhf_(la[1])); w.y = pack2(tanhf_(la[2]), tanhf_(la[3])); *(u32x2*)(TW + (size_t)row * 128 + lane * 4) = w; }
+            else { w.x = pack2(la[0], la[1]); w.y = pack2(la[2], la[3]); *(u32x2*)(AD + (size_t)row * 128 + (lane - 32) * 4) = w; }
+            if (lane < 32) { w.x = pack2(sigmoidf_(lg[0]), sigmoidf_(lg[1])); w.y = pack2(sigmoidf_(lg[2]), sigmoidf_(lg[3])); *(u32x2*)(SG + (size_t)row * 128 + lane * 4) = w; }
+        }
+#undef SHIFT4
 #define SHIFTED(col) 0
 #undef SHIFTED
     }
@@ -1500,7 +1547,7 @@
 static_assert((size_t)32 * 12 * 4 * CI_SZ <= (size_t)2 * NTOK * 1024 * 2, "hand-off images do not fit HB + OB");
 constexpr int SCAN_FLAG_WORD = 3584;
 template <int MODE, int ROLE>
-__device__ __forceinline__ void scanc_unit(const Frame& F, const PRef& p, int cid, int hid = 0) {
+__device__ __forceinline__ void scanc_unit(const Frame& F, const PRef& p, int cid, int hid = 0, const bool first = true, const bool last = true) {
     constexpr int NSTEPS = MODE == 0 ? 1024 : 256, NCH = NSTEPS / 16, NG = NCH / 4;
     unsigned char* ws = p.ws();
     const float* RR = (const float*)(ws + WS_RR); const float* KR = (const float*)(ws + WS_KR); const float* VV = (const float*)(ws + WS_VV); const float* KK = (const float*)(ws + WS_KK);
@@ -1554,12 +1601,21 @@
         const size_t colo = (size_t)chh * 64 + k;
         const float* decp = DEC + (size_t)cd * NTOK * 512; const float* aap = AA + (size_t)cd * NTOK * 512;
         float rw[16], rkk[16], ra[16], rkr[16], rr[16], rv[16];
-#define PREP_LOAD(chunk) do { _Pragma("unroll") for (int t = 0; t < 16; ++t) { const size_t o_ = (size_t)TOK_OF((chunk) * 16 + t) * 512 + colo; \
-            rw[t] = decp[o_]; rkk[t] = KK[o_]; ra[t] = aap[o_]; rkr[t] = KR[o_]; rr[t] = RR[o_]; rv[t] = VV[o_]; } } while (0)
+        const size_t arrb = (size_t)NTOK * 512 * 4;
+        const __amdgpu_buffer_rsrc_t rsW = wt_rsrc((void*)decp, arrb), rsKK = wt_rsrc((void*)KK, arrb), rsA = wt_rsrc((void*)aap, arrb), rsKR = wt_rsrc((void*)KR, arrb), rsR = wt_rsrc((void*)RR, arrb), rsV = wt_rsrc((void*)VV, arrb);
+#define PREP_VOFF(chunk) ((unsigned)(((size_t)(cbase + (cd ? NSTEPS - 16 - (chunk) * 16 : (chunk) * 16)) * 512 + colo) * 4))
+#define PREP_LOAD_T(chunk, t) do { const unsigned vo_ = PREP_VOFF(chunk); const int so_ = (cd ? 15 - (t) : (t)) * 2048; \
+            rw[t] = __builtin_bit_cast(float, __builtin_amdgcn_raw_buffer_load_b32(rsW, vo_, so_, 0)); rkk[t] = __builtin_bit_cast(float, __builtin_amdgcn_raw_buffer_load_b32(rsKK, vo_, so_, 0)); \
+            ra[t] = __builtin_bit_cast(float, __builtin_amdgcn_raw_buffer_load_b32(rsA, vo_, so_, 0)); rkr[t] = __builtin_bit_cast(float, __builtin_amdgcn_raw_buffer_load_b32(rsKR, vo_, so_, 0)); \
+            rr[t] = __builtin_bit_cast(float, __builtin_amdgcn_raw_buffer_load_b32(rsR, vo_, so_, 0)); rv[t] = __builtin_bit_cast(float, __builtin_amdgcn_raw_buffer_load_b32(rsV, vo_, so_, 0)); \
+            asm volatile("" ::: "memory");   } while (0)
+#define PREP_LOAD(chunk) do { _Pragma("unroll") for (int t = 0; t < 16; ++t) PREP_LOAD_T(chunk, t); } while (0)
         PREP_LOAD(ROLE == 2 ? hid * 4 + j : j);
+        __builtin_amdgcn_s_setprio(2);
         for (int grp = (ROLE == 2 ? hid : 0); grp < NG; grp += (ROLE == 2 ? 3 : 1)) {
             LAS unsigned char* IM = L + CIMG0 + ((ROLE == 2 ? 0 : (grp & 1) * 4) + j) * CI_SZ;
             float ah[16]; float G = 1.0f;
+            const int ng_ = grp + (ROLE == 0 ? 1 : 3), nchunk_ = (ng_ < NG ? ng_ : grp) * 4 + j;
 #pragma unroll
             for (int t2 = 0; t2 < 8; ++t2) {
                 float bh2[2], kh2[2];
@@ -1580,9 +1636,9 @@
                 *(LAS unsigned*)(IM + CI_BT + k * 40 + t2 * 4) = pack2(bh2[0], bh2[1]);
                 *(LAS unsigned*)(IM + CI_KT + k * 40 + t2 * 4) = pack2(kh2[0], kh2[1]);
                 *(LAS unsigned*)(IM + CI_VT + k * 40 + t2 * 4) = pack2(rv[2 * t2], rv[2 * t2 + 1]);
+                PREP_LOAD_T(nchunk_, 2 * t2); PREP_LOAD_T(nchunk_, 2 * t2 + 1);
             }
             *(LAS float*)(IM + CI_GL + k * 4) = G;
-            { const int ng_ = grp + (ROLE == 0 ? 1 : 3); if (ng_ < NG) PREP_LOAD(ng_ * 4 + j); }
             f32x4 dN = (f32x4){0.f, 0.f, 0.f, 0.f}, dM = dN, dPb = dN, dPk = dN;
 #pragma unroll
             for (int s = 0; s < 2; ++s) {
@@ -1594,40 +1650,54 @@
 #pragma unroll
             for (int r = 0; r < 4; ++r) {
                 const int t = 4 * g + r;
-                *(LAS float*)(SC + CS_MM + (t * 16 + fr) * 4) = fr < t ? dM[r] : 0.f;
                 *(LAS bf16_t*)(IM + CI_PP + t * 72 + fr * 2) = f2bf(fr <= t ? dPb[r] : 0.f);
                 *(LAS bf16_t*)(IM + CI_PP + t * 72 + (16 + fr) * 2) = f2bf(fr <= t ? dPk[r] : 0.f);
             }
-            float Tc[16];
-            Tc[0] = fr == 0 ? 1.0f : 0.f;
-#pragma unroll
-            for (int i = 1; i < 16; ++i) {
-                float s0_ = fr == i ? 1.0f : 0.f, s1_ = 0.f;
-#pragma unroll
-                for (int jj = 0; jj < i; ++jj) {
-                    const float nij = RDLANE(dN[i & 3], jj + 16 * (i >> 2));
-                    if (jj & 1) s1_ += nij * Tc[jj]; else s0_ += nij * Tc[jj];
+            bf16x4 Ta;
+            {
+                const f32x4 z4 = (f32x4){0.f, 0.f, 0.f, 0.f};
+                const bf16x4 idm = (bf16x4){(short)(fr == 4 * g + 0 ? 0x3F80 : 0), (short)(fr == 4 * g + 1 ? 0x3F80 : 0), (short)(fr == 4 * g + 2 ? 0x3F80 : 0), (short)(fr == 4 * g + 3 ? 0x3F80 : 0)};
+                const bf16x4 dmk = (bf16x4){(short)(fr == 4 * g + 0 ? -1 : 0), (short)(fr == 4 * g + 1 ? -1 : 0), (short)(fr == 4 * g + 2 ? -1 : 0), (short)(fr == 4 * g + 3 ? -1 : 0)};
+#define WITHI(x) ((bf16x4)(((x) & ~dmk) | idm))
+#define PK4(v) ({ u32x2 q_; q_.x = pack2((v)[0], (v)[1]); q_.y = pack2((v)[2], (v)[3]); __builtin_bit_cast(bf16x4, q_); })
+#define TRANSP(dst, src, off) do { const bf16x4 s_ = (src); _Pragma("unroll") for (int j = 0; j < 4; ++j) *(LAS bf16_t*)(SC + (off) + (4 * g + j) * 32 + fr * 2) = (bf16_t)s_[j]; \
+                dst = *(const LAS bf16x4*)(SC + (off) + fr * 32 + 8 * g); } while (0)
+                f32x4 nm;
+#pragma unroll
+                for (int r = 0; r < 4; ++r) nm[r] = fr < 4 * g + r ? dN[r] : 0.f;
+                const bf16x4 nB = PK4(nm); bf16x4 nA; TRANSP(nA, nB, CS_NM);
+                const f32x4 d1 = __builtin_amdgcn_mfma_f32_16x16x16bf16_1k(nA, nB, z4, 0, 0, 0);
+                const bf16x4 p1B = PK4(d1); bf16x4 p1A; TRANSP(p1A, p1B, CS_NM + 512);
+                const f32x4 d2 = __builtin_amdgcn_mfma_f32_16x16x16bf16_1k(p1A, p1B, z4, 0, 0, 0);
+                const bf16x4 p2B = PK4(d2); bf16x4 p2A; TRANSP(p2A, p2B, CS_MM);
+                f32x4 d3 = __builtin_amdgcn_mfma_f32_16x16x16bf16_1k(p2A, p2B, z4, 0, 0, 0);
+#pragma unroll
+                for (int j = 0; j < 4; ++j) d3[j] += (fr == 4 * g + j) ? 1.0f : 0.f;
+                const f32x4 r2 = __builtin_amdgcn_mfma_f32_16x16x16bf16_1k(WITHI(p2A), PK4(d3), z4, 0, 0, 0);
+                const f32x4 r1 = __builtin_amdgcn_mfma_f32_16x16x16bf16_1k(WITHI(p1A), PK4(r2), z4, 0, 0, 0);
+                const f32x4 tt = __builtin_amdgcn_mfma_f32_16x16x16bf16_1k(WITHI(nA), PK4(r1), z4, 0, 0, 0);
+                TRANSP(Ta, PK4(tt), CS_TM);
+#undef TRANSP
+#undef WITHI
+#undef PK4
+            }
+            {
+                u32x4 w0, w1;
+                w0.x = pack2(ah[0], ah[1]); w0.y = pack2(ah[2], ah[3]); w0.z = pack2(ah[4], ah[5]); w0.w = pack2(ah[6], ah[7]);
+                w1.x = pack2(ah[8], ah[9]); w1.y = pack2(ah[10], ah[11]); w1.z = pack2(ah[12], ah[13]); w1.w = pack2(ah[14], ah[15]);
+                *(LAS u32x4*)(SC + CS_KH + k * 32) = w0; *(LAS u32x4*)(SC + CS_KH + k * 32 + 16) = w1;
+                const f32x4 z4 = (f32x4){0.f, 0.f, 0.f, 0.f};
+#pragma unroll
+                for (int nb = 0; nb < 4; ++nb) {
+                    const bf16x4 Bb = *(const LAS bf16x4*)(SC + CS_KH + (16 * nb + fr) * 32 + 8 * g);
+                    const f32x4 d = __builtin_amdgcn_mfma_f32_16x16x16bf16_1k(Ta, Bb, z4, 0, 0, 0);
+#pragma unroll
+                    for (int j = 0; j < 4; ++j) *(LAS bf16_t*)(IM + CI_AP + (4 * g + j) * 144 + (16 * nb + fr) * 2) = f2bf(d[j]);
                 }
-                Tc[i] = s0_ + s1_;
-            }
-            if (g == 0) {
-#pragma unroll
-                for (int i = 0; i < 16; ++i) *(LAS float*)(SC + CS_TM + (i * 16 + fr) * 4) = Tc[i];
-            }
-#pragma unroll
-            for (int i = 0; i < 16; ++i) {
-                float s0_ = 0.f, s1_ = 0.f;
-#pragma unroll
-                for (int jj = 0; jj <= i; ++jj) { const float tij = RDLANE(Tc[i], jj); if (jj & 1) s1_ += tij * ah[jj]; else s0_ += tij * ah[jj]; }
-                *(LAS bf16_t*)(IM + CI_AP + i * 144 + k * 2) = f2bf(s0_ + s1_);
-            }
-            {
-                const int i = lane >> 2, j4 = (lane & 3) * 4;
-                f32x4 macc = (f32x4){0.f, 0.f, 0.f, 0.f};
-#pragma unroll
-                for (int t = 0; t < 16; ++t) macc += *(const LAS f32x4*)(SC + CS_MM + (t * 16 + j4) * 4) * *(const LAS float*)(SC + CS_TM + (i * 16 + t) * 4);
-                u32x2 pk; pk.x = pack2(macc[0], macc[1]); pk.y = pack2(macc[2], macc[3]);
-                *(LAS u32x2*)(IM + CI_MP + i * 40 + j4 * 2) = pk;
+                u32x2 mb; mb.x = pack2(fr < 4 * g + 0 ? dM[0] : 0.f, fr < 4 * g + 1 ? dM[1] : 0.f); mb.y = pack2(fr < 4 * g + 2 ? dM[2] : 0.f, fr < 4 * g + 3 ? dM[3] : 0.f);
+                const f32x4 dm = __builtin_amdgcn_mfma_f32_16x16x16bf16_1k(Ta, __builtin_bit_cast(bf16x4, mb), z4, 0, 0, 0);
+#pragma unroll
+                for (int j = 0; j < 4; ++j) *(LAS bf16_t*)(IM + CI_MP + (4 * g + j) * 40 + fr * 2) = f2bf(dm[j]);
             }
             if (ROLE == 2) {
                 __syncthreads();
@@ -1639,9 +1709,12 @@
             }
             __syncthreads();
         }
+        __builtin_amdgcn_s_setprio(0);
         if (ROLE == 2) return;
-        __syncthreads();
+        if (last) __syncthreads();
 #undef PREP_LOAD
+#undef PREP_LOAD_T
+#undef PREP_VOFF
     } else {
         f32x4 S[4];
         if (MODE == 0) {
@@ -1652,8 +1725,10 @@
 #pragma unroll
             for (int kt = 0; kt < 4; ++kt) S[kt] = (f32x4){0.f, 0.f, 0.f, 0.f};
         }
-        float* yp = YY + (size_t)cd * NTOK * 512 + chh * 64 + 16 * w + fr;
-        __syncthreads();
+        const __amdgpu_buffer_rsrc_t rsY = wt_rsrc((void*)(YY + (size_t)cd * NTOK * 512), (size_t)NTOK * 512 * 4);
+        const unsigned yvo = (unsigned)(((size_t)(cbase + (cd ? 12 - 4 * g : 4 * g)) * 512 + chh * 64 + 16 * w + fr) * 4);
+        if (first) __syncthreads();
+        if (ROLE == 1) __builtin_amdgcn_s_setprio(2);
         for (int grp = 0; grp < NG; ++grp) {
 #pragma unroll 2
             for (int c4 = 0; c4 < 4; ++c4) {
@@ -1690,12 +1765,13 @@
                     S[kt] = acc * ogl[kt];
                 }
                 Y = __builtin_amdgcn_mfma_f32_16x16x32_bf16(__builtin_bit_cast(bf16x8, (u32x4){p0.x, p0.y, p1.x, p1.y}), UV, Y, 0, 0, 0);
-                const int step0 = (grp * 4 + c4) * 16 + 4 * g;
-#pragma unroll
-                for (int r = 0; r < 4; ++r) yp[(size_t)TOK_OF(step0 + r) * 512] = Y[r];
+                const int ysb = cd ? NSTEPS - 16 - (grp * 4 + c4) * 16 : (grp * 4 + c4) * 16;
+#pragma unroll
+                for (int r = 0; r < 4; ++r) __builtin_amdgcn_raw_buffer_store_b32(__float_as_uint(Y[r]), rsY, yvo, (ysb + (cd ? 3 - r : r)) * 2048, 0);
             }
             __syncthreads();
         }
+        if (ROLE == 1) __builtin_amdgcn_s_setprio(0);
         if (MODE == 1) {
             float* so = p.out() + OUT_SRWKV + (size_t)(((cb * 2 + cd) * 8 + chh) * 64 + 16 * w + fr) * 64;
 #pragma unroll
@@ -1707,8 +1783,15 @@
 __device__ __forceinline__ void phase_l1_scanc(const Frame& F, const PRef& p) {
     if (F.G > 128) {
         if (F.bid < 32) scanc_unit<0, 1>(F, p, F.bid);
-        else if (F.bid < 128) scanc_unit<0, 2>(F, p, (F.bid - 32) & 31, (F.bid - 32) >> 5);
-        else for (int u = F.bid - 128; u < 256; u += F.G - 128) scanc_unit<1, 0>(F, p, u);
+        else if (F.bid < 128) {
+            scanc_unit<0, 2>(F, p, (F.bid - 32) & 31, (F.bid - 32) >> 5);
+            if (F.G == 256) {
+                unsigned char* ws = p.ws();
+                __syncthreads();
+                GemmDesc g{(const bf16_t*)(ws + WS_SG), (const bf16_t*)(ws + WS_WGUP), 128, 128, NTOK, 512, 128}; EpiF32 E{(float*)(ws + WS_GG), 512, 512}; gemm_s(F, g, E, 0, F.bid - 32, 96, 192);
+            }
+        }
+        else for (int u = F.bid - 128; u < 256; u += F.G - 128) scanc_unit<1, 0>(F, p, u, 0, u == F.bid - 128, u + (F.G - 128) >= 256);
     } else { FOR_UNITS(u, 288, 0) { if (u < 32) scanc_unit<0, 0>(F, p, u); else scanc_unit<1, 0>(F, p, u - 32); } }
 }
 __device__ __forceinline__ void phase_l1_scan(const Frame& F, const PRef& p) {
@@ -1730,31 +1813,32 @@
     const float lam_init = 0.8f - 0.6f * 0.74081822068171788f;
     const float lam = __expf(wave_sum(p.in(31)[lane] * p.in(31)[64 + lane])) - __expf(wave_sum(p.in(31)[128 + lane] * p.in(31)[192 + lane])) + lam_init;
     for (int row = F.bid * 8 + F.wave; row < NTOK; row += nw) {
-#pragma unroll
-        for (int h = 0; h < 4; ++h) {
-            const unsigned a = *(const unsigned*)(DO + (size_t)row * 1024 + (2 * h) * 128 + 2 * lane), b = *(const unsigned*)(DO + (size_t)row * 1024 + (2 * h + 1) * 128 + 2 * lane);
-            const float d0 = bf2f(a & 0xffffu) - lam * bf2f(b & 0xffffu), d1 = bf2f(a >> 16) - lam * bf2f(b >> 16);
-            const float rstd = rsqrtf(wave_sum(d0 * d0 + d1 * d1) * (1.0f / 128.0f) + EPS) * (1.0f - lam_init);
-            const f32x2 gn = *(const f32x2*)(p.in(32) + h * 128 + 2 * lane);
-            *(unsigned*)(OB + (size_t)row * 1024 + h * 128 + 2 * lane) = pack2(d0 * rstd * gn[0], d1 * rstd * gn[1]);
-        }
+        unsigned da[4], db[4];
+#pragma unroll
+        for (int h = 0; h < 4; ++h) { da[h] = *(const unsigned*)(DO + (size_t)row * 1024 + (2 * h) * 128 + 2 * lane); db[h] = *(const unsigned*)(DO + (size_t)row * 1024 + (2 * h + 1) * 128 + 2 * lane); }
         const size_t o = (size_t)row * 512 + lane * 8;
         const f32x4 yf0 = *(const f32x4*)(YY + o), yf1 = *(const f32x4*)(YY + o + 4), yb0 = *(const f32x4*)(YY + (size_t)NTOK * 512 + o), yb1 = *(const f32x4*)(YY + (size_t)NTOK * 512 + o + 4);
         const f32x4 v0 = *(const f32x4*)(VV + o), v1 = *(const f32x4*)(VV + o + 4), g0 = *(const f32x4*)(GG + o), g1 = *(const f32x4*)(GG + o + 4);
         const f32x4 n0 = *(const f32x4*)(p.in(42) + lane * 8), n1 = *(const f32x4*)(p.in(42) + lane * 8 + 4);
-        const float* BON = (const float*)(ws + WS_BON);
-#if CHUNKED_SCAN
-        float bs = 0.f;
+        const f32x4 r0 = *(const f32x4*)(RR + o), r1 = *(const f32x4*)(RR + o + 4), k0 = *(const f32x4*)(KR + o), k1 = *(const f32x4*)(KR + o + 4);
+        const f32x4 af0 = *(const f32x4*)(AA + o), af1 = *(const f32x4*)(AA + o + 4), ab0 = *(const f32x4*)(AA + (size_t)NTOK * 512 + o), ab1 = *(const f32x4*)(AA + (size_t)NTOK * 512 + o + 4);
+        const f32x4 ka0 = *(const f32x4*)(p.in(40) + lane * 8), ka1 = *(const f32x4*)(p.in(40) + lane * 8 + 4), rk0 = *(const f32x4*)(p.in(41) + lane * 8), rk1 = *(const f32x4*)(p.in(41) + lane * 8 + 4);
+        f32x2 gn[4];
+#pragma unroll
+        for (int h = 0; h < 4; ++h) gn[h] = *(const f32x2*)(p.in(32) + h * 128 + 2 * lane);
+        asm volatile("" ::: "memory");
+#pragma unroll
+        for (int h = 0; h < 4; ++h) {
+            const unsigned a = da[h], b = db[h];
+            const float d0 = bf2f(a & 0xffffu) - lam * bf2f(b & 0xffffu), d1 = bf2f(a >> 16) - lam * bf2f(b >> 16);
+            const float rstd = rsqrtf(wave_sum(d0 * d0 + d1 * d1) * (1.0f / 128.0f) + EPS) * (1.0f - lam_init);
+            *(unsigned*)(OB + (size_t)row * 1024 + h * 128 + 2 * lane) = pack2(d0 * rstd * gn[h][0], d1 * rstd * gn[h][1]);
+        }
+        float bs;
         {
-            const f32x4 r0 = *(const f32x4*)(RR + o), r1 = *(const f32x4*)(RR + o + 4), k0 = *(const f32x4*)(KR + o), k1 = *(const f32x4*)(KR + o + 4);
-            const f32x4 af0 = *(const f32x4*)(AA + o), af1 = *(const f32x4*)(AA + o + 4), ab0 = *(const f32x4*)(AA + (size_t)NTOK * 512 + o), ab1 = *(const f32x4*)(AA + (size_t)NTOK * 512 + o + 4);
-            const f32x4 ka0 = *(const f32x4*)(p.in(40) + lane * 8), ka1 = *(const f32x4*)(p.in(40) + lane * 8 + 4), rk0 = *(const f32x4*)(p.in(41) + lane * 8), rk1 = *(const f32x4*)(p.in(41) + lane * 8 + 4);
             const f32x4 t0 = r0 * rk0 * k0 * (2.0f + (af0 + ab0 - 2.0f) * ka0), t1 = r1 * rk1 * k1 * (2.0f + (af1 + ab1 - 2.0f) * ka1);
             bs = oct_sum((t0[0] + t0[1]) + (t0[2] + t0[3]) + (t1[0] + t1[1]) + (t1[2] + t1[3]));
         }
-#else
-        const float bs = BON[(size_t)row * 8 + (lane >> 3)] + BON[(size_t)NTOK * 8 + (size_t)row * 8 + (lane >> 3)];
-#endif
         const f32x4 y0 = yf0 + yb0, y1 = yf1 + yb1;
         float ss = (y0[0] * y0[0] + y0[1] * y0[1]) + (y0[2] * y0[2] + y0[3] * y0[3]) + (y1[0] * y1[0] + y1[1] * y1[1]) + (y1[2] * y1[2] + y1[3] * y1[3]);
         ss = oct_sum(ss);
@@ -1814,7 +1898,7 @@
             { GemmDesc g{TW + 64, (const bf16_t*)(ws + WS_WWUP) + 512 * 64, 128, 64, NTOK, 512, 64}; EpiDecay E{DEC + (size_t)NTOK * 512, p.in(34) + 512}; gemm_s(F, g, E, 192); }
             { GemmDesc g{AD, (const bf16_t*)(ws + WS_WAUP), 128, 64, NTOK, 512, 64}; EpiSigm E{AA, p.in(36)}; gemm_s(F, g, E, 384); }
             { GemmDesc g{AD + 64, (const bf16_t*)(ws + WS_WAUP) + 512 * 64, 128, 64, NTOK, 512, 64}; EpiSigm E{AA + (size_t)NTOK * 512, p.in(36) + 512}; gemm_s(F, g, E, 576); }
-            { GemmDesc g{SG, (const bf16_t*)(ws + WS_WGUP), 128, 128, NTOK, 512, 128}; EpiF32 E{(float*)(ws + WS_GG), 512, 512}; gemm_s(F, g, E, 768); }
+            if (F.G != 256) { GemmDesc g{SG, (const bf16_t*)(ws + WS_WGUP), 128, 128, NTOK, 512, 128}; EpiF32 E{(float*)(ws + WS_GG), 512, 512}; gemm_s(F, g, E, 768); }
             phase_l1_mix(F, p);
         }
         } END(pb + 3);
@@ -1843,6 +1927,7 @@
         unsigned char* ws = p.ws();
         const bf16_t* wup = (const bf16_t*)(ws + WS_WUP) + (size_t)l * 5632 * 1024;
         gemm_upgate(F, (const bf16_t*)(ws + WS_HB), wup, p.in(16) + (size_t)l * 3 * 5632, p.in(17) + (size_t)l * 5632, (bf16_t*)(ws + WS_ACT), (l == 1 && F.G == 256) ? 1 : 0);
+        if (l == 0 && F.G == 256) cvt_group(F, p, 4, 120, 136, 0);
         } END(pb + 9);
     }
     if (IN(pb + 11)) { REPS(pb + 11) {
```

After: 796.0 us. -6.2%, faster.
